# Kernel tuning notes

Measured on AMD Instinct MI355X. Metric: run time of the kernel, lower is better.

The kernel has to match this reference:

```python
"""Hybrid chunk-causal streaming-encoder trunk: two layers plus a final RMSNorm.

Even layers: stick-breaking attention (A) and differential attention with T5
relative-position bias (B) as parallel head groups sharing one combined input
projection and one output projection. Odd layers: chunkwise-recurrent
retention with multi-scale decay (C) and a chunked gMLP spatial-gating
token-mixing MLP (D) as parallel head groups, again with one input and one
output projection. Every layer is followed by a gated ConvFFN (causal
depthwise conv, width 3). Pre-RMSNorm, plain residual adds.

Input  x: (BATCH, SEQ, D_MODEL) float32
Output  : (BATCH, SEQ, D_MODEL)
"""
import math
import jax, jax.numpy as jnp
from jax import lax
import numpy as np

D_MODEL = 2048
BATCH = 2
SEQ = 4096
DEPTH = 2

CHUNK = 64
QBLOCK = 128
N_EVEN = (DEPTH + 1) // 2
N_ODD = DEPTH // 2
EPS = 1e-6

H_A = 8
DH_A = 128
H_B = 4
DK_B = 128
DV_B = 2 * DK_B
NUM_BUCKETS = 32
MAX_DISTANCE = 128
H_C = 4
DK_C = 128
DV_C = 2 * DK_C
ROPE_BASE = 10000.0
D_D = 1024
G_D = 4
SGU_LEN = 128
D_FF = 5632
CONV_WIDTH = 3

AB_IN = 3 * H_A * DH_A + 2 * H_B * 2 * DK_B + H_B * DV_B
AB_WIDTH = H_A * DH_A + H_B * DV_B
CD_IN = 2 * H_C * DK_C + 2 * H_C * DV_C + 2 * D_D
CD_WIDTH = H_C * DV_C + D_D


def _rmsnorm(x, g):
    x32 = x.astype(jnp.float32)
    y = x32 * lax.rsqrt(jnp.mean(x32 * x32, axis=-1, keepdims=True) + EPS)
    return (y * g.astype(jnp.float32)).astype(x.dtype)


def _layernorm(x, g, b):
    x32 = x.astype(jnp.float32)
    mu = jnp.mean(x32, axis=-1, keepdims=True)
    var = jnp.mean(jnp.square(x32 - mu), axis=-1, keepdims=True)
    y = (x32 - mu) * lax.rsqrt(var + EPS)
    return (y * g.astype(jnp.float32) + b.astype(jnp.float32)).astype(x.dtype)


def _heads(t, n_heads, dh):
    b, s, _ = t.shape
    return t.reshape(b, s, n_heads, dh).transpose(0, 2, 1, 3)


def _merge_heads(t):
    b, h, s, d = t.shape
    return t.transpose(0, 2, 1, 3).reshape(b, s, h * d)


def _rel_bucket(rel):
    """T5 bidirectional bucket of rel = key_pos - query_pos (int32)."""
    nb = NUM_BUCKETS // 2
    max_exact = nb // 2
    ret = jnp.where(rel > 0, nb, 0)
    n = jnp.abs(rel)
    n_f = jnp.maximum(n, 1).astype(jnp.float32)
    large = max_exact + (jnp.log(n_f / max_exact) / math.log(MAX_DISTANCE / max_exact)
                         * (nb - max_exact)).astype(jnp.int32)
    large = jnp.minimum(large, nb - 1)
    return ret + jnp.where(n < max_exact, n, large)


def _stick_breaking(q, k, v):
    """q,k,v: (B,H,S,d). A[t,s] = sigmoid(z_ts) * prod_{s<j<t} (1 - sigmoid(z_tj)), s < t."""
    b, h, s, dh = q.shape
    scale = dh ** -0.5
    kpos = jnp.arange(s)

    def block(i):
        start = i * QBLOCK
        qpos = start + jnp.arange(QBLOCK)
        q_blk = lax.dynamic_slice_in_dim(q, start, QBLOCK, axis=2)
        z = jnp.einsum('bhqd,bhkd->bhqk', q_blk, k).astype(jnp.float32) * scale
        earlier = kpos[None, :] < qpos[:, None]
        log_1m = jnp.where(earlier, jax.nn.log_sigmoid(-z), 0.0)
        after = lax.cumsum(log_1m, axis=3, reverse=True) - log_1m
        w = jnp.where(earlier, jnp.exp(jax.nn.log_sigmoid(z) + after), 0.0)
        return jnp.einsum('bhqk,bhkd->bhqd', w.astype(v.dtype), v)

    out = lax.map(block, jnp.arange(s // QBLOCK))
    return out.transpose(1, 2, 0, 3, 4).reshape(b, h, s, dh)


def _diff_attention(q1, q2, k1, k2, v, rel_bias, lam):
    """Differential attention with chunk-causal mask and T5 bias.
    q*,k*: (B,H,S,dk); v: (B,H,S,dv); rel_bias: (NUM_BUCKETS,H); lam scalar."""
    b, h, s, dk = q1.shape
    dv = v.shape[-1]
    scale = dk ** -0.5
    kpos = jnp.arange(s)

    def block(i):
        start = i * QBLOCK
        qpos = start + jnp.arange(QBLOCK)
        bucket = _rel_bucket(kpos[None, :] - qpos[:, None])
        bias = jnp.transpose(rel_bias[bucket], (2, 0, 1)).astype(jnp.float32)
        allowed = (kpos[None, :] // CHUNK) <= (qpos[:, None] // CHUNK)

        def probs(qq, kk):
            q_blk = lax.dynamic_slice_in_dim(qq, start, QBLOCK, axis=2)
            logits = jnp.einsum('bhqd,bhkd->bhqk', q_blk, kk).astype(jnp.float32) * scale + bias
            return jax.nn.softmax(jnp.where(allowed, logits, -jnp.inf), axis=-1)

        a = probs(q1, k1) - lam * probs(q2, k2)
        return jnp.einsum('bhqk,bhkd->bhqd', a.astype(v.dtype), v)

    out = lax.map(block, jnp.arange(s // QBLOCK))
    return out.transpose(1, 2, 0, 3, 4).reshape(b, h, s, dv)


def _rotary(t):
    """Rotate-half rotary on (B,H,S,d), float32."""
    s, d = t.shape[2], t.shape[3]
    inv_freq = ROPE_BASE ** (-jnp.arange(0, d, 2, dtype=jnp.float32) / d)
    ang = jnp.arange(s, dtype=jnp.float32)[:, None] * inv_freq[None, :]
    cos = jnp.concatenate([jnp.cos(ang), jnp.cos(ang)], axis=-1)
    sin = jnp.concatenate([jnp.sin(ang), jnp.sin(ang)], axis=-1)
    t1, t2 = jnp.split(t, 2, axis=-1)
    return t * cos + jnp.concatenate([-t2, t1], axis=-1) * sin


def _retention(q, k, v):
    """Chunkwise-recurrent retention, float32. q,k: (B,H,S,dk); v: (B,H,S,dv).
    Decay D[t,s] = gamma_h^|t-s| if chunk(s) <= chunk(t) else 0."""
    b, h, s, dk = q.shape
    dv = v.shape[-1]
    n = s // CHUNK
    log_g = jnp.log(1.0 - 2.0 ** (-5.0 - jnp.arange(h, dtype=jnp.float32)))
    idx = jnp.arange(CHUNK, dtype=jnp.float32)
    intra_decay = jnp.exp(log_g[:, None, None] * jnp.abs(idx[:, None] - idx[None, :]))
    q_decay = jnp.exp(log_g[:, None] * (idx + 1.0))
    k_decay = jnp.exp(log_g[:, None] * (CHUNK - 1.0 - idx))
    chunk_decay = jnp.exp(log_g * CHUNK)

    qc = q.reshape(b, h, n, CHUNK, dk)
    kc = k.reshape(b, h, n, CHUNK, dk)
    vc = v.reshape(b, h, n, CHUNK, dv)
    scores = jnp.einsum('bhncd,bhnmd->bhncm', qc, kc) * intra_decay[None, :, None]
    intra = jnp.einsum('bhncm,bhnme->bhnce', scores, vc)
    kv = jnp.einsum('bhncd,bhnce->bhnde', kc * k_decay[None, :, None, :, None], vc)

    def step(state, kv_n):
        return chunk_decay[None, :, None, None] * state + kv_n, state

    _, prev = lax.scan(step, jnp.zeros((b, h, dk, dv), jnp.float32),
                       kv.transpose(2, 0, 1, 3, 4))
    cross = jnp.einsum('bhncd,nbhde->bhnce', qc, prev) * q_decay[None, :, None, :, None]
    return (intra + cross).reshape(b, h, s, dv)


def _spatial_gate(v, w_s, b_s):
    """v: (B,S,D_D); w_s: (G_D,L,L); b_s: (G_D,L). Chunk-causal block-lower mask."""
    b, s, _ = v.shape
    vg = v.reshape(b, s // SGU_LEN, SGU_LEN, G_D, D_D // G_D)
    pos = jnp.arange(SGU_LEN)
    mask = (pos[None, :] // CHUNK) <= (pos[:, None] // CHUNK)
    w = jnp.where(mask[None], w_s, 0.0)
    out = jnp.einsum('gij,bnjgc->bnigc', w, vg) + b_s.T[None, None, :, :, None]
    return out.reshape(b, s, D_D)


def _mixer_ab(h, w_in, w_out, rel_bias, lam_vecs, subln_g, lam_init):
    b, s, _ = h.shape
    p = h @ w_in
    sa = H_A * DH_A
    sbq = H_B * 2 * DK_B
    qa, ka, va, qb, kb, vb = jnp.split(
        p, np.cumsum([sa, sa, sa, sbq, sbq])[:5].tolist(), axis=-1)
    o_a = _stick_breaking(_heads(qa, H_A, DH_A), _heads(ka, H_A, DH_A), _heads(va, H_A, DH_A))
    qb = qb.reshape(b, s, H_B, 2, DK_B).transpose(0, 2, 3, 1, 4)
    kb = kb.reshape(b, s, H_B, 2, DK_B).transpose(0, 2, 3, 1, 4)
    lv = lam_vecs.astype(jnp.float32)
    lam = jnp.exp(jnp.sum(lv[0] * lv[1])) - jnp.exp(jnp.sum(lv[2] * lv[3])) + lam_init
    o_b = _diff_attention(qb[:, :, 0], qb[:, :, 1], kb[:, :, 0], kb[:, :, 1],
                          _heads(vb, H_B, DV_B), rel_bias, lam)
    o_b = _rmsnorm(o_b, subln_g) * (1.0 - lam_init)
    return jnp.concatenate([_merge_heads(o_a), _merge_heads(o_b)], axis=-1) @ w_out


def _mixer_cd(h, w_in, w_out, ret_norm_g, ln_g, ln_b, sgu_w, sgu_b):
    sq = H_C * DK_C
    sv = H_C * DV_C
    qc, kc, vc, gc, zd = jnp.split(
        h @ w_in, np.cumsum([sq, sq, sv, sv])[:4].tolist(), axis=-1)
    q = _rotary(_heads(qc, H_C, DK_C).astype(jnp.float32)) * (DK_C ** -0.5)
    k = _rotary(_heads(kc, H_C, DK_C).astype(jnp.float32))
    y = _retention(q, k, _heads(vc, H_C, DV_C).astype(jnp.float32))
    y = _rmsnorm(y, ret_norm_g).astype(h.dtype)
    o_c = jax.nn.silu(gc) * _merge_heads(y)
    u, v = jnp.split(jax.nn.gelu(zd), 2, axis=-1)
    o_d = u * _spatial_gate(_layernorm(v, ln_g, ln_b), sgu_w, sgu_b)
    return jnp.concatenate([o_c, o_d], axis=-1) @ w_out


def _conv_ffn(h, w_up, conv_w, conv_b, w_down):
    s = h.shape[1]
    up = h @ w_up
    padded = jnp.pad(up, ((0, 0), (CONV_WIDTH - 1, 0), (0, 0)))
    c = conv_b + sum(conv_w[j] * padded[:, j:j + s] for j in range(CONV_WIDTH))
    a, g = jnp.split(c, 2, axis=-1)
    return (jax.nn.silu(g) * a) @ w_down


def setup_inputs(seed: int = 0) -> dict:
    key = jax.random.key(seed)
    ks = jax.random.split(key, 20)
    nrm = jax.random.normal
    f32 = jnp.float32
    return {
        "x": nrm(ks[0], (BATCH, SEQ, D_MODEL), f32),
        "norm_mix_g": 1.0 + 0.02 * nrm(ks[1], (DEPTH, D_MODEL), f32),
        "norm_ffn_g": 1.0 + 0.02 * nrm(ks[2], (DEPTH, D_MODEL), f32),
        "final_norm_g": 1.0 + 0.02 * nrm(ks[3], (D_MODEL,), f32),
        "rel_bias": 0.2 * nrm(ks[4], (NUM_BUCKETS, H_B), f32),
        "ab_w_in": nrm(ks[5], (N_EVEN, D_MODEL, AB_IN), f32) * D_MODEL ** -0.5,
        "ab_w_out": nrm(ks[6], (N_EVEN, AB_WIDTH, D_MODEL), f32) * AB_WIDTH ** -0.5,
        "diff_lambda": 0.1 * nrm(ks[7], (N_EVEN, 4, DK_B), f32),
        "diff_subln_g": 1.0 + 0.02 * nrm(ks[8], (N_EVEN, DV_B), f32),
        "cd_w_in": nrm(ks[9], (N_ODD, D_MODEL, CD_IN), f32) * D_MODEL ** -0.5,
        "cd_w_out": nrm(ks[10], (N_ODD, CD_WIDTH, D_MODEL), f32) * CD_WIDTH ** -0.5,
        "ret_norm_g": 1.0 + 0.02 * nrm(ks[11], (N_ODD, DV_C), f32),
        "sgu_ln_g": 1.0 + 0.02 * nrm(ks[12], (N_ODD, D_D), f32),
        "sgu_ln_b": 0.02 * nrm(ks[13], (N_ODD, D_D), f32),
        "sgu_w": nrm(ks[14], (N_ODD, G_D, SGU_LEN, SGU_LEN), f32) * SGU_LEN ** -0.5,
        "sgu_b": 1.0 + 0.02 * nrm(ks[15], (N_ODD, G_D, SGU_LEN), f32),
        "ffn_w_up": nrm(ks[16], (DEPTH, D_MODEL, 2 * D_FF), f32) * D_MODEL ** -0.5,
        "ffn_conv_w": nrm(ks[17], (DEPTH, CONV_WIDTH, 2 * D_FF), f32) * CONV_WIDTH ** -0.5,
        "ffn_conv_b": 0.02 * nrm(ks[18], (DEPTH, 2 * D_FF), f32),
        "ffn_w_down": nrm(ks[19], (DEPTH, D_FF, D_MODEL), f32) * D_FF ** -0.5,
    }


def reference(x, norm_mix_g, norm_ffn_g, final_norm_g, rel_bias, ab_w_in, ab_w_out,
              diff_lambda, diff_subln_g, cd_w_in, cd_w_out, ret_norm_g, sgu_ln_g,
              sgu_ln_b, sgu_w, sgu_b, ffn_w_up, ffn_conv_w, ffn_conv_b, ffn_w_down):
    for layer in range(DEPTH):
        h = _rmsnorm(x, norm_mix_g[layer])
        j = layer // 2
        if layer % 2 == 0:
            lam_init = 0.8 - 0.6 * math.exp(-0.3 * layer)
            x = x + _mixer_ab(h, ab_w_in[j], ab_w_out[j], rel_bias, diff_lambda[j],
                              diff_subln_g[j], lam_init)
        else:
            x = x + _mixer_cd(h, cd_w_in[j], cd_w_out[j], ret_norm_g[j], sgu_ln_g[j],
                              sgu_ln_b[j], sgu_w[j], sgu_b[j])
        h = _rmsnorm(x, norm_ffn_g[layer])
        x = x + _conv_ffn(h, ffn_w_up[layer], ffn_conv_w[layer], ffn_conv_b[layer],
                          ffn_w_down[layer])
    return _rmsnorm(x, final_norm_g)
```

## Files before the change

### kernel.hip

```cpp
#include <hip/hip_runtime.h>
#include <hip/hip_bf16.h>
#include <cstdio>
#include <cstdint>

#ifndef PROBE_PHASE
#define PROBE_PHASE -1
#endif
#ifndef PROBE_SEL
#define PROBE_SEL 0
#endif
#ifndef PROBE_NPH
#define PROBE_NPH 1
#endif
#ifndef MK_PER_PHASE
#define MK_PER_PHASE 0
#endif

namespace pg8 {
#define PG8_LAS __attribute__((address_space(3)))
typedef unsigned short bf16_t;
typedef short bf16x8 __attribute__((ext_vector_type(8)));
typedef float f32x4 __attribute__((ext_vector_type(4)));
typedef unsigned u32x4 __attribute__((ext_vector_type(4)));
constexpr int BM = 256, BK = 64, HALF = 128, HTB = HALF * BK * 2, STAGE_BYTES = 8 * HTB, NXCD = 8, WGM = 8;

__host__ __device__ __forceinline__ int lds_byte(int r, int c) { const int st = (r >> 4) * 2 + (c >> 5), rr = r & 15, cc = c & 31, ob = rr * 64 + cc * 2; return st * 1024 + (ob ^ (((ob >> 9) & 1) << 5)); }
__host__ __device__ __forceinline__ void stage_rc(int b, int& R, int& C) { const int st = b / 1024, sb = b % 1024, swz = sb ^ (((sb >> 9) & 1) << 5); R = (st >> 1) * 16 + swz / 64; C = (st & 1) * 32 + (swz % 64) / 2; }
__host__ __device__ __forceinline__ int perm32(int rho) { const int n = rho >> 4, i = rho & 15; return 8 * (i >> 2) + 4 * n + (i & 3); }

struct Unit { int pm, pn; };
struct Gemm { const bf16_t* A; const bf16_t* Bt; int M, N, K; };

struct StaticOrder {
    int nM, nN, nwg, G, c;
    __host__ __device__ void init(int M, int N, int G_, int c_) { nM = M / BM; nN = N / BM; nwg = nM * nN; G = G_; c = c_; }
    __host__ __device__ __attribute__((always_inline)) bool next(int i, Unit& u) const {
        const long L = (long)i * G + c; if (L >= nwg) return false;
        int wgid = (int)L; { const int q = nwg / NXCD, r = nwg % NXCD, xcd = wgid % NXCD, off = wgid / NXCD; wgid = (xcd < r ? xcd * (q + 1) : r * (q + 1) + (xcd - r) * q) + off; }
        const int nig = WGM * nN, gid = wgid / nig, fm = gid * WGM, gsz = (nM - fm) < WGM ? (nM - fm) : WGM;
        u.pm = fm + ((wgid % nig) % gsz); u.pn = (wgid % nig) / gsz; return true;
    }
    __device__ __forceinline__ void a_ready(const Unit&) const {}
    __device__ __forceinline__ void done(const Unit&) const {}
};

__device__ __forceinline__ unsigned cvt_pk_bf16(float lo, float hi) { unsigned r; asm volatile("v_cvt_pk_bf16_f32 %0, %1, %2" : "=v"(r) : "v"(lo), "v"(hi)); return r; }

__device__ __forceinline__ float gelu_tanh_e(float x) { const float u = 0.7978845608028654f * (x + 0.044715f * x * x * x); const float t = 1.f - 2.f / (__expf(2.f * u) + 1.f); return 0.5f * x * (1.f + t); }
struct EpiBf16 {
    static constexpr bool PERM = true, AFTER_DRAIN = false;
    bf16_t* O; int ldc; const unsigned long long* ss; unsigned long long* lnsum; int ln_pn0, ln_pn1;
    __device__ __forceinline__ void operator()(const f32x4 (&acc)[2][2][4][2], const Unit& u, int wr, int wc, int fr, int fq) const {
        const int row0 = u.pm * BM + wr * 64 + fr; const int col0 = u.pn * BM + wc * 32 + 8 * fq;
        const bool do_ln = lnsum != nullptr && u.pn >= ln_pn0 && u.pn < ln_pn1;
        unsigned long long ssv[2][4];
#pragma unroll
        for (int ai = 0; ai < 2; ++ai)
#pragma unroll
            for (int m = 0; m < 4; ++m) ssv[ai][m] = ss ? __hip_atomic_load(ss + row0 + ai * HALF + m * 16, __ATOMIC_RELAXED, __HIP_MEMORY_SCOPE_AGENT) : 0ull;
#pragma unroll
        for (int ai = 0; ai < 2; ++ai)
#pragma unroll
            for (int m = 0; m < 4; ++m) { const int row = row0 + ai * HALF + m * 16; bf16_t* rowp = O + (size_t)row * ldc + col0;
                const float sc = ss ? __builtin_amdgcn_rsqf((float)ssv[ai][m] * (1.f / 16777216.f / 2048.f) + 1e-6f) : 1.f;
                float s1 = 0.f, s2 = 0.f;
#pragma unroll
                for (int bj = 0; bj < 2; ++bj) { const f32x4 v0 = acc[ai][bj][m][0] * sc, v1 = acc[ai][bj][m][1] * sc;
                    u32x4 w; w.x = cvt_pk_bf16(v0[0], v0[1]); w.y = cvt_pk_bf16(v0[2], v0[3]); w.z = cvt_pk_bf16(v1[0], v1[1]); w.w = cvt_pk_bf16(v1[2], v1[3]);
                    *(u32x4*)(rowp + bj * HALF) = w;
                    if (do_ln) {
#pragma unroll
                        for (int q = 0; q < 4; ++q) { const float a = gelu_tanh_e(v0[q]), b = gelu_tanh_e(v1[q]); s1 += a + b; s2 += a * a + b * b; } } }
                if (do_ln) { s1 += __shfl_xor(s1, 16); s1 += __shfl_xor(s1, 32); s2 += __shfl_xor(s2, 16); s2 += __shfl_xor(s2, 32);
                    if (fq == 0) { atomicAdd(lnsum + 2 * row, (unsigned long long)(long long)(s1 * 16777216.f)); atomicAdd(lnsum + 2 * row + 1, (unsigned long long)(long long)(s2 * 16777216.f)); } } }
    }
};
struct EpiRes {
    static constexpr bool PERM = true, AFTER_DRAIN = false;
    const float* basef; bf16_t* xb; int ldc; unsigned long long* ss;
    __device__ __forceinline__ void operator()(const f32x4 (&acc)[2][2][4][2], const Unit& u, int wr, int wc, int fr, int fq) const {
        const int row0 = u.pm * BM + wr * 64 + fr; const int col0 = u.pn * BM + wc * 32 + 8 * fq;
        f32x4 b0[2][4][2], b1[2][4][2];
#pragma unroll
        for (int ai = 0; ai < 2; ++ai)
#pragma unroll
            for (int m = 0; m < 4; ++m) { const size_t off = (size_t)(row0 + ai * HALF + m * 16) * ldc + col0;
#pragma unroll
                for (int bj = 0; bj < 2; ++bj) {
                    if (basef) { b0[ai][m][bj] = *(const f32x4*)(basef + off + bj * HALF); b1[ai][m][bj] = *(const f32x4*)(basef + off + bj * HALF + 4); }
                    else { const u32x4 w = *(const u32x4*)(xb + off + bj * HALF);
                        b0[ai][m][bj] = (f32x4){__builtin_bit_cast(float, w.x << 16), __builtin_bit_cast(float, w.x & 0xffff0000u), __builtin_bit_cast(float, w.y << 16), __builtin_bit_cast(float, w.y & 0xffff0000u)};
                        b1[ai][m][bj] = (f32x4){__builtin_bit_cast(float, w.z << 16), __builtin_bit_cast(float, w.z & 0xffff0000u), __builtin_bit_cast(float, w.w << 16), __builtin_bit_cast(float, w.w & 0xffff0000u)}; } } }
#pragma unroll
        for (int ai = 0; ai < 2; ++ai)
#pragma unroll
            for (int m = 0; m < 4; ++m) { const int row = row0 + ai * HALF + m * 16; const size_t off = (size_t)row * ldc + col0; float sq = 0.f;
#pragma unroll
                for (int bj = 0; bj < 2; ++bj) {
                    const f32x4 o0 = b0[ai][m][bj] + acc[ai][bj][m][0], o1 = b1[ai][m][bj] + acc[ai][bj][m][1];
                    u32x4 w; w.x = cvt_pk_bf16(o0[0], o0[1]); w.y = cvt_pk_bf16(o0[2], o0[3]); w.z = cvt_pk_bf16(o1[0], o1[1]); w.w = cvt_pk_bf16(o1[2], o1[3]);
                    *(u32x4*)(xb + off + bj * HALF) = w;
#pragma unroll
                    for (int q = 0; q < 4; ++q) { const unsigned ww = q == 0 ? w.x : q == 1 ? w.y : q == 2 ? w.z : w.w; const float lo = __builtin_bit_cast(float, ww << 16), hi = __builtin_bit_cast(float, ww & 0xffff0000u); sq += lo * lo + hi * hi; } }
                sq += __shfl_xor(sq, 16); sq += __shfl_xor(sq, 32);
                if (fq == 0) atomicAdd(ss + row, (unsigned long long)(sq * 16777216.f)); }
    }
};

struct EpiConv {
    static constexpr bool PERM = true, AFTER_DRAIN = false;
    bf16_t* act; const unsigned long long* ss; const float* cw; const float* cb; bf16_t* halo; PG8_LAS unsigned char* lds0;
    static constexpr int NFF = 5632, NFF2 = 11264;
    static constexpr int HX = STAGE_BYTES + 1024, CPAR = HX + 4096;
    __device__ __forceinline__ static int hxi(int wr, int ai, int rs, int bj, int wc, int fq) { return ((((((wr * 2 + ai) * 2 + rs) * 2 + bj) * 4 + wc) * 4 + fq) * 16); }
    __device__ __forceinline__ static u32x4 bperm4(int addr, u32x4 v) {
        u32x4 r; r.x = (unsigned)__builtin_amdgcn_ds_bpermute(addr, (int)v.x); r.y = (unsigned)__builtin_amdgcn_ds_bpermute(addr, (int)v.y);
        r.z = (unsigned)__builtin_amdgcn_ds_bpermute(addr, (int)v.z); r.w = (unsigned)__builtin_amdgcn_ds_bpermute(addr, (int)v.w); return r; }
    __device__ __forceinline__ void operator()(const f32x4 (&acc)[2][2][4][2], const Unit& u, int wr, int wc, int fr, int fq) const {
        asm volatile("" : "+v"(fr), "+v"(fq));
        typedef float f32x2 __attribute__((ext_vector_type(2)));
        const int lane = fq * 16 + fr, tid = (wr * 4 + wc) * 64 + lane;
        { PG8_LAS unsigned* cp = (PG8_LAS unsigned*)(lds0 + CPAR);
#pragma unroll
          for (int e = 0; e < 2; ++e) { const int idx = tid * 2 + e, bj = idx >> 9, j = (idx >> 7) & 3, c = idx & 127; const int gcol = bj * NFF + u.pn * 128 + c;
              const float f = (j < 3 ? cw[(size_t)j * NFF2 + gcol] : cb[gcol]) * (bj ? -1.4426950408889634f : -0.6931471805599453f);
              const unsigned b = cvt_pk_bf16(f, 0.f) & 0xffffu;
              cp[idx] = j < 3 ? ((c & 1) ? (b << 16) : b) : __builtin_bit_cast(unsigned, f); } }
        u32x4 pk[2][2][4];
        unsigned long long ssv[2][4];
#pragma unroll
        for (int ai = 0; ai < 2; ++ai)
#pragma unroll
            for (int m = 0; m < 4; ++m) ssv[ai][m] = __hip_atomic_load(ss + u.pm * BM + ai * HALF + wr * 64 + m * 16 + fr, __ATOMIC_RELAXED, __HIP_MEMORY_SCOPE_AGENT);
#pragma unroll
        for (int ai = 0; ai < 2; ++ai)
#pragma unroll
            for (int m = 0; m < 4; ++m) {
                const float sc = __builtin_amdgcn_rsqf((float)ssv[ai][m] * (1.f / 16777216.f / 2048.f) + 1e-6f);
#pragma unroll
                for (int bj = 0; bj < 2; ++bj) { const f32x4 v0 = acc[ai][bj][m][0] * sc, v1 = acc[ai][bj][m][1] * sc;
                    pk[ai][bj][m] = (u32x4){cvt_pk_bf16(v0[0], v0[1]), cvt_pk_bf16(v0[2], v0[3]), cvt_pk_bf16(v1[0], v1[1]), cvt_pk_bf16(v1[2], v1[3])}; } }
        const int pcol = u.pn * 256 + wc * 32 + 8 * fq;
        if (fr >= 14) {
#pragma unroll
            for (int ai = 0; ai < 2; ++ai)
#pragma unroll
                for (int bj = 0; bj < 2; ++bj) *(PG8_LAS u32x4*)(lds0 + HX + hxi(wr, ai, fr - 14, bj, wc, fq)) = pk[ai][bj][3];
            if (wr == 1) {
#pragma unroll
                for (int bj = 0; bj < 2; ++bj) *(u32x4*)(halo + ((size_t)u.pm * 4 + 2 + (fr - 14)) * NFF2 + pcol + bj * HALF) = pk[1][bj][3]; } }
        if (wr == 0 && fr < 2) {
#pragma unroll
            for (int bj = 0; bj < 2; ++bj) *(u32x4*)(halo + ((size_t)u.pm * 4 + fr) * NFF2 + pcol + bj * HALF) = pk[0][bj][0]; }
        asm volatile("s_waitcnt lgkmcnt(0)" ::: "memory"); __builtin_amdgcn_s_barrier(); asm volatile("" ::: "memory");
        const int i1 = ((lane & 48) | ((fr + 15) & 15)) * 4, i2 = ((lane & 48) | ((fr + 14) & 15)) * 4;
        const int ca = u.pn * 128 + wc * 32 + 8 * fq;
        typedef __bf16 bf16x2_t __attribute__((ext_vector_type(2)));
#define PG8_W(v_, q_) ((q_) == 0 ? (v_).x : (q_) == 1 ? (v_).y : (q_) == 2 ? (v_).z : (v_).w)
#define PG8_DOT2(x_, w_, c_) __builtin_amdgcn_fdot2_f32_bf16(__builtin_bit_cast(bf16x2_t, (unsigned)(x_)), __builtin_bit_cast(bf16x2_t, (unsigned)(w_)), (c_), false)
        u32x4 wt[2][3][2]; f32x4 bs[2][2];
        { const PG8_LAS unsigned* cpl = (const PG8_LAS unsigned*)(lds0 + CPAR) + wc * 32 + 8 * fq;
#pragma unroll
          for (int bj = 0; bj < 2; ++bj) {
#pragma unroll
              for (int j = 0; j < 3; ++j) { wt[bj][j][0] = *(const PG8_LAS u32x4*)(cpl + bj * 512 + j * 128); wt[bj][j][1] = *(const PG8_LAS u32x4*)(cpl + bj * 512 + j * 128 + 4); }
              bs[bj][0] = *(const PG8_LAS f32x4*)(cpl + bj * 512 + 384); bs[bj][1] = *(const PG8_LAS f32x4*)(cpl + bj * 512 + 388); } }
#pragma unroll
        for (int ai = 0; ai < 2; ++ai) {
            const bool top = (wr == 0 && ai == 0);
            u32x4 q1[2], q2[2];
            if (top) { q1[0] = (u32x4){0u, 0u, 0u, 0u}; q1[1] = q1[0]; q2[0] = q1[0]; q2[1] = q1[0]; }
            else { const int swr = wr == 1 ? 0 : 1, sai = wr == 1 ? ai : 0;
#pragma unroll
                for (int bj = 0; bj < 2; ++bj) { const u32x4 h14 = *(const PG8_LAS u32x4*)(lds0 + HX + hxi(swr, sai, 0, bj, wc, fq)), h15 = *(const PG8_LAS u32x4*)(lds0 + HX + hxi(swr, sai, 1, bj, wc, fq));
                    q1[bj] = h15; q2[bj] = fr == 0 ? h14 : h15; } }
#pragma unroll
            for (int m = 0; m < 4; ++m) {
                float cv[2][8];
#pragma unroll
                for (int bj = 0; bj < 2; ++bj) { const u32x4 cur = pk[ai][bj][m];
                    const u32x4 s1 = bperm4(i1, cur), s2 = bperm4(i2, cur);
                    const u32x4 p1 = fr == 0 ? q1[bj] : s1, p2 = fr < 2 ? q2[bj] : s2;
                    q1[bj] = s1; q2[bj] = s2;
#pragma unroll
                    for (int c = 0; c < 8; ++c) { const int q = c >> 1;
                        float y;
                        asm("v_dot2_f32_bf16 %0, %1, %2, %3" : "=v"(y) : "v"(PG8_W(p2, q)), "v"(PG8_W(wt[bj][0][c >> 2], c & 3)), "v"(bs[bj][c >> 2][c & 3]));
                        y = PG8_DOT2(PG8_W(p1, q), PG8_W(wt[bj][1][c >> 2], c & 3), y);
                        cv[bj][c] = PG8_DOT2(PG8_W(cur, q), PG8_W(wt[bj][2][c >> 2], c & 3), y); } }
                float o[8];
#pragma unroll
                for (int q = 0; q < 4; ++q) { const f32x2 t = {cv[1][2 * q], cv[1][2 * q + 1]}, av = {cv[0][2 * q], cv[0][2 * q + 1]};
                    const f32x2 e = {__builtin_amdgcn_exp2f(t.x), __builtin_amdgcn_exp2f(t.y)}; const f32x2 d = e + 1.f;
                    const f32x2 r = {__builtin_amdgcn_rcpf(d.x), __builtin_amdgcn_rcpf(d.y)}; const f32x2 ov = av * t * r; o[2 * q] = ov.x; o[2 * q + 1] = ov.y; }
                u32x4 out; out.x = cvt_pk_bf16(o[0], o[1]); out.y = cvt_pk_bf16(o[2], o[3]); out.z = cvt_pk_bf16(o[4], o[5]); out.w = cvt_pk_bf16(o[6], o[7]);
                const int row = u.pm * BM + ai * HALF + wr * 64 + m * 16 + fr;
                if (!(top && m == 0 && fr < 2)) *(u32x4*)(act + (size_t)row * NFF + ca) = out;
                __builtin_amdgcn_sched_barrier(0); } }
#undef PG8_DOT2
#undef PG8_W
    }
};

struct EpiFinal {
    static constexpr bool PERM = true, AFTER_DRAIN = true;
    const bf16_t* xb; int ldc; unsigned long long* ss; unsigned* cnt; const float* g; float* out;
    __device__ __forceinline__ void fused(f32x4 (&acc)[2][2][4][2], const Unit& u, int wr, int wc, int fr, int fq, PG8_LAS unsigned char* lds, int wid, int lane) const {
        const int row0 = u.pm * BM + wr * 64 + fr; const int col0 = u.pn * BM + wc * 32 + 8 * fq;
        u32x4 bw[2][4][2];
#pragma unroll
        for (int ai = 0; ai < 2; ++ai)
#pragma unroll
            for (int m = 0; m < 4; ++m)
#pragma unroll
                for (int bj = 0; bj < 2; ++bj) bw[ai][m][bj] = *(const u32x4*)(xb + (size_t)(row0 + ai * HALF + m * 16) * ldc + col0 + bj * HALF);
        float sqv[2][4];
#pragma unroll
        for (int ai = 0; ai < 2; ++ai)
#pragma unroll
            for (int m = 0; m < 4; ++m) { float sq = 0.f;
#pragma unroll
                for (int bj = 0; bj < 2; ++bj) { const u32x4 w = bw[ai][m][bj];
                    const f32x4 b0 = {__builtin_bit_cast(float, w.x << 16), __builtin_bit_cast(float, w.x & 0xffff0000u), __builtin_bit_cast(float, w.y << 16), __builtin_bit_cast(float, w.y & 0xffff0000u)};
                    const f32x4 b1 = {__builtin_bit_cast(float, w.z << 16), __builtin_bit_cast(float, w.z & 0xffff0000u), __builtin_bit_cast(float, w.w << 16), __builtin_bit_cast(float, w.w & 0xffff0000u)};
                    const f32x4 o0 = b0 + acc[ai][bj][m][0], o1 = b1 + acc[ai][bj][m][1]; acc[ai][bj][m][0] = o0; acc[ai][bj][m][1] = o1;
                    sq += (o0[0] * o0[0] + o0[1] * o0[1]) + (o0[2] * o0[2] + o0[3] * o0[3]) + (o1[0] * o1[0] + o1[1] * o1[1]) + (o1[2] * o1[2] + o1[3] * o1[3]); }
                sq += __shfl_xor(sq, 16); sq += __shfl_xor(sq, 32); sqv[ai][m] = sq; }
        unsigned long long keep = 0ull, kr[2][4];
        if (fq == 0) {
#pragma unroll
            for (int ai = 0; ai < 2; ++ai)
#pragma unroll
                for (int m = 0; m < 4; ++m) kr[ai][m] = atomicAdd(ss + row0 + ai * HALF + m * 16, (unsigned long long)(sqv[ai][m] * 16777216.f));
#pragma unroll
            for (int ai = 0; ai < 2; ++ai)
#pragma unroll
                for (int m = 0; m < 4; ++m) keep += kr[ai][m]; }
        asm volatile("s_waitcnt vmcnt(0)" :: "v"((unsigned)keep), "v"((unsigned)(keep >> 32)) : "memory");
        if (lane == 0) __hip_atomic_fetch_add(cnt + 64 * u.pm, 1u, __ATOMIC_RELAXED, __HIP_MEMORY_SCOPE_AGENT);
        if (wid == 0) { unsigned sp = 0;
            while ((unsigned)__builtin_amdgcn_readfirstlane(__hip_atomic_load(cnt + 64 * u.pm, __ATOMIC_RELAXED, __HIP_MEMORY_SCOPE_AGENT)) < 64u) { __builtin_amdgcn_s_sleep(2); if (++sp > (1u << 22)) break; } }
        asm volatile("s_waitcnt vmcnt(0) lgkmcnt(0)" ::: "memory"); __builtin_amdgcn_s_barrier(); asm volatile("" ::: "memory");
        unsigned long long ssv[2][4];
#pragma unroll
        for (int ai = 0; ai < 2; ++ai)
#pragma unroll
            for (int m = 0; m < 4; ++m) ssv[ai][m] = __hip_atomic_load(ss + row0 + ai * HALF + m * 16, __ATOMIC_RELAXED, __HIP_MEMORY_SCOPE_AGENT);
#pragma unroll
        for (int ai = 0; ai < 2; ++ai)
#pragma unroll
            for (int m = 0; m < 4; ++m) { const int row = row0 + ai * HALF + m * 16; const size_t off = (size_t)row * ldc + col0;
                const float rstd = __builtin_amdgcn_rsqf((float)ssv[ai][m] * (1.f / 16777216.f / 2048.f) + 1e-6f);
#pragma unroll
                for (int bj = 0; bj < 2; ++bj) { const f32x4 g0 = *(const f32x4*)(g + col0 + bj * HALF), g1 = *(const f32x4*)(g + col0 + bj * HALF + 4);
                    *(f32x4*)(out + off + bj * HALF) = acc[ai][bj][m][0] * rstd * g0; *(f32x4*)(out + off + bj * HALF + 4) = acc[ai][bj][m][1] * rstd * g1; } }
    }
};

template <class Epi, class Sched, bool ALIGN_EPI = false, bool SP2 = false>
__device__ __forceinline__ void gemm_phase(PG8_LAS unsigned char* lds, const Gemm g, const Sched& S, const Epi& E, const int tid) {
    const int wid = __builtin_amdgcn_readfirstlane(tid >> 6), lane = tid & 63, wr = wid >> 2, wc = wid & 3, fr = lane & 15, fq = lane >> 4;
    const int K = g.K, nt = K / BK;
    unsigned voffA[2], voffB[2];
#pragma unroll
    for (int i = 0; i < 2; ++i) { int R, C; stage_rc(tid * 16 + i * 8192, R, C); const int Rb = Epi::PERM ? ((R & ~31) + perm32(R & 31)) : R;
        voffA[i] = (unsigned)(R * K + C) * 2u; voffB[i] = (unsigned)(Rb * K + C) * 2u; }
    const size_t kstep = (size_t)(BK * 2);
    const size_t hstep = (size_t)HALF * K * 2;
    const size_t tstep = 2 * hstep;
    const unsigned ldsw = (unsigned)wid * 1024u;
    const int aoff = lds_byte(wr * 64 + fr, fq * 8), boff = lds_byte(wc * 32 + fr, fq * 8);
#define PG8_SA(b, h) (((b) * 2 + (h)) * HTB)
#define PG8_SB(b, h) ((4 + (b) * 2 + (h)) * HTB)
#define PG8_STAGE(bufoff, gbase, voff) do { _Pragma("unroll") for (int _i = 0; _i < 2; ++_i) \
        __builtin_amdgcn_global_load_lds((const unsigned*)((const char*)(gbase) + (voff)[_i]), (PG8_LAS unsigned*)(lds + (bufoff) + ldsw + _i * 8192), 16, 0, 0); } while (0)
#define PG8_LDA(dst, b, h) do { _Pragma("unroll") for (int m = 0; m < 4; ++m) _Pragma("unroll") for (int k = 0; k < 2; ++k) dst[m][k] = *(const PG8_LAS bf16x8*)(lds + PG8_SA(b, h) + aoff + m * 2048 + k * 1024); } while (0)
#define PG8_LDB(dst, b, h) do { _Pragma("unroll") for (int n = 0; n < 2; ++n) _Pragma("unroll") for (int k = 0; k < 2; ++k) dst[n][k] = *(const PG8_LAS bf16x8*)(lds + PG8_SB(b, h) + boff + n * 2048 + k * 1024); } while (0)
#define PG8_MMA(ai, bj, At, Bt) do { __builtin_amdgcn_s_setprio(1); _Pragma("unroll") for (int m = 0; m < 4; ++m) _Pragma("unroll") for (int n = 0; n < 2; ++n) _Pragma("unroll") for (int k = 0; k < 2; ++k) \
        acc[ai][bj][m][n] = __builtin_amdgcn_mfma_f32_16x16x32_bf16(Bt[n][k], At[m][k], acc[ai][bj][m][n], 0, 0, 0); __builtin_amdgcn_s_setprio(0); } while (0)
#define PG8_WAIT_V(n) asm volatile("s_waitcnt vmcnt(" #n ")" ::: "memory")
#define PG8_WAIT_L(n) asm volatile("s_waitcnt lgkmcnt(" #n ")" ::: "memory")
#define PG8_BAR __builtin_amdgcn_s_barrier()
#define PG8_SCHED __builtin_amdgcn_sched_barrier(0)
    Unit cur, nxt; int ui = 0;
    if (!S.next(0, cur)) return;
    f32x4 acc[2][2][4][2];
#pragma unroll
    for (int a = 0; a < 2; ++a)
#pragma unroll
        for (int b = 0; b < 2; ++b)
#pragma unroll
            for (int m = 0; m < 4; ++m)
#pragma unroll
                for (int n = 0; n < 2; ++n) acc[a][b][m][n] = (f32x4){0.f, 0.f, 0.f, 0.f};
    bf16x8 At[4][2], B0[2][2], B1[2][2];
    const char* cA = (const char*)g.A + (size_t)cur.pm * tstep; const char* cB = (const char*)g.Bt + (size_t)cur.pn * tstep;
    S.a_ready(cur);
    if constexpr (SP2) {
        PG8_STAGE(PG8_SB(0, 0), cB, voffB); PG8_STAGE(PG8_SB(0, 1), cB + hstep, voffB); PG8_STAGE(PG8_SA(0, 0), cA, voffA); PG8_STAGE(PG8_SA(0, 1), cA + hstep, voffA);
        if (wr == 1) PG8_BAR;
        PG8_WAIT_V(2); PG8_BAR;
        PG8_STAGE(PG8_SB(1, 0), cB + kstep, voffB); PG8_STAGE(PG8_SA(1, 0), cA + kstep, voffA); PG8_STAGE(PG8_SB(1, 1), cB + hstep + kstep, voffB);
        PG8_WAIT_V(6); PG8_BAR;
    } else {
        PG8_STAGE(PG8_SB(0, 0), cB, voffB); PG8_STAGE(PG8_SA(0, 0), cA, voffA); PG8_STAGE(PG8_SB(0, 1), cB + hstep, voffB); PG8_STAGE(PG8_SA(0, 1), cA + hstep, voffA);
        if (wr == 1) PG8_BAR;
        PG8_WAIT_V(4); PG8_BAR;
        PG8_STAGE(PG8_SB(1, 0), cB + kstep, voffB); PG8_STAGE(PG8_SA(1, 0), cA + kstep, voffA); PG8_STAGE(PG8_SB(1, 1), cB + hstep + kstep, voffB);
        PG8_WAIT_V(6); PG8_BAR;
    }
    for (;;) {
        const bool has_next = S.next(ui + 1, nxt);
        const char* nA = has_next ? (const char*)g.A + (size_t)nxt.pm * tstep : cA; const char* nB = has_next ? (const char*)g.Bt + (size_t)nxt.pn * tstep : cB;
        for (int t = 0; t < nt; t += 2) {
            const bool last = (t == nt - 2);
            const char* a1 = cA + (size_t)(t + 1) * kstep;
            const char* a2 = last ? nA : cA + (size_t)(t + 2) * kstep; const char* b2 = last ? nB : cB + (size_t)(t + 2) * kstep;
            const char* a3 = a2 + kstep; const char* b3 = b2 + kstep;
            if (last && has_next) S.a_ready(nxt);
            if constexpr (SP2) {
            PG8_LDB(B0, 0, 0); PG8_LDB(B1, 0, 1); PG8_SCHED; PG8_LDA(At, 0, 0); PG8_STAGE(PG8_SA(1, 1), a1 + hstep, voffA);
            PG8_WAIT_V(8); PG8_WAIT_L(0); PG8_BAR; PG8_MMA(0, 0, At, B0); PG8_MMA(0, 1, At, B1); PG8_BAR; PG8_SCHED;
            PG8_LDA(At, 0, 1); PG8_STAGE(PG8_SB(0, 0), b2, voffB); PG8_STAGE(PG8_SB(0, 1), b2 + hstep, voffB); PG8_STAGE(PG8_SA(0, 0), a2, voffA);
            PG8_WAIT_V(8); PG8_WAIT_L(0); PG8_BAR; PG8_MMA(1, 0, At, B0); PG8_MMA(1, 1, At, B1); PG8_BAR; PG8_SCHED;
            PG8_LDB(B0, 1, 0); PG8_LDB(B1, 1, 1); PG8_SCHED; PG8_LDA(At, 1, 0); PG8_STAGE(PG8_SA(0, 1), a2 + hstep, voffA);
            PG8_WAIT_V(8); PG8_WAIT_L(0); PG8_BAR; PG8_MMA(0, 0, At, B0); PG8_MMA(0, 1, At, B1); PG8_BAR; PG8_SCHED;
            PG8_LDA(At, 1, 1); PG8_STAGE(PG8_SB(1, 0), b3, voffB); PG8_STAGE(PG8_SB(1, 1), b3 + hstep, voffB); PG8_STAGE(PG8_SA(1, 0), a3, voffA);
            PG8_WAIT_V(8); PG8_WAIT_L(0); PG8_BAR; PG8_MMA(1, 0, At, B0); PG8_MMA(1, 1, At, B1); PG8_BAR; PG8_SCHED;
            } else {
            PG8_LDB(B0, 0, 0); PG8_SCHED; PG8_LDA(At, 0, 0); PG8_STAGE(PG8_SA(1, 1), a1 + hstep, voffA);
            PG8_WAIT_L(8); PG8_BAR; PG8_WAIT_L(0); PG8_MMA(0, 0, At, B0); PG8_BAR; PG8_SCHED;
            PG8_LDB(B1, 0, 1); PG8_STAGE(PG8_SB(0, 0), b2, voffB);
            PG8_BAR; PG8_WAIT_L(0); PG8_MMA(0, 1, At, B1); PG8_BAR;
            PG8_LDA(At, 0, 1); PG8_STAGE(PG8_SA(0, 0), a2, voffA);
            PG8_BAR; PG8_WAIT_L(0); PG8_MMA(1, 0, At, B0); PG8_BAR; PG8_SCHED;
            PG8_STAGE(PG8_SB(0, 1), b2 + hstep, voffB);
            PG8_WAIT_V(6); PG8_BAR; PG8_MMA(1, 1, At, B1); PG8_BAR;
            PG8_LDB(B0, 1, 0); PG8_SCHED; PG8_LDA(At, 1, 0); PG8_STAGE(PG8_SA(0, 1), a2 + hstep, voffA);
            PG8_WAIT_L(8); PG8_BAR; PG8_WAIT_L(0); PG8_MMA(0, 0, At, B0); PG8_BAR; PG8_SCHED;
            PG8_LDB(B1, 1, 1); PG8_STAGE(PG8_SB(1, 0), b3, voffB);
            PG8_BAR; PG8_WAIT_L(0); PG8_MMA(0, 1, At, B1); PG8_BAR;
            PG8_LDA(At, 1, 1); PG8_STAGE(PG8_SA(1, 0), a3, voffA);
            PG8_BAR; PG8_WAIT_L(0); PG8_MMA(1, 0, At, B0); PG8_BAR; PG8_SCHED;
            PG8_STAGE(PG8_SB(1, 1), b3 + hstep, voffB);
            PG8_WAIT_V(6); PG8_BAR; PG8_MMA(1, 1, At, B1); PG8_BAR;
            }
        }
        if constexpr (ALIGN_EPI) { if (wr == 0) PG8_BAR; }
        if constexpr (!Epi::AFTER_DRAIN) { E(acc, cur, wr, wc, fr, fq); S.done(cur); }
        if (!has_next) break;
#pragma unroll
        for (int a = 0; a < 2; ++a)
#pragma unroll
            for (int b = 0; b < 2; ++b)
#pragma unroll
                for (int m = 0; m < 4; ++m)
#pragma unroll
                    for (int n = 0; n < 2; ++n) acc[a][b][m][n] = (f32x4){0.f, 0.f, 0.f, 0.f};
        cur = nxt; cA = nA; cB = nB; ++ui;
        if constexpr (ALIGN_EPI) { if (wr == 1) PG8_BAR; }
    }
    PG8_WAIT_V(0);
    if constexpr (!ALIGN_EPI) { if (wr == 0) PG8_BAR; }
    PG8_BAR;
    if constexpr (Epi::AFTER_DRAIN) { E.fused(acc, cur, wr, wc, fr, fq, lds, wid, lane); }
#undef PG8_SA
#undef PG8_SB
#undef PG8_STAGE
#undef PG8_LDA
#undef PG8_LDB
#undef PG8_MMA
#undef PG8_WAIT_V
#undef PG8_WAIT_L
#undef PG8_BAR
#undef PG8_SCHED
}
}

constexpr int DM = 2048, BATCH = 2, SEQ = 4096, MTOK = BATCH * SEQ;
constexpr int AB_IN = 6144, CD_IN = 5120, DFF = 5632, DFF2 = 11264;
constexpr float EPS = 1e-6f;
constexpr int NWAVES = 8;

#define GAS __attribute__((address_space(1)))
#define LAS __attribute__((address_space(3)))
typedef unsigned short bf16;
typedef unsigned v4u __attribute__((ext_vector_type(4)));
typedef unsigned v2u __attribute__((ext_vector_type(2)));
typedef float f32x4 __attribute__((ext_vector_type(4)));
typedef float f32x16 __attribute__((ext_vector_type(16)));
typedef short bf16x8 __attribute__((ext_vector_type(8)));
typedef short s16x4 __attribute__((ext_vector_type(4)));
typedef GAS unsigned gu32;
#define RLX_AGENT __ATOMIC_RELAXED, __HIP_MEMORY_SCOPE_AGENT
#define LDS_WAIT() asm volatile("s_waitcnt lgkmcnt(0)" ::: "memory")
#define VM_WAIT() asm volatile("s_waitcnt vmcnt(0)" ::: "memory")
__device__ __forceinline__ unsigned f2bf(float f) { unsigned u = __builtin_bit_cast(unsigned, f); return (u + 0x7fffu + ((u >> 16) & 1u)) >> 16; }
__device__ __forceinline__ unsigned pk2(float lo, float hi) { return f2bf(lo) | (f2bf(hi) << 16); }
__device__ __forceinline__ float bf2f(unsigned u16) { return __builtin_bit_cast(float, u16 << 16); }
__device__ __forceinline__ float bflo(unsigned w) { return __builtin_bit_cast(float, w << 16); }
__device__ __forceinline__ float bfhi(unsigned w) { return __builtin_bit_cast(float, w & 0xffff0000u); }
__device__ __forceinline__ float wave_sum(float v) {
#pragma unroll
    for (int o = 1; o < 64; o <<= 1) v += __shfl_xor(v, o);
    return v;
}
__device__ __forceinline__ float gelu_tanh(float x) {
    const float u = 0.7978845608028654f * (x + 0.044715f * x * x * x);
    const float t = 1.f - 2.f / (__expf(2.f * u) + 1.f);
    return 0.5f * x * (1.f + t);
}
__device__ __forceinline__ float silu_f(float x) { return x / (1.f + __expf(-x)); }

constexpr size_t MiB = 1u << 20;
constexpr size_t WS_CTL = 0, CTL_ZERO_BYTES = 1 * MiB;
constexpr size_t WS_SS = 128 * 1024;
constexpr size_t WS_LNS = 512 * 1024;
constexpr size_t WS_CNT = 768 * 1024;
constexpr size_t WS_SCAL = 1 * MiB;
constexpr size_t WS_ROPE = 2 * MiB;
constexpr size_t WS_W_ABIN = 4 * MiB;
constexpr size_t WS_W_ABOUT = WS_W_ABIN + 24 * MiB;
constexpr size_t WS_W_CDIN = WS_W_ABOUT + 8 * MiB;
constexpr size_t WS_W_CDOUT = WS_W_CDIN + 20 * MiB;
constexpr size_t WS_W_UP0 = WS_W_CDOUT + 8 * MiB;
constexpr size_t WS_W_UP1 = WS_W_UP0 + 44 * MiB;
constexpr size_t WS_W_DN0 = WS_W_UP1 + 44 * MiB;
constexpr size_t WS_W_DN1 = WS_W_DN0 + 22 * MiB;
constexpr size_t WS_XN = WS_W_DN1 + 22 * MiB;
constexpr size_t WS_O = WS_XN + 32 * MiB;
constexpr size_t WS_X = WS_O + 32 * MiB;
constexpr size_t WS_ACT = WS_X + 64 * MiB;
constexpr size_t WS_R1 = WS_ACT + 88 * MiB;
constexpr size_t WS_P = WS_R1;
constexpr size_t WS_OB = WS_R1 + 96 * MiB;
constexpr size_t WS_KV = WS_R1 + 96 * MiB;
constexpr size_t WS_PREV = WS_KV + 64 * MiB;
constexpr size_t WS_UP = WS_R1;
constexpr size_t WS_HALO = WS_R1 + 192 * MiB;
constexpr size_t WS_SCR = WS_HALO + 4 * MiB;
constexpr size_t WS_END = WS_SCR + 32 * MiB;

constexpr int RING_BYTES = 131072;
constexpr int LDSCTL_OFF = RING_BYTES, MISC_OFF = LDSCTL_OFF + 320;
constexpr int LDS_BYTES = 147456;

#define XB_TMO      128
#define XB_XCNT(j)  (256  + 64 * (j))
#define XB_XSUB(j)  (1280 + 64 * (j))
#define XB_XGEN(j)  (2304 + 64 * (j))
#define XB_TOP      3328
#define XB_TOPGEN   3392
#define XCD_BAR_WORDS 3456
#define XB_SPIN_CAP (1u << 20)
__device__ __forceinline__ unsigned xb_ld(unsigned* p)              { return __hip_atomic_load(p, __ATOMIC_RELAXED, __HIP_MEMORY_SCOPE_AGENT); }
__device__ __forceinline__ unsigned xb_add(unsigned* p, unsigned v) { return __hip_atomic_fetch_add(p, v, __ATOMIC_RELAXED, __HIP_MEMORY_SCOPE_AGENT); }
__device__ __forceinline__ unsigned xb_xcc_id() { return (unsigned)__builtin_amdgcn_s_getreg((3 << 11) | 20) & 0xFu; }
#define XB_SPIN(cond, bar) do { unsigned _sp = 0; while (cond) { __builtin_amdgcn_s_sleep(1); \
    if ((++_sp & 255u) == 0u) { if (xb_ld(&(bar)[XB_TMO])) break; if (_sp > XB_SPIN_CAP) { atomicAdd(&(bar)[XB_TMO], 1u); break; } } } } while (0)
#ifndef XB_FLAT
#define XB_FLAT 0
#endif
struct XcdBarrier { unsigned* bar; unsigned x; volatile LAS unsigned* st; };
#if XB_FLAT == 1
__device__ __forceinline__ XcdBarrier xcd_barrier_post(unsigned* bar, volatile LAS unsigned* st) {
    XcdBarrier b; b.bar = bar; b.x = xb_xcc_id(); b.st = st;
    return b;
}
__device__ __forceinline__ void xcd_barrier(const XcdBarrier& b) {
    asm volatile("s_waitcnt vmcnt(0)" ::: "memory");
    __syncthreads();
    if (threadIdx.x < 64) {
        unsigned* bar = b.bar; const unsigned ln = threadIdx.x;
        const unsigned k = b.st[0];
        const unsigned target = (k + 1u) * (gridDim.x * gridDim.y * gridDim.z);
        if (ln == 0) {
            __builtin_amdgcn_fence(__ATOMIC_RELEASE, "agent");
            asm volatile("s_waitcnt vmcnt(0)" ::: "memory");
            (void)__hip_atomic_fetch_add(&bar[XB_XSUB(b.x)], 1u, __ATOMIC_RELAXED, __HIP_MEMORY_SCOPE_AGENT);
            b.st[0] = k + 1u; }
        unsigned sp = 0u;
        for (;;) {
            unsigned v = ln < 16u ? xb_ld(&bar[XB_XSUB(ln)]) : 0u;
            v += __shfl_xor(v, 1); v += __shfl_xor(v, 2); v += __shfl_xor(v, 4); v += __shfl_xor(v, 8);
            v = __builtin_amdgcn_readfirstlane(v);
            if (v >= target) break;
            __builtin_amdgcn_s_sleep(1);
            if ((++sp & 255u) == 0u) { if (__builtin_amdgcn_readfirstlane(xb_ld(&bar[XB_TMO]))) break; if (sp > XB_SPIN_CAP) { if (ln == 0) atomicAdd(&bar[XB_TMO], 1u); break; } }
        }
        __builtin_amdgcn_fence(__ATOMIC_ACQUIRE, "agent");
        asm volatile("s_waitcnt vmcnt(0)" ::: "memory");
    }
    __syncthreads();
}
#else
__device__ __forceinline__ XcdBarrier xcd_barrier_post(unsigned* bar, volatile LAS unsigned* st) {
    XcdBarrier b; b.bar = bar; b.x = xb_xcc_id(); b.st = st;
    if (threadIdx.x == 0) (void)xb_add(&bar[XB_XCNT(b.x)], 1u);
    return b;
}
__device__ __forceinline__ void xcd_barrier_complete(unsigned* bar, unsigned x, unsigned& nloc, unsigned& nx) {
    const unsigned G = gridDim.x * gridDim.y * gridDim.z;
    unsigned sum, cnt, mine, sp = 0u;
    for (;;) {
        sum = 0u; cnt = 0u; mine = 0u;
#pragma unroll
        for (unsigned j = 0; j < 16; ++j) { const unsigned c = xb_ld(&bar[XB_XCNT(j)]); sum += c; cnt += (c > 0u) ? 1u : 0u; mine = (j == x) ? c : mine; }
        if (sum == G) break;
        __builtin_amdgcn_s_sleep(1);
        if ((++sp & 255u) == 0u) { if (xb_ld(&bar[XB_TMO])) break; if (sp > XB_SPIN_CAP) { atomicAdd(&bar[XB_TMO], 1u); break; } }
    }
    nloc = mine > 0u ? mine : 1u; nx = cnt > 0u ? cnt : 1u;
}
__device__ __forceinline__ void xcd_barrier(const XcdBarrier& b) {
    asm volatile("s_waitcnt vmcnt(0)" ::: "memory");
    __syncthreads();
    if (threadIdx.x == 0) {
        unsigned* bar = b.bar;
        __builtin_amdgcn_s_waitcnt(0);
        unsigned nloc = b.st[0], nx = b.st[1];
        if (nloc == 0u) { xcd_barrier_complete(bar, b.x, nloc, nx); b.st[0] = nloc; b.st[1] = nx; }
        const unsigned old = xb_add(&bar[XB_XSUB(b.x)], 1u);
        const unsigned gen = old / nloc;
#if XB_FLAT == 2
        if (old + 1u == (gen + 1u) * nloc) {
            __builtin_amdgcn_fence(__ATOMIC_RELEASE, "agent");
            asm volatile("s_waitcnt vmcnt(0)" ::: "memory");
            (void)__hip_atomic_fetch_add(&bar[XB_TOP], 1u, __ATOMIC_RELAXED, __HIP_MEMORY_SCOPE_AGENT); }
        { const unsigned target = (gen + 1u) * nx;
          XB_SPIN(xb_ld(&bar[XB_TOP]) < target, bar); }
        __builtin_amdgcn_fence(__ATOMIC_ACQUIRE, "agent");
        asm volatile("s_waitcnt vmcnt(0)" ::: "memory");
#elif XB_FLAT == 3
        if (old + 1u == (gen + 1u) * nloc) {
            __builtin_amdgcn_fence(__ATOMIC_RELEASE, "agent");
            asm volatile("s_waitcnt vmcnt(0)" ::: "memory");
            (void)__hip_atomic_fetch_add(&bar[XB_TOP], 1u, __ATOMIC_RELAXED, __HIP_MEMORY_SCOPE_AGENT);
            { const unsigned target = (gen + 1u) * nx;
              XB_SPIN(xb_ld(&bar[XB_TOP]) < target, bar); }
            __builtin_amdgcn_fence(__ATOMIC_ACQUIRE, "agent");
            (void)__hip_atomic_fetch_add(&bar[XB_XGEN(b.x)], 1u, __ATOMIC_RELAXED, __HIP_MEMORY_SCOPE_AGENT);
            asm volatile("s_waitcnt vmcnt(0)" ::: "memory");
        } else {
            XB_SPIN(xb_ld(&bar[XB_XGEN(b.x)]) == gen, bar);
            __builtin_amdgcn_fence(__ATOMIC_ACQUIRE, "agent");
            asm volatile("s_waitcnt vmcnt(0)" ::: "memory");
        }
#else
        if (old + 1u == (gen + 1u) * nloc) {
            __builtin_amdgcn_fence(__ATOMIC_RELEASE, "agent");
            asm volatile("s_waitcnt vmcnt(0)" ::: "memory");
            const unsigned og = xb_add(&bar[XB_TOP], 1u);
            const unsigned tg = og / nx;
            if (og + 1u == (tg + 1u) * nx) xb_add(&bar[XB_TOPGEN], 1u);
            else XB_SPIN(xb_ld(&bar[XB_TOPGEN]) == tg, bar);
            __builtin_amdgcn_fence(__ATOMIC_ACQUIRE, "agent");
            xb_add(&bar[XB_XGEN(b.x)], 1u);
            asm volatile("s_waitcnt vmcnt(0)" ::: "memory");
        } else {
            XB_SPIN(xb_ld(&bar[XB_XGEN(b.x)]) == gen, bar);
            __builtin_amdgcn_fence(__ATOMIC_ACQUIRE, "agent");
            asm volatile("s_waitcnt vmcnt(0)" ::: "memory");
        }
#endif
    }
    __syncthreads();
}

#endif

#ifndef ATT_SDEPTH
#define ATT_SDEPTH 1
#endif
namespace att {
constexpr int D = 128, QBLK = 32, KVBLK = 64;
constexpr float SCALE = 0.088388347648318440f;
constexpr float THR = 8.f;
constexpr int SHM_V = KVBLK * D * 2, SHM_K = KVBLK * D * 2;
constexpr int OFF_WS = 2 * SHM_V + 2 * SHM_K;
constexpr int OFF_TB = OFF_WS + 8 * 64 * 4;
constexpr int OFF_FLG = OFF_TB + 448 * 4;
#define KSWZ(row, colB) ((row) * 256 + ((colB) ^ (((row) & 7) << 4)))
#define SBAR() __builtin_amdgcn_sched_barrier(0)
__device__ __forceinline__ int crow(int r, int hi) { return (r & 3) + 8 * (r >> 2) + 4 * hi; }
__device__ __forceinline__ unsigned cvtpk(float lo, float hi) { unsigned r; asm volatile("v_cvt_pk_bf16_f32 %0, %1, %2" : "=v"(r) : "v"(lo), "v"(hi)); return r; }

__device__ __forceinline__ void partialSM(f32x16& p0, f32x16& p1, float& m_reg, float& mn, float& alpha) {
  constexpr float C = SCALE * 1.4426950408889634f;
  float pmax = p0[0];
#pragma unroll
  for (int r = 1; r < 16; ++r) pmax = fmaxf(pmax, p0[r]);
#pragma unroll
  for (int r = 0; r < 16; ++r) pmax = fmaxf(pmax, p1[r]);
  { auto rr = __builtin_amdgcn_permlane32_swap(__float_as_uint(pmax), __float_as_uint(pmax), false, false);
    pmax = fmaxf(__uint_as_float(rr[0]), __uint_as_float(rr[1])); }
  if (__builtin_expect(__all(pmax - m_reg <= THR / SCALE), 1)) { mn = m_reg; alpha = 1.f; }
  else { mn = fmaxf(m_reg, pmax); alpha = __builtin_amdgcn_exp2f((m_reg - mn) * C); m_reg = mn; }
  float mnC = -mn * C;
#pragma unroll
  for (int r = 0; r < 16; ++r) p0[r] = fmaf(p0[r], C, mnC);
#pragma unroll
  for (int r = 0; r < 16; ++r) p1[r] = fmaf(p1[r], C, mnC);
#pragma unroll
  for (int r = 0; r < 16; ++r) p0[r] = __builtin_amdgcn_exp2f(p0[r]);
}
#define PK4(P, BASE, OUT) do { unsigned a0 = cvtpk(P[BASE + 0], P[BASE + 1]), a1 = cvtpk(P[BASE + 2], P[BASE + 3]);   \
    unsigned b0 = cvtpk(P[BASE + 4], P[BASE + 5]), b1 = cvtpk(P[BASE + 6], P[BASE + 7]);                              \
    auto r0 = __builtin_amdgcn_permlane32_swap(a0, b0, false, false); auto r1 = __builtin_amdgcn_permlane32_swap(a1, b1, false, false); \
    v4u w = {r0[0], r1[0], r0[1], r1[1]}; OUT = *reinterpret_cast<bf16x8*>(&w); } while (0)
__device__ __forceinline__ void finishSM(f32x16& p0, f32x16& p1, float alpha, float& l_reg, bf16x8& pa0, bf16x8& pa1, bf16x8& pa2, bf16x8& pa3) {
#pragma unroll
  for (int r = 0; r < 16; ++r) p1[r] = __builtin_amdgcn_exp2f(p1[r]);
  float ps = 0;
#pragma unroll
  for (int r = 0; r < 16; ++r) ps += p0[r];
#pragma unroll
  for (int r = 0; r < 16; ++r) ps += p1[r];
  { auto rr = __builtin_amdgcn_permlane32_swap(__float_as_uint(ps), __float_as_uint(ps), false, false);
    ps = __uint_as_float(rr[0]) + __uint_as_float(rr[1]); }
  l_reg = l_reg * alpha + ps;
  PK4(p0, 0, pa0); PK4(p0, 8, pa1); PK4(p1, 0, pa2); PK4(p1, 8, pa3);
}
__device__ __forceinline__ void packP(const f32x16& p0, const f32x16& p1, bf16x8& pa0, bf16x8& pa1, bf16x8& pa2, bf16x8& pa3) {
  PK4(p0, 0, pa0); PK4(p0, 8, pa1); PK4(p1, 0, pa2); PK4(p1, 8, pa3);
}
__device__ __forceinline__ void qkt(f32x16& p0, f32x16& p1, const char* Ks, const bf16x8* qr, int r32, int hi) {
  p0 = f32x16{}; p1 = f32x16{};
#pragma unroll
  for (int d0 = 0; d0 < 8; ++d0) { int cb = (d0 * 16 + hi * 8) * 2;
    bf16x8 b0 = *reinterpret_cast<const bf16x8*>(Ks + KSWZ(r32, cb));
    bf16x8 b1 = *reinterpret_cast<const bf16x8*>(Ks + KSWZ(32 + r32, cb));
    p0 = __builtin_amdgcn_mfma_f32_32x32x16_bf16(b0, qr[d0], p0, 0, 0, 0);
    p1 = __builtin_amdgcn_mfma_f32_32x32x16_bf16(b1, qr[d0], p1, 0, 0, 0); }
}
__device__ __forceinline__ int v_st(int k, int c) { const int kk = (k & ~0xC) | ((k & 4) << 1) | ((k & 8) >> 1); return ((kk >> 3) * 4 + (c >> 5)) * 512 + ((kk & 7) * 32 + (c & 31)) * 2; }
__device__ __forceinline__ int v_rd_base(int lane) { return ((lane & 3) << 3) | (((lane >> 2) & 3) << 6) | (((lane >> 4) & 1) << 5) | (((lane >> 5) & 1) << 8); }
constexpr int v_rd_off(int d0, int ks, int half) { return d0 * 512 + ks * 4096 + half * 2048; }
template <int OFF> __device__ __forceinline__ s16x4 tr_read(int vb) {
  s16x4 r; asm volatile("ds_read_b64_tr_b16 %0, %1 offset:%2" : "=&v"(r) : "v"(vb), "i"(OFF) : "memory"); return r;
}
template <int D0> __device__ __forceinline__ void pv_one(f32x16& od, int vb, bf16x8 pa0, bf16x8 pa1, bf16x8 pa2, bf16x8 pa3) {
  const s16x4 l0 = tr_read<v_rd_off(D0, 0, 0)>(vb), h0 = tr_read<v_rd_off(D0, 0, 1)>(vb), l1 = tr_read<v_rd_off(D0, 1, 0)>(vb), h1 = tr_read<v_rd_off(D0, 1, 1)>(vb);
  const s16x4 l2 = tr_read<v_rd_off(D0, 2, 0)>(vb), h2 = tr_read<v_rd_off(D0, 2, 1)>(vb), l3 = tr_read<v_rd_off(D0, 3, 0)>(vb), h3 = tr_read<v_rd_off(D0, 3, 1)>(vb);
  asm volatile("s_waitcnt lgkmcnt(0)" ::: "memory"); SBAR();
#define PKV(L, H) (bf16x8){L[0], L[1], L[2], L[3], H[0], H[1], H[2], H[3]}
  od = __builtin_amdgcn_mfma_f32_32x32x16_bf16(pa0, PKV(l0, h0), od, 0, 0, 0);
  od = __builtin_amdgcn_mfma_f32_32x32x16_bf16(pa1, PKV(l1, h1), od, 0, 0, 0);
  od = __builtin_amdgcn_mfma_f32_32x32x16_bf16(pa2, PKV(l2, h2), od, 0, 0, 0);
  od = __builtin_amdgcn_mfma_f32_32x32x16_bf16(pa3, PKV(l3, h3), od, 0, 0, 0);
#undef PKV
}
__device__ __forceinline__ void pv_d0(f32x16* o, int vb, bf16x8 pa0, bf16x8 pa1, bf16x8 pa2, bf16x8 pa3) {
  pv_one<0>(o[0], vb, pa0, pa1, pa2, pa3); pv_one<1>(o[1], vb, pa0, pa1, pa2, pa3); pv_one<2>(o[2], vb, pa0, pa1, pa2, pa3); pv_one<3>(o[3], vb, pa0, pa1, pa2, pa3);
}

__device__ __forceinline__ void* uniform_ptr(const void* p) { const unsigned long long v = (unsigned long long)p;
  const unsigned lo = (unsigned)__builtin_amdgcn_readfirstlane((int)(unsigned)v), hi = (unsigned)__builtin_amdgcn_readfirstlane((int)(unsigned)(v >> 32)); return (void*)(((unsigned long long)hi << 32) | lo); }
__device__ __forceinline__ bf16x8 mk8a(s16x4 l, s16x4 h) { return (bf16x8){l[0], l[1], l[2], l[3], h[0], h[1], h[2], h[3]}; }
__device__ __forceinline__ bf16x8 bload16(__amdgpu_buffer_rsrc_t rs, int voff, int soff) {
  const v4u w = __builtin_amdgcn_raw_buffer_load_b128(rs, voff, soff, 0); return __builtin_bit_cast(bf16x8, w); }
template <int LDP, int LDO>
__device__ __forceinline__ void attnB_unit(const bf16* __restrict__ Qb, const bf16* Pbase, int koff, int voff, float* __restrict__ Ob, int qb, char* lds) {
  const __amdgpu_buffer_rsrc_t rs = __builtin_amdgcn_make_buffer_rsrc(uniform_ptr(Pbase), 0, SEQ * LDP * 2, 0x00020000);
  int tid = threadIdx.x; asm volatile("" : "+v"(tid));
  const int wid = tid >> 6, lane = tid & 63, r32 = lane & 31, hi = lane >> 5;
  char* V_lds = lds; char* K_lds = lds + 2 * SHM_V;
  float* ws = (float*)(lds + OFF_WS) + wid * 64; float* li_l = ws; float* al_l = ws + 32;
  const float* tb = (const float*)(lds + OFF_TB);
  float m_reg = -1e30f, l_reg = 0; f32x16 o[4] = {}; bf16x8 qr[8];
  const bf16* Qw = Qb + (long)(wid * QBLK + r32) * LDP + hi * 8;
#pragma unroll
  for (int d0 = 0; d0 < 8; ++d0) qr[d0] = *reinterpret_cast<const bf16x8*>(Qw + d0 * 16);
  const int sr = tid >> 4, sc = (tid & 15) * 8, vst0 = v_st(sr, sc), vst1 = v_st(32 + sr, sc);
  const int vb0 = (int)(uintptr_t)V_lds + v_rd_base(lane);
  constexpr int SDEPTH = ATT_SDEPTH;
  struct { bf16x8 vs0, vs1, ks0, ks1; } sr_[SDEPTH];
  const int vo0 = (sr * LDP + sc) * 2, vo1 = vo0 + 32 * LDP * 2;
#define SLOAD(i, k0) do { const int sV_ = (voff + (k0) * LDP) * 2, sK_ = (koff + (k0) * LDP) * 2; \
    sr_[i].vs0 = bload16(rs, vo0, sV_); sr_[i].vs1 = bload16(rs, vo1, sV_); sr_[i].ks0 = bload16(rs, vo0, sK_); sr_[i].ks1 = bload16(rs, vo1, sK_); } while (0)
#define SWRITE(b, i) do { *(bf16x8*)(V_lds + (b) * SHM_V + vst0) = sr_[i].vs0;          \
    *(bf16x8*)(V_lds + (b) * SHM_V + vst1) = sr_[i].vs1; int kc = sc * 2;               \
    *(bf16x8*)(K_lds + (b) * SHM_K + KSWZ(sr, kc)) = sr_[i].ks0;                       \
    *(bf16x8*)(K_lds + (b) * SHM_K + KSWZ(32 + sr, kc)) = sr_[i].ks1; } while (0)
#define SWAIT() do { if constexpr (SDEPTH == 2) asm volatile("s_waitcnt vmcnt(4)" ::: "memory"); else asm volatile("s_waitcnt vmcnt(0)" ::: "memory"); } while (0)
#define RESC(a) do { if (__any((a) < 1.f)) { if (hi == 0) al_l[r32] = (a); asm volatile("s_waitcnt lgkmcnt(0)" ::: "memory"); \
    _Pragma("unroll") for (int d = 0; d < 4; ++d) _Pragma("unroll") for (int r = 0; r < 16; ++r) o[d][r] *= al_l[crow(r, hi)]; } } while (0)
  const int NT = 4 * qb + 4, chunk_w = 4 * qb + (wid >> 1);
  const int ib0 = 4 * hi - 256 * qb - 32 * wid - r32 + 127 + 256;
#ifdef NO_FIX
#define FIX(P0, P1, j) do {} while (0)
#else
#define FIX(P0, P1, j) do { if ((j) > chunk_w) { _Pragma("unroll") for (int r = 0; r < 16; ++r) { P0[r] = -1e30f; P1[r] = -1e30f; } } \
    else if ((j) >= NT - 6) { const float* tbj = tb + (ib0 + 64 * (j)); \
      _Pragma("unroll") for (int r = 0; r < 16; ++r) { P0[r] += tbj[(r & 3) + 8 * (r >> 2)]; P1[r] += tbj[32 + (r & 3) + 8 * (r >> 2)]; } } } while (0)
#endif
  f32x16 pA0, pA1, pB0, pB1; float mnA, mnB, alA, alB; bf16x8 pa0, pa1, pa2, pa3;
  constexpr int SE = 0, SO = SDEPTH - 1;
  SLOAD(SE, 0); asm volatile("s_waitcnt vmcnt(0)" ::: "memory"); SWRITE(0, SE); __syncthreads();
  qkt(pA0, pA1, K_lds, qr, r32, hi); FIX(pA0, pA1, 0); partialSM(pA0, pA1, m_reg, mnA, alA);
  SLOAD(SO, KVBLK); if constexpr (SDEPTH == 2) { if (2 < NT) SLOAD(SE, 2 * KVBLK); }
  SWAIT(); SWRITE(1, SO); __syncthreads();
  for (int j = 1; j + 1 < NT; j += 2) {
    SBAR(); qkt(pB0, pB1, K_lds + SHM_K, qr, r32, hi);
    finishSM(pA0, pA1, alA, l_reg, pa0, pa1, pa2, pa3); SBAR();
    SLOAD(SO, (j + SDEPTH) * KVBLK); SBAR();
    pv_d0(o, vb0, pa0, pa1, pa2, pa3); FIX(pB0, pB1, j); partialSM(pB0, pB1, m_reg, mnB, alB);
    __syncthreads(); SWAIT(); SWRITE(0, SE);
    RESC(alB); __syncthreads();
    SBAR(); qkt(pA0, pA1, K_lds, qr, r32, hi);
    finishSM(pB0, pB1, alB, l_reg, pa0, pa1, pa2, pa3); SBAR();
    if (SDEPTH == 1 || j + 3 < NT) SLOAD(SE, (j + 1 + SDEPTH) * KVBLK); SBAR();
    pv_d0(o, vb0 + SHM_V, pa0, pa1, pa2, pa3); FIX(pA0, pA1, j + 1); partialSM(pA0, pA1, m_reg, mnA, alA);
    __syncthreads(); SWAIT(); SWRITE(1, SO);
    RESC(alA); __syncthreads();
  }
  SBAR(); qkt(pB0, pB1, K_lds + SHM_K, qr, r32, hi);
  finishSM(pA0, pA1, alA, l_reg, pa0, pa1, pa2, pa3); SBAR();
  pv_d0(o, vb0, pa0, pa1, pa2, pa3); FIX(pB0, pB1, NT - 1); partialSM(pB0, pB1, m_reg, mnB, alB);
  __syncthreads(); RESC(alB);
  finishSM(pB0, pB1, alB, l_reg, pa0, pa1, pa2, pa3); SBAR();
  pv_d0(o, vb0 + SHM_V, pa0, pa1, pa2, pa3);
  if (hi == 0) li_l[r32] = l_reg; asm volatile("s_waitcnt lgkmcnt(0)" ::: "memory");
  float rli[16];
#pragma unroll
  for (int r = 0; r < 16; ++r) rli[r] = __builtin_amdgcn_rcpf(li_l[crow(r, hi)]);
  float* Ow = Ob + (long)(wid * QBLK) * LDO;
#pragma unroll
  for (int r = 0; r < 16; ++r) { int orow = crow(r, hi);
#pragma unroll
    for (int d0 = 0; d0 < 4; ++d0) Ow[(long)orow * LDO + d0 * 32 + r32] = o[d0][r] * rli[r]; }
  __syncthreads();
#undef SLOAD
#undef SWRITE
#undef SWAIT
#undef RESC
#undef FIX
}

__device__ __forceinline__ void glds16_asm(const void* gsrc, unsigned lds_dst) { unsigned keep;
  asm volatile("s_mov_b32 %0, m0\n\ts_mov_b32 m0, %2\n\ts_nop 0\n\tglobal_load_lds_dwordx4 %1, off\n\ts_mov_b32 m0, %0" : "=&s"(keep) : "v"(gsrc), "s"(lds_dst) : "memory"); }
constexpr int B2_K = 0, B2_V = 2 * SHM_K, B2_P = B2_V + 4 * SHM_V, B2_X = 131072 + 1024;
constexpr int B2_AL = B2_X, B2_FL = B2_AL + 1024, B2_LI = B2_FL + 64, B2_TB = B2_LI + 512;
template <int LDP, int LDO>
__device__ __forceinline__ void attnB2_unit(const bf16* __restrict__ Qb, const bf16* Pbase, int koff, int voff, float* __restrict__ Ob, int q128, char* lds, int sel = 0) {
  int tid = threadIdx.x; asm volatile("" : "+v"(tid));
  const int wid = __builtin_amdgcn_readfirstlane(tid >> 6), lane = tid & 63, r32 = lane & 31, hi = lane >> 5, pw = wid & 3;
  const int NT = 2 * q128 + 2;
  const unsigned lbase = (unsigned)__builtin_amdgcn_readfirstlane((int)(uintptr_t)lds);
  const bf16* Ksrc; const bf16* Vsrc[4];
  { const int row0 = 8 * wid + (lane >> 4), row1 = row0 + 4;
    Ksrc = Pbase + koff + (size_t)row0 * LDP + (((lane & 15) ^ (row0 & 7)) << 3);
    (void)row1; }
  const int kx1 = (int)((((lane & 15) ^ ((8 * wid + (lane >> 4) + 4) & 7)) << 3)) - (int)((((lane & 15) ^ ((8 * wid + (lane >> 4)) & 7)) << 3));
#pragma unroll
  for (int q = 0; q < 4; ++q) { const int ci = wid * 4 + q, vt = ci >> 4, cs = ci & 15, st = cs * 2 + (lane >> 5);
    const int kk = (st >> 2) * 8 + ((lane >> 2) & 7), k = (kk & ~0xC) | ((kk & 4) << 1) | ((kk & 8) >> 1), c = vt * 128 + (st & 3) * 32 + (lane & 3) * 8;
    Vsrc[q] = Pbase + voff + (size_t)k * LDP + c; }
#define B2DMA_K(t_, b_) do { const bf16* ks_ = Ksrc + (size_t)(t_) * KVBLK * LDP; const unsigned kd_ = (unsigned)__builtin_amdgcn_readfirstlane((int)(lbase + B2_K + (b_) * SHM_K + wid * 2048)); \
    glds16_asm(ks_, kd_); glds16_asm(ks_ + 4 * LDP + kx1, kd_ + 1024); } while (0)
#define B2DMA_V(t_, b_) do { _Pragma("unroll") for (int q = 0; q < 4; ++q) { const int ci_ = wid * 4 + q; \
      glds16_asm(Vsrc[q] + (size_t)(t_) * KVBLK * LDP, (unsigned)__builtin_amdgcn_readfirstlane((int)(lbase + B2_V + (b_) * 2 * SHM_V + (ci_ >> 4) * SHM_V + (ci_ & 15) * 1024))); } } while (0)
#define B2SYNC() do { asm volatile("s_waitcnt vmcnt(0)" ::: "memory"); __syncthreads(); } while (0)
  typedef __attribute__((address_space(3))) float lds_f32; typedef __attribute__((address_space(3))) int lds_i32;
  lds_f32* al_s = (lds_f32*)(uintptr_t)(lbase + B2_AL); lds_i32* fl_s = (lds_i32*)(uintptr_t)(lbase + B2_FL); lds_f32* li_s = (lds_f32*)(uintptr_t)(lbase + B2_LI);
  B2DMA_K(0, 0); B2DMA_V(0, 0); B2DMA_K(1, 1);
  if (wid < 4) {
    const float* tb = (const float*)(lds + B2_TB);
    const int chunk_w = 2 * q128 + (pw >> 1);
    const int ib0 = 4 * hi - 128 * q128 - 32 * pw - r32 + 127 + 256;
    float m_reg = -1e30f, l_reg = 0.f; bf16x8 qr[8];
    { const bf16* Qw = Qb + (long)(pw * QBLK + r32) * LDP + hi * 8;
#pragma unroll
      for (int d0 = 0; d0 < 8; ++d0) qr[d0] = *reinterpret_cast<const bf16x8*>(Qw + d0 * 16); }
    B2SYNC();
#define B2PROD(t_) do { f32x16 p0, p1; qkt(p0, p1, lds + B2_K + ((t_) & 1) * SHM_K, qr, r32, hi); \
      if ((t_) > chunk_w) { _Pragma("unroll") for (int r = 0; r < 16; ++r) { p0[r] = -1e30f; p1[r] = -1e30f; } } \
      else if ((t_) >= NT - 4) { const float* tbj = tb + (ib0 + 64 * (t_)); \
        _Pragma("unroll") for (int r = 0; r < 16; ++r) { p0[r] += tbj[(r & 3) + 8 * (r >> 2)]; p1[r] += tbj[32 + (r & 3) + 8 * (r >> 2)]; } } \
      float mn_, al_; partialSM(p0, p1, m_reg, mn_, al_); bf16x8 pa0, pa1, pa2, pa3; finishSM(p0, p1, al_, l_reg, pa0, pa1, pa2, pa3); \
      char* pb_ = lds + B2_P + ((((t_) & 1) * 4 + pw) * 4) * 1024 + lane * 16; \
      *(bf16x8*)(pb_) = pa0; *(bf16x8*)(pb_ + 1024) = pa1; *(bf16x8*)(pb_ + 2048) = pa2; *(bf16x8*)(pb_ + 3072) = pa3; \
      if (hi == 0) al_s[(((t_) & 1) * 4 + pw) * 32 + r32] = al_; \
      const int any_ = __any(al_ < 1.f) ? 1 : 0; if (lane == 0) fl_s[((t_) & 1) * 4 + pw] = any_; } while (0)
    B2PROD(0);
    B2SYNC();
    for (int j = 0; j < NT; ++j) {
      if (j + 2 < NT) B2DMA_K(j + 2, j & 1);
      if (j + 1 < NT) B2DMA_V(j + 1, (j + 1) & 1);
      if (j + 1 < NT && !(sel & 4)) B2PROD(j + 1);
      B2SYNC();
    }
    if (hi == 0) li_s[pw * 32 + r32] = __builtin_amdgcn_rcpf(l_reg);
    __syncthreads();
#undef B2PROD
  } else {
    f32x16 o[8] = {};
    const int vb0 = (int)(uintptr_t)(lds + B2_V) + v_rd_base(lane);
    B2SYNC();
    B2SYNC();
    for (int j = 0; j < NT; ++j) {
      if (j + 2 < NT) B2DMA_K(j + 2, j & 1);
      if (j + 1 < NT) B2DMA_V(j + 1, (j + 1) & 1);
      if (!(sel & 8)) { const int bsel = j & 1;
        if (fl_s[bsel * 4 + pw]) { const lds_f32* ap = al_s + (bsel * 4 + pw) * 32;
#pragma unroll
          for (int d = 0; d < 8; ++d)
#pragma unroll
            for (int r = 0; r < 16; ++r) o[d][r] *= ap[crow(r, hi)]; }
        const char* pb_ = lds + B2_P + ((bsel * 4 + pw) * 4) * 1024 + lane * 16;
        const bf16x8 pa0 = *(const bf16x8*)(pb_), pa1 = *(const bf16x8*)(pb_ + 1024), pa2 = *(const bf16x8*)(pb_ + 2048), pa3 = *(const bf16x8*)(pb_ + 3072);
        pv_d0(o, vb0 + bsel * 2 * SHM_V, pa0, pa1, pa2, pa3); pv_d0(o + 4, vb0 + bsel * 2 * SHM_V + SHM_V, pa0, pa1, pa2, pa3); }
      B2SYNC();
    }
    __syncthreads();
    float rli[16];
#pragma unroll
    for (int r = 0; r < 16; ++r) rli[r] = li_s[pw * 32 + crow(r, hi)];
    float* Ow = Ob + (long)(pw * QBLK) * LDO;
#pragma unroll
    for (int r = 0; r < 16; ++r) { const int orow = crow(r, hi);
#pragma unroll
      for (int d = 0; d < 8; ++d) Ow[(long)orow * LDO + d * 32 + r32] = o[d][r] * rli[r]; }
  }
  __syncthreads();
#undef B2DMA_K
#undef B2DMA_V
#undef B2SYNC
}

template <int LDP, int LDO>
__device__ __forceinline__ void attnA_unit(const bf16* __restrict__ Qb, const bf16* Pbase, int koff, int voff, bf16* __restrict__ Ob, int qb, char* lds) {
  const __amdgpu_buffer_rsrc_t rs = __builtin_amdgcn_make_buffer_rsrc(uniform_ptr(Pbase), 0, SEQ * LDP * 2, 0x00020000);
  int tid = threadIdx.x; asm volatile("" : "+v"(tid));
  const int wid = __builtin_amdgcn_readfirstlane(tid >> 6), lane = tid & 63, r32 = lane & 31, hi = lane >> 5;
  char* K_lds = lds + wid * 16384; char* V_lds = K_lds + 8192;
  f32x16 o[4] = {}; bf16x8 qr[8];
  const bf16* Qw = Qb + (long)(wid * QBLK + r32) * LDP + hi * 8;
#pragma unroll
  for (int d0 = 0; d0 < 8; ++d0) qr[d0] = *reinterpret_cast<const bf16x8*>(Qw + d0 * 16);
  const int srow = lane >> 1, scol = (lane & 1) * 64;
  const int vo = (srow * LDP + scol) * 2;
  const int vb0 = (int)(uintptr_t)V_lds + v_rd_base(lane);
  const int krow = lane >> 4, kch = lane & 15;
  const unsigned klds = (unsigned)__builtin_amdgcn_readfirstlane((int)(uintptr_t)K_lds);
  const bf16* Ksrc = Pbase + koff;
  float R = 0.f;
  const int htd = 8 * qb + wid;
  bf16x8 tv[8];
#define AKDMA(ht_) do { _Pragma("unroll") for (int j = 0; j < 8; ++j) { const int row_ = 4 * j + krow; \
      __builtin_amdgcn_global_load_lds((const unsigned*)(Ksrc + (size_t)((ht_) * 32 + row_) * LDP + ((kch ^ (row_ & 7)) << 3)), (__attribute__((address_space(3))) unsigned*)(uintptr_t)(klds + j * 1024), 16, 0, 0); } } while (0)
#define AVLOAD(ht_) do { const int sV_ = __builtin_amdgcn_readfirstlane((voff + (ht_) * 32 * LDP) * 2); _Pragma("unroll") for (int j = 0; j < 8; ++j) tv[j] = bload16(rs, vo + 16 * j, sV_); } while (0)
  AKDMA(htd); AVLOAD(htd);
  for (int ht = htd; ht >= 0; --ht) {
    asm volatile("s_waitcnt vmcnt(0)" ::: "memory");
#pragma unroll
    for (int j = 0; j < 8; ++j) *(bf16x8*)(V_lds + v_st(srow, scol + 8 * j)) = tv[j];
    if (ht > 0) AVLOAD(ht - 1);
    asm volatile("s_waitcnt lgkmcnt(0)" ::: "memory");
    f32x16 p0 = f32x16{};
#pragma unroll
    for (int d0 = 0; d0 < 8; ++d0) { const int cb = (d0 * 16 + hi * 8) * 2;
      const bf16x8 b0 = *reinterpret_cast<const bf16x8*>(K_lds + KSWZ(r32, cb));
      p0 = __builtin_amdgcn_mfma_f32_32x32x16_bf16(b0, qr[d0], p0, 0, 0, 0); }
    asm volatile("s_waitcnt lgkmcnt(0)" : "+v"(p0) :: "memory");
    if (ht > 0) AKDMA(ht - 1);
    const int lim = (ht == htd) ? r32 : 32;
    float qs[4], oq[4]; f32x16 Ln;
#pragma unroll
    for (int g = 0; g < 4; ++g) { float s_ = 0.f;
#pragma unroll
      for (int i = 0; i < 4; ++i) { const int r = 4 * g + i; const float x = p0[r] * SCALE; p0[r] = x;
        const float sp = __logf(1.f + __expf(-fabsf(x))); const float ln = (crow(r, hi) < lim) ? -(fmaxf(x, 0.f) + sp) : 0.f;
        Ln[r] = ln; s_ += ln; }
      qs[g] = s_; }
#pragma unroll
    for (int g = 0; g < 4; ++g) oq[g] = __shfl_xor(qs[g], 32);
    float run = 0.f;
#pragma unroll
    for (int g = 3; g >= 0; --g) { float E = R + run + (hi == 0 ? oq[g] : 0.f);
#pragma unroll
      for (int i = 3; i >= 0; --i) { const int r = 4 * g + i;
        const bool valid = crow(r, hi) < lim;
        const float w = valid ? __expf(Ln[r] + p0[r] + E) : 0.f; E += Ln[r]; p0[r] = w; }
      run += qs[g] + oq[g]; }
    R += run;
    bf16x8 pa0, pa1; PK4(p0, 0, pa0); PK4(p0, 8, pa1);
#define AV_ONE(D0) do { const s16x4 l0 = tr_read<v_rd_off(D0, 0, 0)>(vb0), h0 = tr_read<v_rd_off(D0, 0, 1)>(vb0), l1 = tr_read<v_rd_off(D0, 1, 0)>(vb0), h1 = tr_read<v_rd_off(D0, 1, 1)>(vb0); \
      asm volatile("s_waitcnt lgkmcnt(0)" ::: "memory"); SBAR(); \
      o[D0] = __builtin_amdgcn_mfma_f32_32x32x16_bf16(pa0, mk8a(l0, h0), o[D0], 0, 0, 0); o[D0] = __builtin_amdgcn_mfma_f32_32x32x16_bf16(pa1, mk8a(l1, h1), o[D0], 0, 0, 0); } while (0)
    AV_ONE(0); AV_ONE(1); AV_ONE(2); AV_ONE(3);
#undef AV_ONE
    if (__all(R < -104.f)) break;
  }
#undef AKDMA
#undef AVLOAD
  asm volatile("s_waitcnt vmcnt(0)" ::: "memory");
  bf16* Ow = Ob + (long)(wid * QBLK) * LDO;
#pragma unroll
  for (int r = 0; r < 16; ++r) { const int orow = crow(r, hi);
#pragma unroll
    for (int d0 = 0; d0 < 4; ++d0) Ow[(long)orow * LDO + d0 * 32 + r32] = (bf16)f2bf(o[d0][r]); }
  __syncthreads();
}
__device__ __forceinline__ bf16x8 mk8(s16x4 l, s16x4 h) { return (bf16x8){l[0], l[1], l[2], l[3], h[0], h[1], h[2], h[3]}; }
__device__ __forceinline__ v4u pack8(const float* f) { v4u w; w.x = cvtpk(f[0], f[1]); w.y = cvtpk(f[2], f[3]); w.z = cvtpk(f[4], f[5]); w.w = cvtpk(f[6], f[7]); return w; }
__device__ __forceinline__ void rot8(v4u lo4, v4u hi4, const float2* cs, float mul, float* ol, float* oh) {
#pragma unroll
  for (int q = 0; q < 4; ++q) { const float2 c0 = cs[2 * q], c1 = cs[2 * q + 1];
    const float l0 = bflo(lo4[q]), l1 = bfhi(lo4[q]), h0 = bflo(hi4[q]), h1 = bfhi(hi4[q]);
    ol[2 * q] = (l0 * c0.x - h0 * c0.y) * mul; ol[2 * q + 1] = (l1 * c1.x - h1 * c1.y) * mul;
    oh[2 * q] = (h0 * c0.x + l0 * c0.y) * mul; oh[2 * q + 1] = (h1 * c1.x + l1 * c1.y) * mul; }
}
template <int LDP>
__device__ __forceinline__ void ret_kv_unit(const bf16* __restrict__ P, const float2* __restrict__ ROPE, bf16* __restrict__ kvo, int b, int h, int n, char* lds) {
  int tid = threadIdx.x; asm volatile("" : "+v"(tid));
  const int wid = tid >> 6, lane = tid & 63, r32 = lane & 31, hi = lane >> 5;
  char* Vt = lds; char* Kt = lds + 2 * SHM_V;
  const size_t t0 = (size_t)b * SEQ + 64 * n;
  const float lg = __logf(1.f - exp2f(-5.f - (float)h));
  {
    bf16x8 vv[4];
#pragma unroll
    for (int it = 0; it < 4; ++it) { const int task = it * 512 + tid, vt = task >> 10, row = (task >> 4) & 63, sc = (task & 15) * 8;
      vv[it] = *reinterpret_cast<const bf16x8*>(P + (t0 + row) * LDP + 1024 + h * 256 + vt * 128 + sc); }
    const int m = tid >> 3, dc = (tid & 7) * 8; const bf16* kr = P + (t0 + m) * LDP + 512 + h * 128;
    const v4u lo4 = *(const v4u*)(kr + dc), hi4 = *(const v4u*)(kr + 64 + dc);
    float2 csv[8]; { const float2* cs = ROPE + (size_t)(64 * n + m) * 64 + dc;
#pragma unroll
      for (int q = 0; q < 8; ++q) csv[q] = cs[q]; }
#pragma unroll
    for (int it = 0; it < 4; ++it) { const int task = it * 512 + tid, vt = task >> 10, row = (task >> 4) & 63, sc = (task & 15) * 8;
      *(bf16x8*)(Vt + vt * SHM_V + v_st(row, sc)) = vv[it]; }
    float ol[8], oh[8]; rot8(lo4, hi4, csv, __expf(lg * (float)(63 - m)), ol, oh);
    *(v4u*)(Kt + v_st(m, dc)) = pack8(ol); *(v4u*)(Kt + v_st(m, 64 + dc)) = pack8(oh); }
  __syncthreads();
  const int vbA = (int)(uintptr_t)(Vt + (wid >> 2) * SHM_V) + v_rd_base(lane) + (wid & 3) * 512;
  const int vbB = (int)(uintptr_t)Kt + v_rd_base(lane);
  bf16x8 a[4];
  { const s16x4 l0 = tr_read<v_rd_off(0, 0, 0)>(vbA), h0 = tr_read<v_rd_off(0, 0, 1)>(vbA), l1 = tr_read<v_rd_off(0, 1, 0)>(vbA), h1 = tr_read<v_rd_off(0, 1, 1)>(vbA);
    const s16x4 l2 = tr_read<v_rd_off(0, 2, 0)>(vbA), h2 = tr_read<v_rd_off(0, 2, 1)>(vbA), l3 = tr_read<v_rd_off(0, 3, 0)>(vbA), h3 = tr_read<v_rd_off(0, 3, 1)>(vbA);
    asm volatile("s_waitcnt lgkmcnt(0)" ::: "memory"); SBAR();
    a[0] = mk8(l0, h0); a[1] = mk8(l1, h1); a[2] = mk8(l2, h2); a[3] = mk8(l3, h3); }
  f32x16 acc[4] = {};
  pv_one<0>(acc[0], vbB, a[0], a[1], a[2], a[3]); pv_one<1>(acc[1], vbB, a[0], a[1], a[2], a[3]); pv_one<2>(acc[2], vbB, a[0], a[1], a[2], a[3]); pv_one<3>(acc[3], vbB, a[0], a[1], a[2], a[3]);
#pragma unroll
  for (int db = 0; db < 4; ++db)
#pragma unroll
    for (int r = 0; r < 16; ++r) kvo[(size_t)(32 * wid + crow(r, hi)) * 128 + 32 * db + r32] = (bf16)f2bf(acc[db][r]);
  __syncthreads();
}
template <int LDP, int LDO>
__device__ __forceinline__ void ret_out_unit(const bf16* __restrict__ P, const float2* __restrict__ ROPE, const bf16* __restrict__ PREV, const float* __restrict__ rg, bf16* __restrict__ O, int b, int h, int np, char* lds) {
  int tid = threadIdx.x; asm volatile("" : "+v"(tid));
  const int wid = tid >> 6, lane = tid & 63, r32 = lane & 31, hi = lane >> 5;
  const int cw = wid >> 2, qh = (wid >> 1) & 1, eh = wid & 1, bh = b * 4 + h;
  constexpr int CH = 3 * SHM_V;
  float* red = (float*)(lds + 2 * CH);
  const float lg = __logf(1.f - exp2f(-5.f - (float)h));
  { v4u klo[2], khi[2]; float2 csv[2][8]; bf16x8 vv[2][4]; const int m = tid >> 3, dc = (tid & 7) * 8;
#pragma unroll
    for (int cc = 0; cc < 2; ++cc) { const int n = 2 * np + cc; const size_t t0 = (size_t)b * SEQ + 64 * n;
      const bf16* kr = P + (t0 + m) * LDP + 512 + h * 128; klo[cc] = *(const v4u*)(kr + dc); khi[cc] = *(const v4u*)(kr + 64 + dc);
      const float2* cs = ROPE + (size_t)(64 * n + m) * 64 + dc;
#pragma unroll
      for (int q = 0; q < 8; ++q) csv[cc][q] = cs[q];
#pragma unroll
      for (int it = 0; it < 4; ++it) { const int task = it * 512 + tid, vt = task >> 10, row = (task >> 4) & 63, sc = (task & 15) * 8;
        vv[cc][it] = *reinterpret_cast<const bf16x8*>(P + (t0 + row) * LDP + 1024 + h * 256 + vt * 128 + sc); } }
#pragma unroll
    for (int cc = 0; cc < 2; ++cc) { float ol[8], oh[8]; rot8(klo[cc], khi[cc], csv[cc], 1.f, ol, oh);
      *(v4u*)(lds + cc * CH + KSWZ(m, dc * 2)) = pack8(ol); *(v4u*)(lds + cc * CH + KSWZ(m, (64 + dc) * 2)) = pack8(oh);
#pragma unroll
      for (int it = 0; it < 4; ++it) { const int task = it * 512 + tid, vt = task >> 10, row = (task >> 4) & 63, sc = (task & 15) * 8;
        *(bf16x8*)(lds + cc * CH + SHM_V + vt * SHM_V + v_st(row, sc)) = vv[cc][it]; } } }
  const int n = 2 * np + cw; const size_t tq = (size_t)b * SEQ + 64 * n + 32 * qh + r32;
  bf16x8 qr[8];
  { const bf16* qrow = P + tq * LDP + h * 128 + hi * 8; const float2* cs = ROPE + (size_t)(64 * n + 32 * qh + r32) * 64 + hi * 8;
#pragma unroll
    for (int d0 = 0; d0 < 4; ++d0) { const v4u lo4 = *(const v4u*)(qrow + d0 * 16), hi4 = *(const v4u*)(qrow + 64 + d0 * 16);
      float ol[8], oh[8]; rot8(lo4, hi4, cs + d0 * 16, SCALE, ol, oh);
      const v4u wl = pack8(ol), wh = pack8(oh); qr[d0] = __builtin_bit_cast(bf16x8, wl); qr[d0 + 4] = __builtin_bit_cast(bf16x8, wh); } }
  f32x16 o[4] = {};
  { const bf16* pv = PREV + ((size_t)bh * 64 + n) * 32768 + (size_t)(128 * eh + r32) * 128 + hi * 8;
    bf16x8 bc[8], bn[8];
#pragma unroll
    for (int ks = 0; ks < 8; ++ks) bc[ks] = *reinterpret_cast<const bf16x8*>(pv + ks * 16);
#pragma unroll
    for (int d0 = 0; d0 < 4; ++d0) {
      if (d0 < 3) {
#pragma unroll
        for (int ks = 0; ks < 8; ++ks) bn[ks] = *reinterpret_cast<const bf16x8*>(pv + (size_t)(32 * (d0 + 1)) * 128 + ks * 16); }
      __builtin_amdgcn_sched_barrier(0);
#pragma unroll
      for (int ks = 0; ks < 8; ++ks) o[d0] = __builtin_amdgcn_mfma_f32_32x32x16_bf16(qr[ks], bc[ks], o[d0], 0, 0, 0);
      __builtin_amdgcn_sched_barrier(0);
      if (d0 < 3) {
#pragma unroll
        for (int ks = 0; ks < 8; ++ks) bc[ks] = bn[ks]; } } }
#pragma unroll
  for (int r = 0; r < 16; ++r) { const float qd = __expf(lg * (float)(32 * qh + crow(r, hi) + 1));
#pragma unroll
    for (int d0 = 0; d0 < 4; ++d0) o[d0][r] *= qd; }
  __syncthreads();
  { f32x16 p0, p1; qkt(p0, p1, lds + cw * CH, qr, r32, hi);
    const int c = 32 * qh + r32;
#pragma unroll
    for (int r = 0; r < 16; ++r) { const int m0 = crow(r, hi), m1 = m0 + 32; const int d0_ = c > m0 ? c - m0 : m0 - c, d1_ = c > m1 ? c - m1 : m1 - c;
      p0[r] *= __expf(lg * (float)d0_); p1[r] *= __expf(lg * (float)d1_); }
    bf16x8 pa0, pa1, pa2, pa3; packP(p0, p1, pa0, pa1, pa2, pa3);
    pv_d0(o, (int)(uintptr_t)(lds + cw * CH + SHM_V + eh * SHM_V) + v_rd_base(lane), pa0, pa1, pa2, pa3); }
  { float ssq[16];
#pragma unroll
    for (int r = 0; r < 16; ++r) { float s_ = (o[0][r] * o[0][r] + o[1][r] * o[1][r]) + (o[2][r] * o[2][r] + o[3][r] * o[3][r]);
      s_ += __shfl_xor(s_, 1); s_ += __shfl_xor(s_, 2); s_ += __shfl_xor(s_, 4); s_ += __shfl_xor(s_, 8); s_ += __shfl_xor(s_, 16); ssq[r] = s_; }
    if (r32 == 0) {
#pragma unroll
      for (int r = 0; r < 16; ++r) red[wid * 32 + crow(r, hi)] = ssq[r]; }
    __syncthreads();
    const size_t trow0 = (size_t)b * SEQ + 64 * n + 32 * qh;
    bf16 gv[16][4];
#pragma unroll
    for (int r = 0; r < 16; ++r)
#pragma unroll
      for (int d0 = 0; d0 < 4; ++d0) gv[r][d0] = P[(trow0 + crow(r, hi)) * LDP + 2048 + h * 256 + 128 * eh + 32 * d0 + r32];
#pragma unroll
    for (int r = 0; r < 16; ++r) { const int rl = crow(r, hi); const float tot = red[wid * 32 + rl] + red[(wid ^ 1) * 32 + rl]; const float rstd = rsqrtf(tot * (1.f / 256.f) + 1e-6f);
      const size_t row = trow0 + rl;
#pragma unroll
      for (int d0 = 0; d0 < 4; ++d0) { const int e = 128 * eh + 32 * d0 + r32;
        const float gate = silu_f(bf2f(gv[r][d0]));
        O[row * LDO + h * 256 + e] = (bf16)f2bf(o[d0][r] * rstd * rg[e] * gate); } } }
  __syncthreads();
}
template <int LDP, int LDO>
__device__ __forceinline__ void sgu_unit(const bf16* __restrict__ P, const unsigned long long* __restrict__ lnsum, const float* __restrict__ lng, const float* __restrict__ lnb, const float* __restrict__ Wg, const float* __restrict__ bs,
                                         bf16* __restrict__ O, size_t t0, int g, char* lds) {
  int tid = threadIdx.x; asm volatile("" : "+v"(tid));
  const int wid = tid >> 6, lane = tid & 63, r32 = lane & 31, hi = lane >> 5;
  { const int cc = (tid & 31) * 8;
    v4u vin[8]; unsigned long long s1v[8], s2v[8];
#pragma unroll
    for (int it = 0; it < 8; ++it) { const int j = it * 16 + (tid >> 5);
      vin[it] = *(const v4u*)(P + (t0 + j) * LDP + 4096 + g * 256 + cc); s1v[it] = lnsum[2 * (t0 + j)]; s2v[it] = lnsum[2 * (t0 + j) + 1]; }
    const f32x4 g0 = *(const f32x4*)(lng + g * 256 + cc), g1 = *(const f32x4*)(lng + g * 256 + cc + 4), b0 = *(const f32x4*)(lnb + g * 256 + cc), b1 = *(const f32x4*)(lnb + g * 256 + cc + 4);
#pragma unroll
    for (int it = 0; it < 8; ++it) { const int j = it * 16 + (tid >> 5); const v4u v4 = vin[it];
      const float s1 = (float)(long long)s1v[it] * (1.f / 16777216.f), s2 = (float)(long long)s2v[it] * (1.f / 16777216.f); const float mean = s1 * (1.f / 1024.f); const float rstd = rsqrtf(fmaxf(s2 * (1.f / 1024.f) - mean * mean, 0.f) + 1e-6f);
      float y[8];
#pragma unroll
      for (int q = 0; q < 4; ++q) { y[2 * q] = gelu_tanh(bflo(v4[q])); y[2 * q + 1] = gelu_tanh(bfhi(v4[q])); }
#pragma unroll
      for (int q = 0; q < 4; ++q) { y[q] = (y[q] - mean) * rstd * g0[q] + b0[q]; y[4 + q] = (y[4 + q] - mean) * rstd * g1[q] + b1[q]; }
      *(v4u*)(lds + ((j >> 6) * 2 + (cc >> 7)) * SHM_V + v_st(j & 63, cc & 127)) = pack8(y); } }
  const int ib = wid & 3, ct = wid >> 2;
  bf16x8 wa[8];
  { const float* wr = Wg + (size_t)(32 * ib + r32) * 128 + hi * 8;
#pragma unroll
    for (int ks = 0; ks < 8; ++ks) { if (ks < 4 || ib >= 2) { const f32x4 a0 = *(const f32x4*)(wr + ks * 16), a1 = *(const f32x4*)(wr + ks * 16 + 4);
        v4u w; w.x = cvtpk(a0[0], a0[1]); w.y = cvtpk(a0[2], a0[3]); w.z = cvtpk(a1[0], a1[1]); w.w = cvtpk(a1[2], a1[3]); wa[ks] = __builtin_bit_cast(bf16x8, w); }
      else wa[ks] = (bf16x8){0, 0, 0, 0, 0, 0, 0, 0}; } }
  __syncthreads();
  f32x16 o[4] = {};
  pv_d0(o, (int)(uintptr_t)(lds + (0 * 2 + ct) * SHM_V) + v_rd_base(lane), wa[0], wa[1], wa[2], wa[3]);
  if (ib >= 2) pv_d0(o, (int)(uintptr_t)(lds + (1 * 2 + ct) * SHM_V) + v_rd_base(lane), wa[4], wa[5], wa[6], wa[7]);
  { bf16 uv[16][4];
#pragma unroll
    for (int r = 0; r < 16; ++r)
#pragma unroll
      for (int d0 = 0; d0 < 4; ++d0) uv[r][d0] = P[(t0 + 32 * ib + crow(r, hi)) * LDP + 3072 + g * 256 + 128 * ct + 32 * d0 + r32];
#pragma unroll
    for (int r = 0; r < 16; ++r) { const int i = 32 * ib + crow(r, hi); const float bi = bs[i]; const size_t row = t0 + i;
#pragma unroll
      for (int d0 = 0; d0 < 4; ++d0) { const int c = 128 * ct + 32 * d0 + r32;
        const float uu = gelu_tanh(bf2f(uv[r][d0]));
        O[row * LDO + 1024 + g * 256 + c] = (bf16)f2bf(uu * (o[d0][r] + bi)); } } }
  __syncthreads();
}
#undef SBAR
}

__device__ __forceinline__ f32x4 mma16(bf16x8 a, bf16x8 b, f32x4 c) { return __builtin_amdgcn_mfma_f32_16x16x32_bf16(a, b, c, 0, 0, 0); }

struct Args { const float* in[20]; float* out; unsigned char* ws; int ph_lo, ph_hi, sel, li; };

constexpr int N_PHASES = 17;

__global__ void __launch_bounds__(NWAVES * 64, 2) mega_fwd(Args args) {
    extern __shared__ __attribute__((aligned(16))) unsigned char lds[];
    LAS unsigned char* ldsl = (LAS unsigned char*)lds;
    const int G = gridDim.x; const int bx = blockIdx.x;
    const int vcu = (G % 8 == 0) ? (bx % 8) * (G / 8) + bx / 8 : bx;
#define PHASE_ENV() \
    const __attribute__((address_space(4))) Args* ap_ = (const __attribute__((address_space(4))) Args*)__builtin_amdgcn_kernarg_segment_ptr(); asm volatile("" : "+s"(ap_)); \
    int tid = threadIdx.x; asm volatile("" : "+v"(tid)); const int lane = tid & 63, wave = __builtin_amdgcn_readfirstlane(tid >> 6); (void)lane; \
    unsigned char* const ws = ap_->ws; const int gw = vcu * NWAVES + wave, NGW = G * NWAVES; const int gt = vcu * (NWAVES * 64) + tid, NGT = G * NWAVES * 64; \
    const float* const x_in = ap_->in[0]; \
    bf16* const W_ABIN = (bf16*)(ws + WS_W_ABIN); bf16* const W_ABOUT = (bf16*)(ws + WS_W_ABOUT); bf16* const W_CDIN = (bf16*)(ws + WS_W_CDIN); bf16* const W_CDOUT = (bf16*)(ws + WS_W_CDOUT); \
    bf16* const W_UP0 = (bf16*)(ws + WS_W_UP0); bf16* const W_UP1 = (bf16*)(ws + WS_W_UP1); bf16* const W_DN0 = (bf16*)(ws + WS_W_DN0); bf16* const W_DN1 = (bf16*)(ws + WS_W_DN1); \
    bf16* const XN = (bf16*)(ws + WS_XN); bf16* const OB16 = (bf16*)(ws + WS_O); float* const X = (float*)(ws + WS_X); bf16* const ACT = (bf16*)(ws + WS_ACT); \
    bf16* const P = (bf16*)(ws + WS_P); float* const OBF = (float*)(ws + WS_OB); bf16* const KV = (bf16*)(ws + WS_KV); bf16* const PREV = (bf16*)(ws + WS_PREV); bf16* const UP = (bf16*)(ws + WS_UP); \
    unsigned long long* const SS = (unsigned long long*)(ws + WS_SS); (void)SS; unsigned long long* const LNS = (unsigned long long*)(ws + WS_LNS); (void)LNS; bf16* const HALO = (bf16*)(ws + WS_HALO); (void)HALO; bf16* const SCR = (bf16*)(ws + WS_SCR); (void)SCR; float* const SCAL = (float*)(ws + WS_SCAL); float2* const ROPE = (float2*)(ws + WS_ROPE); \
    (void)gw; (void)NGW; (void)gt; (void)NGT; (void)x_in; (void)W_ABIN; (void)W_ABOUT; (void)W_CDIN; (void)W_CDOUT; (void)W_UP0; (void)W_UP1; (void)W_DN0; (void)W_DN1; (void)XN; (void)OB16; (void)X; (void)ACT; (void)P; (void)OBF; (void)KV; (void)PREV; (void)UP; (void)SCAL; (void)ROPE;
#define AIN(k) (ap_->in[k])

#if !MK_PER_PHASE
    for (int u = threadIdx.x; u < (LDS_BYTES - LDSCTL_OFF) / 4; u += NWAVES * 64) ((LAS unsigned*)(ldsl + LDSCTL_OFF))[u] = 0u;
    __syncthreads();
    XcdBarrier bar = xcd_barrier_post((unsigned*)(args.ws + WS_CTL) + 4096 + args.li * XCD_BAR_WORDS, (volatile LAS unsigned*)(ldsl + MISC_OFF) + 8);
#define GRID_BAR() xcd_barrier(bar)
#else
#define GRID_BAR() do {} while (0)
#endif
    const int lo = args.ph_lo, hi_ph = args.ph_hi;
#ifndef PH_MASK
#define PH_MASK 0xFFFFFFu
#endif
#define IN(k) (((PH_MASK >> (k)) & 1u) && lo <= (k) && (k) < hi_ph)
#define SEAM(k) do { if (IN(k) && IN((k) + 1)) GRID_BAR(); } while (0)
#ifndef REPEAT_MASK
#define REPEAT_MASK 0u
#endif
#define NREP(k) (((REPEAT_MASK >> (k)) & 1u) ? 2 : 1)

#define RAW_TO_XN(SRC, SSP) do { \
        for (int m = gw; m < MTOK; m += NGW) { const GAS f32x4* xr = (const GAS f32x4*)((SRC) + (size_t)m * DM) + lane; f32x4 v[8]; float s = 0.f; \
            _Pragma("unroll") for (int j = 0; j < 8; ++j) { v[j] = xr[64 * j]; s += (v[j].x * v[j].x + v[j].y * v[j].y) + (v[j].z * v[j].z + v[j].w * v[j].w); } \
            s = wave_sum(s); if (lane == 0) (SSP)[m] = (unsigned long long)(s * 16777216.f); \
            GAS v2u* o8 = (GAS v2u*)(XN + (size_t)m * DM) + lane; \
            _Pragma("unroll") for (int j = 0; j < 8; ++j) { v2u w; w.x = pk2(v[j].x, v[j].y); w.y = pk2(v[j].z, v[j].w); o8[64 * j] = w; } } } while (0)

#ifndef CT_P5
#define CT_P5 4300
#endif
    constexpr int CT_ABIN = 32 * (AB_IN / 64), CT_SQ = 32 * (DM / 64), CT_CDIN = 32 * (CD_IN / 64), CT_UP = 32 * (DFF2 / 64), CT_DN = (DFF / 64) * (DM / 64);
    constexpr int CT_L0 = CT_ABIN + CT_SQ + CT_UP + CT_DN, CT_ALL = CT_L0 + CT_CDIN + CT_SQ + CT_UP + CT_DN, CT_S1 = CT_L0 + CT_P5, CT_S2 = CT_ALL - CT_DN;
#define CONVERT_TILES(FIRST, LAST, W_ID, N_W) do { \
        LAS unsigned* T = (LAS unsigned*)(ldsl + wave * 9216); \
        const int rp = lane >> 4, cq = lane & 15; \
        struct TileRef { const float* src; bf16* dst; const float* gk; int K, N, perm; }; \
        auto tile_ref = [&](int it, TileRef& t) -> int { \
            int r = it; \
            if (r < CT_ABIN) { t = TileRef{AIN(5), W_ABIN, AIN(1), DM, AB_IN, 0}; return r; } r -= CT_ABIN; \
            if (r < CT_SQ) { t = TileRef{AIN(6), W_ABOUT, nullptr, DM, DM, 0}; return r; } r -= CT_SQ; \
            if (r < CT_UP) { t = TileRef{AIN(16), W_UP0, AIN(2), DM, DFF2, 1}; return r; } r -= CT_UP; \
            if (r < CT_DN) { t = TileRef{AIN(19), W_DN0, nullptr, DFF, DM, 0}; return r; } r -= CT_DN; \
            if (r < CT_CDIN) { t = TileRef{AIN(9), W_CDIN, AIN(1) + DM, DM, CD_IN, 0}; return r; } r -= CT_CDIN; \
            if (r < CT_SQ) { t = TileRef{AIN(10), W_CDOUT, nullptr, DM, DM, 0}; return r; } r -= CT_SQ; \
            if (r < CT_UP) { t = TileRef{AIN(16) + (size_t)DM * DFF2, W_UP1, AIN(2) + DM, DM, DFF2, 1}; return r; } r -= CT_UP; \
            t = TileRef{AIN(19) + (size_t)DFF * DM, W_DN1, nullptr, DFF, DM, 0}; return r; \
        }; \
        f32x4 va[8], vb[8]; float ga[8], gb[8]; \
        auto tile_load = [&](int it) { \
            TileRef t; const int r = tile_ref(it, t); const int nblk = t.N / 64, kb = r / nblk, nb = r % nblk; \
            const float* p = t.src + (size_t)(kb * 64 + 2 * rp) * t.N + nb * 64 + 4 * cq; \
            _Pragma("unroll") \
            for (int i = 0; i < 8; ++i) { va[i] = __builtin_nontemporal_load((const f32x4*)(p + (size_t)(8 * i) * t.N)); vb[i] = __builtin_nontemporal_load((const f32x4*)(p + (size_t)(8 * i + 1) * t.N)); \
                ga[i] = t.gk ? t.gk[kb * 64 + 8 * i + 2 * rp] : 1.f; gb[i] = t.gk ? t.gk[kb * 64 + 8 * i + 2 * rp + 1] : 1.f; } \
        }; \
        const int ct_last = (LAST), ct_step = (N_W); \
        int it = (FIRST) + (W_ID); \
        if (it < ct_last) tile_load(it); \
        while (it < ct_last) { \
            _Pragma("unroll") \
            for (int i = 0; i < 8; ++i) { \
                _Pragma("unroll") \
                for (int j = 0; j < 4; ++j) T[(4 * cq + j) * 36 + 4 * i + rp] = pk2(va[i][j] * ga[i], vb[i][j] * gb[i]); } \
            TileRef t; const int r = tile_ref(it, t); const int nblk = t.N / 64, kb = r / nblk, nb = r % nblk; \
            const int n0_ = nb * 64; const int drow0 = !t.perm ? n0_ : (n0_ < DFF ? (n0_ >> 7) * 256 + (n0_ & 127) : ((n0_ - DFF) >> 7) * 256 + 128 + ((n0_ - DFF) & 127)); \
            const int nxt = it + ct_step; \
            if (nxt < ct_last) tile_load(nxt); \
            LDS_WAIT(); asm volatile("" ::: "memory"); \
            _Pragma("unroll") \
            for (int o = 0; o < 8; ++o) { const int idx = o * 64 + lane, n = idx >> 3, c = idx & 7; \
                const v4u w = *(const LAS v4u*)(T + n * 36 + 4 * c); \
                *(GAS v4u*)(t.dst + (size_t)(drow0 + n) * t.K + kb * 64 + 8 * c) = w; } \
            LDS_WAIT(); asm volatile("" ::: "memory"); \
            it = nxt; \
        } \
    } while (0)

    for (int rep_ = 0; rep_ < NREP(0); ++rep_) if (IN(0)) { if (rep_) GRID_BAR(); PHASE_ENV();
        if (G == 256) { CONVERT_TILES(0, CT_L0, gw, NGW); } else { CONVERT_TILES(0, CT_ALL, gw, NGW); }
        for (int e = gt; e < SEQ * 64; e += NGT) { const int pos = e >> 6, i = e & 63;
            double f = 1.0; for (int k = 0; k < i; ++k) f *= 0.8659643233600653;
            const float ang = (float)pos * (float)f;
            double rev = (double)ang * 0.15915494309189535; rev -= floor(rev);
            const float rv = (float)rev;
            ROPE[e] = make_float2(__builtin_amdgcn_cosf(rv), __builtin_amdgcn_sinf(rv)); }
        if (vcu == 0 && wave == 0) { const float* lv = AIN(7);
            float a = lv[lane] * lv[128 + lane] + lv[64 + lane] * lv[192 + lane]; float b = lv[256 + lane] * lv[384 + lane] + lv[320 + lane] * lv[448 + lane];
            a = wave_sum(a); b = wave_sum(b);
            if (lane == 0) SCAL[0] = expf(a) - expf(b) + 0.2f; }
        RAW_TO_XN(x_in, SS);
    }
    SEAM(0);

    for (int rep_ = 0; rep_ < NREP(1); ++rep_) if (IN(1)) { if (rep_) GRID_BAR(); PHASE_ENV(); pg8::Gemm g{XN, W_ABIN, MTOK, AB_IN, DM}; pg8::StaticOrder S; S.init(MTOK, AB_IN, G, bx);
        pg8::EpiBf16 E{P, AB_IN, SS, nullptr, 0, 0}; pg8::gemm_phase<pg8::EpiBf16, pg8::StaticOrder, true, true>(ldsl, g, S, E, tid); }
    SEAM(1);

    for (int rep_ = 0; rep_ < NREP(2); ++rep_) if (IN(2)) { if (rep_) GRID_BAR(); PHASE_ENV();
#ifndef NO_B
        if (!(ap_->sel & 1)) { const int bh = vcu >> 5, comp = (vcu >> 4) & 1, s = vcu & 15, b = bh >> 2, h = bh & 3;
          float* tb = (float*)(lds + att::B2_TB);
          if (tid < 448) { const int rel = tid - 256 - 127, n = rel < 0 ? -rel : rel; int bucket = (n < 8) ? n : 8 + (31 - __clz((n * n) >> 6)); if (n >= 8 && bucket > 15) bucket = 15; if (rel > 0) bucket += 16;
              const float* rb = AIN(4); tb[tid] = (rel >= -127 && rel <= 63) ? (rb[bucket * 4 + h] - rb[15 * 4 + h]) * (1.f / att::SCALE) : 0.f; }
          __syncthreads();
          const bf16* Pb = P + (size_t)b * SEQ * AB_IN;
          for (int i = 0; i < 2; ++i) { const int q128 = i ? 31 - s : s;
              att::attnB2_unit<AB_IN, 1024>(Pb + (size_t)(128 * q128) * AB_IN + 3072 + h * 256 + comp * 128, Pb, 4096 + h * 256 + comp * 128, 5120 + h * 256,
                                            OBF + (size_t)comp * MTOK * 1024 + (size_t)(b * SEQ + 128 * q128) * 1024 + h * 256, q128, (char*)lds, ap_->sel); } }
#endif
#ifndef NO_A
#ifndef NREP_A
#define NREP_A 1
#endif
        for (int ra_ = 0; ra_ < NREP_A; ++ra_) if (!(ap_->sel & 2))
        { const int bh = vcu >> 4, qb = vcu & 15, b = bh >> 3, h = bh & 7;
          const bf16* Pb = P + (size_t)b * SEQ * AB_IN;
          att::attnA_unit<AB_IN, DM>(Pb + (size_t)(256 * qb) * AB_IN + h * 128, Pb, 1024 + h * 128, 2048 + h * 128, OB16 + (size_t)(b * SEQ + 256 * qb) * DM + h * 128, qb, (char*)lds); }
#endif
    }
    SEAM(2);

    for (int rep_ = 0; rep_ < NREP(3); ++rep_) if (IN(3)) { if (rep_) GRID_BAR(); PHASE_ENV();
        const float lam = SCAL[0]; const float* sg = AIN(8);
        f32x4 g4[4];
#pragma unroll
        for (int q = 0; q < 4; ++q) g4[q] = *(const f32x4*)(sg + (lane & 15) * 16 + q * 4);
        for (int row0 = gw * 2; row0 < MTOK; row0 += NGW * 2) { f32x4 a[2][4], c[2][4];
#pragma unroll
            for (int rr = 0; rr < 2; ++rr)
#pragma unroll
                for (int q = 0; q < 4; ++q) { a[rr][q] = *(const f32x4*)(OBF + (size_t)(row0 + rr) * 1024 + lane * 16 + q * 4); c[rr][q] = *(const f32x4*)(OBF + (size_t)MTOK * 1024 + (size_t)(row0 + rr) * 1024 + lane * 16 + q * 4); }
#pragma unroll
            for (int rr = 0; rr < 2; ++rr) { float ss = 0.f;
#pragma unroll
                for (int q = 0; q < 4; ++q) { a[rr][q] = a[rr][q] - lam * c[rr][q]; ss += (a[rr][q].x * a[rr][q].x + a[rr][q].y * a[rr][q].y) + (a[rr][q].z * a[rr][q].z + a[rr][q].w * a[rr][q].w); }
                ss += __shfl_xor(ss, 1); ss += __shfl_xor(ss, 2); ss += __shfl_xor(ss, 4); ss += __shfl_xor(ss, 8);
                const float rs = rsqrtf(ss * (1.f / 256.f) + EPS) * 0.8f;
                v4u w0, w1;
                w0.x = pk2(a[rr][0].x * rs * g4[0].x, a[rr][0].y * rs * g4[0].y); w0.y = pk2(a[rr][0].z * rs * g4[0].z, a[rr][0].w * rs * g4[0].w);
                w0.z = pk2(a[rr][1].x * rs * g4[1].x, a[rr][1].y * rs * g4[1].y); w0.w = pk2(a[rr][1].z * rs * g4[1].z, a[rr][1].w * rs * g4[1].w);
                w1.x = pk2(a[rr][2].x * rs * g4[2].x, a[rr][2].y * rs * g4[2].y); w1.y = pk2(a[rr][2].z * rs * g4[2].z, a[rr][2].w * rs * g4[2].w);
                w1.z = pk2(a[rr][3].x * rs * g4[3].x, a[rr][3].y * rs * g4[3].y); w1.w = pk2(a[rr][3].z * rs * g4[3].z, a[rr][3].w * rs * g4[3].w);
                bf16* op = OB16 + (size_t)(row0 + rr) * DM + 1024 + lane * 16; *(v4u*)op = w0; *(v4u*)(op + 8) = w1; } }
    }
    SEAM(3);

    for (int rep_ = 0; rep_ < NREP(4); ++rep_) if (IN(4)) { if (rep_) GRID_BAR(); PHASE_ENV(); pg8::Gemm g{OB16, W_ABOUT, MTOK, DM, DM}; pg8::StaticOrder S; S.init(MTOK, DM, G, bx);
        pg8::EpiRes E{nullptr, XN, DM, SS + 1 * MTOK}; pg8::gemm_phase<pg8::EpiRes, pg8::StaticOrder, false, true>(ldsl, g, S, E, tid); }
    SEAM(4);

#ifndef FIX_IN_DOWN
#define FIX_IN_DOWN 1
#endif
#if FIX_IN_DOWN
#define FIX_PHASE(PB, L) if (IN(PB) && !IN(PB + 1) && IN(PB + 2)) GRID_BAR();
#define FIX_LOCAL(L) { pg8::Unit fu; for (int fi = 0; S.next(fi, fu); ++fi) conv_fix_panel(HALO, ACT, AIN(17) + (size_t)(L) * 3 * DFF2, AIN(18) + (size_t)(L) * DFF2, fu.pm, tid); \
          asm volatile("s_waitcnt vmcnt(0)" ::: "memory"); __syncthreads(); }
#else
#define FIX_PHASE(PB, L) \
    for (int rep_ = 0; rep_ < NREP(PB + 1); ++rep_) if (IN(PB + 1)) { if (rep_) GRID_BAR(); PHASE_ENV(); conv_fix(HALO, ACT, AIN(17) + (size_t)(L) * 3 * DFF2, AIN(18) + (size_t)(L) * DFF2, gt, NGT); } \
    SEAM(PB + 1);
#define FIX_LOCAL(L)
#endif
#define FFN_PHASES(PB, WUP, WDN, L, SSIN, SSOUT) \
    for (int rep_ = 0; rep_ < NREP(PB); ++rep_) if (IN(PB)) { if (rep_) GRID_BAR(); PHASE_ENV(); pg8::Gemm g{XN, WUP, MTOK, DFF2, DM}; pg8::StaticOrder S; S.init(MTOK, DFF2, G, bx); \
        pg8::EpiConv E{ACT, SS + (SSIN) * MTOK, AIN(17) + (size_t)(L) * 3 * DFF2, AIN(18) + (size_t)(L) * DFF2, HALO, ldsl}; \
        pg8::gemm_phase<pg8::EpiConv, pg8::StaticOrder, true, true>(ldsl, g, S, E, tid); \
        if (G == 256 && bx >= 128) { if ((PB) == 5) { CONVERT_TILES(CT_L0, CT_S1, (bx - 128) * NWAVES + wave, 128 * NWAVES); } else { CONVERT_TILES(CT_S2, CT_ALL, (bx - 128) * NWAVES + wave, 128 * NWAVES); } } } \
    SEAM(PB); \
    FIX_PHASE(PB, L) \
    for (int rep_ = 0; rep_ < NREP(PB + 2); ++rep_) if (IN(PB + 2)) { if (rep_) GRID_BAR(); PHASE_ENV(); pg8::Gemm g{ACT, WDN, MTOK, DM, DFF}; pg8::StaticOrder S; S.init(MTOK, DM, G, bx); \
        FIX_LOCAL(L) \
        if ((L) == 1 && G == 256) { pg8::EpiFinal E{XN, DM, SS + (SSOUT) * MTOK, (unsigned*)(ws + WS_CNT), AIN(3), ap_->out}; pg8::gemm_phase<pg8::EpiFinal, pg8::StaticOrder, false, true>(ldsl, g, S, E, tid); } \
        else { pg8::EpiRes E{nullptr, XN, DM, SS + (SSOUT) * MTOK}; pg8::gemm_phase<pg8::EpiRes, pg8::StaticOrder, false, true>(ldsl, g, S, E, tid); } } \
    SEAM(PB + 2);

    auto conv_fix = [&](const bf16* halo, bf16* act, const float* cw, const float* cb, int gt_, int ngt_) {
        constexpr int NCH = DFF / 8;
        for (int task = gt_; task < NCH * 64; task += ngt_) { const int ch = task % NCH, rr = (task / NCH) & 1, pm = task / (2 * NCH), n0 = ch * 8;
            const int pca = (n0 >> 7) * 256 + (n0 & 127); const bool first = (pm & 15) == 0;
            const bf16* H = halo + (size_t)pm * 4 * DFF2; const bf16* Hp = H - (size_t)4 * DFF2;
            float cv[2][8];
#pragma unroll
            for (int bj = 0; bj < 2; ++bj) { const int pc = pca + bj * 128, cc = bj * DFF + n0; const v4u z = {0u, 0u, 0u, 0u};
                const v4u c0 = *(const v4u*)(H + pc), c1 = *(const v4u*)(H + DFF2 + pc);
                const v4u q254 = first ? z : *(const v4u*)(Hp + 2 * DFF2 + pc), q255 = first ? z : *(const v4u*)(Hp + 3 * DFF2 + pc);
                const v4u x2 = rr == 0 ? q254 : q255, x1 = rr == 0 ? q255 : c0, x0 = rr == 0 ? c0 : c1;
#pragma unroll
                for (int q = 0; q < 4; ++q) {
                    cv[bj][2 * q] = cb[cc + 2 * q] + cw[cc + 2 * q] * bflo(x2[q]) + cw[DFF2 + cc + 2 * q] * bflo(x1[q]) + cw[2 * DFF2 + cc + 2 * q] * bflo(x0[q]);
                    cv[bj][2 * q + 1] = cb[cc + 2 * q + 1] + cw[cc + 2 * q + 1] * bfhi(x2[q]) + cw[DFF2 + cc + 2 * q + 1] * bfhi(x1[q]) + cw[2 * DFF2 + cc + 2 * q + 1] * bfhi(x0[q]); } }
            float o[8];
#pragma unroll
            for (int q = 0; q < 8; ++q) o[q] = silu_f(cv[1][q]) * cv[0][q];
            v4u w; w.x = pk2(o[0], o[1]); w.y = pk2(o[2], o[3]); w.z = pk2(o[4], o[5]); w.w = pk2(o[6], o[7]);
            *(v4u*)(act + (size_t)(pm * 256 + rr) * DFF + n0) = w; }
    };

    auto conv_fix_panel = [&](const bf16* halo, bf16* act, const float* cw, const float* cb, int pm, int t_) __attribute__((always_inline)) {
        constexpr int NCH = DFF / 8; const bool first = (pm & 15) == 0;
        const bf16* H = halo + (size_t)pm * 4 * DFF2; const bf16* Hp = H - (size_t)4 * DFF2;
        for (int ch = t_; ch < NCH; ch += NWAVES * 64) { const int n0 = ch * 8, pca = (n0 >> 7) * 256 + (n0 & 127);
            float cv[2][2][8];
#pragma unroll
            for (int bj = 0; bj < 2; ++bj) { const int pc = pca + bj * 128, cc = bj * DFF + n0; const v4u z = {0u, 0u, 0u, 0u};
                const v4u c0 = *(const v4u*)(H + pc), c1 = *(const v4u*)(H + DFF2 + pc);
                const v4u q254 = first ? z : *(const v4u*)(Hp + 2 * DFF2 + pc), q255 = first ? z : *(const v4u*)(Hp + 3 * DFF2 + pc);
                float w0[8], w1[8], w2[8], bb[8];
#pragma unroll
                for (int hf = 0; hf < 2; ++hf) { const f32x4 a0 = *(const f32x4*)(cw + cc + 4 * hf), a1 = *(const f32x4*)(cw + DFF2 + cc + 4 * hf), a2 = *(const f32x4*)(cw + 2 * DFF2 + cc + 4 * hf), a3 = *(const f32x4*)(cb + cc + 4 * hf);
                    w0[4 * hf] = a0.x; w0[4 * hf + 1] = a0.y; w0[4 * hf + 2] = a0.z; w0[4 * hf + 3] = a0.w; w1[4 * hf] = a1.x; w1[4 * hf + 1] = a1.y; w1[4 * hf + 2] = a1.z; w1[4 * hf + 3] = a1.w;
                    w2[4 * hf] = a2.x; w2[4 * hf + 1] = a2.y; w2[4 * hf + 2] = a2.z; w2[4 * hf + 3] = a2.w; bb[4 * hf] = a3.x; bb[4 * hf + 1] = a3.y; bb[4 * hf + 2] = a3.z; bb[4 * hf + 3] = a3.w; }
#pragma unroll
                for (int q = 0; q < 4; ++q) { const int e0 = 2 * q, e1 = 2 * q + 1;
                    cv[0][bj][e0] = bb[e0] + w0[e0] * bflo(q254[q]) + w1[e0] * bflo(q255[q]) + w2[e0] * bflo(c0[q]);
                    cv[0][bj][e1] = bb[e1] + w0[e1] * bfhi(q254[q]) + w1[e1] * bfhi(q255[q]) + w2[e1] * bfhi(c0[q]);
                    cv[1][bj][e0] = bb[e0] + w0[e0] * bflo(q255[q]) + w1[e0] * bflo(c0[q]) + w2[e0] * bflo(c1[q]);
                    cv[1][bj][e1] = bb[e1] + w0[e1] * bfhi(q255[q]) + w1[e1] * bfhi(c0[q]) + w2[e1] * bfhi(c1[q]); } }
#pragma unroll
            for (int rr = 0; rr < 2; ++rr) { float o[8];
#pragma unroll
                for (int q = 0; q < 8; ++q) o[q] = silu_f(cv[rr][1][q]) * cv[rr][0][q];
                v4u w; w.x = pk2(o[0], o[1]); w.y = pk2(o[2], o[3]); w.z = pk2(o[4], o[5]); w.w = pk2(o[6], o[7]);
                *(v4u*)(act + (size_t)(pm * 256 + rr) * DFF + n0) = w; } }
    };

    FFN_PHASES(5, W_UP0, W_DN0, 0, 1, 2)

    for (int rep_ = 0; rep_ < NREP(8); ++rep_) if (IN(8)) { if (rep_) GRID_BAR(); PHASE_ENV(); pg8::Gemm g{XN, W_CDIN, MTOK, CD_IN, DM}; pg8::StaticOrder S; S.init(MTOK, CD_IN, G, bx);
        pg8::EpiBf16 E{P, CD_IN, SS + 2 * MTOK, LNS, 16, 20}; pg8::gemm_phase<pg8::EpiBf16, pg8::StaticOrder, true, true>(ldsl, g, S, E, tid);
        if (G == 256 && bx >= 128) { CONVERT_TILES(CT_S1, CT_S2, (bx - 128) * NWAVES + wave, 128 * NWAVES); } }
    SEAM(8);

    for (int rep_ = 0; rep_ < NREP(9); ++rep_) if (IN(9)) { if (rep_) GRID_BAR(); PHASE_ENV();
        for (int u = vcu; u < 8 * 64; u += G) { const int bh = u >> 6, n = u & 63;
            att::ret_kv_unit<CD_IN>(P, ROPE, KV + ((size_t)bh * 64 + n) * 32768, bh >> 2, bh & 3, n, (char*)lds); }
        for (int u = vcu; u < 256; u += G) { const int g = u & 3, nbk = (u >> 2) & 31, b = u >> 7;
            att::sgu_unit<CD_IN, DM>(P, LNS, AIN(12), AIN(13), AIN(14) + (size_t)g * 128 * 128, AIN(15) + g * 128, OB16, (size_t)b * SEQ + 128 * nbk, g, (char*)lds); }
    }
    SEAM(9);

    for (int rep_ = 0; rep_ < NREP(10); ++rep_) if (IN(10)) { if (rep_) GRID_BAR(); PHASE_ENV();
        if (wave < 4) for (int e4 = (vcu * 4 + wave) * 64 + lane; e4 < 8 * 256 * 128 / 4; e4 += G * 4 * 64) { const int e = e4 * 4; const int bh = e >> 15, h = bh & 3; const int r = e & 32767;
            const float g64 = __expf(64.f * __logf(1.f - exp2f(-5.f - (float)h)));
            const bf16* src = KV + (size_t)bh * 64 * 32768 + r; bf16* dst = PREV + (size_t)bh * 64 * 32768 + r; float st[4] = {0.f, 0.f, 0.f, 0.f};
#pragma unroll 16
            for (int n = 0; n < 64; ++n) { const v2u kv = *(const v2u*)(src + (size_t)n * 32768);
                v2u w; w.x = pk2(st[0], st[1]); w.y = pk2(st[2], st[3]); *(v2u*)(dst + (size_t)n * 32768) = w;
                st[0] = g64 * st[0] + bflo(kv.x); st[1] = g64 * st[1] + bfhi(kv.x); st[2] = g64 * st[2] + bflo(kv.y); st[3] = g64 * st[3] + bfhi(kv.y); } }
    }
    SEAM(10);

    for (int rep_ = 0; rep_ < NREP(11); ++rep_) if (IN(11)) { if (rep_) GRID_BAR(); PHASE_ENV();
        for (int u = vcu; u < 256; u += G) { const int bh = u >> 5, np = u & 31;
            att::ret_out_unit<CD_IN, DM>(P, ROPE, PREV, AIN(11), OB16, bh >> 2, bh & 3, np, (char*)lds); }
    }
    SEAM(11);

    for (int rep_ = 0; rep_ < NREP(12); ++rep_) if (IN(12)) { if (rep_) GRID_BAR(); PHASE_ENV(); pg8::Gemm g{OB16, W_CDOUT, MTOK, DM, DM}; pg8::StaticOrder S; S.init(MTOK, DM, G, bx);
        pg8::EpiRes E{nullptr, XN, DM, SS + 3 * MTOK}; pg8::gemm_phase<pg8::EpiRes, pg8::StaticOrder, false, true>(ldsl, g, S, E, tid); }
    SEAM(12);

    FFN_PHASES(13, W_UP1, W_DN1, 1, 3, 4)

    for (int rep_ = 0; rep_ < NREP(16); ++rep_) if (IN(16) && G != 256) { if (rep_) GRID_BAR(); PHASE_ENV(); const float* fg = AIN(3); const unsigned long long* ss4 = SS + 4 * MTOK;
        for (int m0 = gw * 4; m0 < MTOK; m0 += NGW * 4) { v4u v[4][4]; float rstd[4];
#pragma unroll
            for (int rr = 0; rr < 4; ++rr) { const GAS v4u* xr = (const GAS v4u*)(XN + (size_t)(m0 + rr) * DM) + lane;
#pragma unroll
                for (int j = 0; j < 4; ++j) v[rr][j] = xr[64 * j];
                rstd[rr] = rsqrtf((float)ss4[m0 + rr] * (1.f / 16777216.f / DM) + EPS); }
#pragma unroll
            for (int rr = 0; rr < 4; ++rr) { float* orow = ap_->out + (size_t)(m0 + rr) * DM;
#pragma unroll
                for (int j = 0; j < 4; ++j) { const int c0 = (64 * j + lane) * 8; const f32x4 g0 = *(const f32x4*)(fg + c0), g1 = *(const f32x4*)(fg + c0 + 4); const float r_ = rstd[rr];
                    const f32x4 o0 = {bflo(v[rr][j].x) * r_ * g0.x, bfhi(v[rr][j].x) * r_ * g0.y, bflo(v[rr][j].y) * r_ * g0.z, bfhi(v[rr][j].y) * r_ * g0.w};
                    const f32x4 o1 = {bflo(v[rr][j].z) * r_ * g1.x, bfhi(v[rr][j].z) * r_ * g1.y, bflo(v[rr][j].w) * r_ * g1.z, bfhi(v[rr][j].w) * r_ * g1.w};
                    *(GAS f32x4*)(orow + c0) = o0; *(GAS f32x4*)(orow + c0 + 4) = o1; } } }
    }
#undef IN
#undef SEAM
}

extern "C" void kernel_launch(void* const* d_in, const int* in_sizes, int n_in, void* d_out, int out_size, void* d_ws, size_t ws_size, hipStream_t stream) {
    static int grid = 0;
    if (grid == 0) {
        if (n_in != 20 || in_sizes[0] != MTOK * DM || out_size != MTOK * DM || ws_size < WS_END) {
            fprintf(stderr, "kernel_launch: unexpected shapes: n_in %d in0 %d out %d ws %zu (need >= %zu)\n", n_in, n_in > 0 ? in_sizes[0] : -1, out_size, ws_size, (size_t)WS_END); grid = -1; return; }
        int dev = 0, cus = 0;
        if (hipGetDevice(&dev) != hipSuccess || hipDeviceGetAttribute(&cus, hipDeviceAttributeMultiprocessorCount, dev) != hipSuccess) { grid = -1; return; }
        if (hipFuncSetAttribute((const void*)mega_fwd, hipFuncAttributeMaxDynamicSharedMemorySize, LDS_BYTES) != hipSuccess) { fprintf(stderr, "kernel_launch: hipFuncSetAttribute failed\n"); grid = -1; return; }
        int per_cu = 0;
        if (hipOccupancyMaxActiveBlocksPerMultiprocessor(&per_cu, (const void*)mega_fwd, NWAVES * 64, LDS_BYTES) != hipSuccess || per_cu < 1) { fprintf(stderr, "kernel_launch: occupancy query says %d blocks per CU\n", per_cu); }
        (void)hipGetLastError();
        grid = cus;
    }
    if (grid < 0) return;
    hipMemsetAsync((char*)d_ws + WS_CTL, 0, CTL_ZERO_BYTES, stream);
    Args a{};
    for (int i = 0; i < 20; ++i) a.in[i] = (const float*)d_in[i];
    a.out = (float*)d_out; a.ws = (unsigned char*)d_ws;
#if MK_PER_PHASE
    for (int p = 0; p < N_PHASES; ++p) { a.ph_lo = p; a.ph_hi = p + 1; hipLaunchKernelGGL(mega_fwd, dim3(grid), dim3(NWAVES * 64), LDS_BYTES, stream, a); }
#else
    a.ph_lo = 0; a.ph_hi = (grid == 256) ? N_PHASES - 1 : N_PHASES; hipLaunchKernelGGL         (mega_fwd, dim3(grid), dim3(NWAVES * 64), LDS_BYTES, stream, a);
#if PROBE_PHASE >= 0
    a.ph_lo = PROBE_PHASE; a.ph_hi = PROBE_PHASE + PROBE_NPH; a.sel = PROBE_SEL; a.li = 1; hipLaunchKernelGGL(mega_fwd, dim3(grid), dim3(NWAVES * 64), LDS_BYTES, stream, a);
#endif
#endif
    const hipError_t le = hipPeekAtLastError();
    if (le != hipSuccess) fprintf(stderr, "kernel_launch: launch failed: %s\n", hipGetErrorName(le));
}
```

Before: 1.776 ms.

## Prefetch epilogue operands, seed residual accumulators, and tweak multiple phases

Several unrelated changes land together. GEMM epilogues now prefetch the next tile's row-norm sums and conv parameters, and residual GEMMs seed the accumulator with the residual loaded during the prologue. GELU uses a cheaper sigmoid-form approximation, and sum-of-squares uses bf16 dot2. The conv fix is run as a hook inside the GEMM prologue, tile conversion gets double-buffered swizzled LDS, and the B attention output moves to bf16. Other edits include a blocked output layout for the CD projection, reordered phase-0 work, and a workspace pointer shift for alignment. The aim is to hide global-memory latency and cut bandwidth, at the cost of higher register pressure and small numeric differences.

```diff
diff --git a/kernel.hip b/kernel.hip
--- a/kernel.hip
+++ b/kernel.hip
@@ -46,22 +46,31 @@
 
 __device__ __forceinline__ unsigned cvt_pk_bf16(float lo, float hi) { unsigned r; asm volatile("v_cvt_pk_bf16_f32 %0, %1, %2" : "=v"(r) : "v"(lo), "v"(hi)); return r; }
 
-__device__ __forceinline__ float gelu_tanh_e(float x) { const float u = 0.7978845608028654f * (x + 0.044715f * x * x * x); const float t = 1.f - 2.f / (__expf(2.f * u) + 1.f); return 0.5f * x * (1.f + t); }
+__device__ __forceinline__ float gelu_tanh_e(float x) { const float t = fmaf(x * x, 0.10294324f, 2.3022082f); return x * __builtin_amdgcn_rcpf(1.f + __builtin_amdgcn_exp2f(-x * t)); }
 struct EpiBf16 {
-    static constexpr bool PERM = true, AFTER_DRAIN = false;
-    bf16_t* O; int ldc; const unsigned long long* ss; unsigned long long* lnsum; int ln_pn0, ln_pn1;
-    __device__ __forceinline__ void operator()(const f32x4 (&acc)[2][2][4][2], const Unit& u, int wr, int wc, int fr, int fq) const {
+    static constexpr bool PERM = true, AFTER_DRAIN = false, ACC_INIT = false, HAS_PRE = true;
+    struct Pre { unsigned long long ssv[2][4]; };
+    bf16_t* O; int ldc; const unsigned long long* ss; unsigned long long* lnsum; int ln_pn0, ln_pn1; int blk_rows = 0;
+    __device__ __forceinline__ void pre_load(Pre& p, const Unit& u, int wr, int wc, int fr, int fq) const {
+        const int row0 = u.pm * BM + wr * 64 + fr;
+#pragma unroll
+        for (int ai = 0; ai < 2; ++ai)
+#pragma unroll
+            for (int m = 0; m < 4; ++m) p.ssv[ai][m] = ss ? __hip_atomic_load(ss + row0 + ai * HALF + m * 16, __ATOMIC_RELAXED, __HIP_MEMORY_SCOPE_AGENT) : 0ull;
+    }
+    __device__ __forceinline__ void operator()(const f32x4 (&acc)[2][2][4][2], const Unit& u, int wr, int wc, int fr, int fq, Pre& p, bool has_next, const Unit& nxt) const {
         const int row0 = u.pm * BM + wr * 64 + fr; const int col0 = u.pn * BM + wc * 32 + 8 * fq;
         const bool do_ln = lnsum != nullptr && u.pn >= ln_pn0 && u.pn < ln_pn1;
         unsigned long long ssv[2][4];
 #pragma unroll
         for (int ai = 0; ai < 2; ++ai)
 #pragma unroll
-            for (int m = 0; m < 4; ++m) ssv[ai][m] = ss ? __hip_atomic_load(ss + row0 + ai * HALF + m * 16, __ATOMIC_RELAXED, __HIP_MEMORY_SCOPE_AGENT) : 0ull;
+            for (int m = 0; m < 4; ++m) ssv[ai][m] = p.ssv[ai][m];
+        if (has_next) pre_load(p, nxt, wr, wc, fr, fq);
 #pragma unroll
         for (int ai = 0; ai < 2; ++ai)
 #pragma unroll
-            for (int m = 0; m < 4; ++m) { const int row = row0 + ai * HALF + m * 16; bf16_t* rowp = O + (size_t)row * ldc + col0;
+            for (int m = 0; m < 4; ++m) { const int row = row0 + ai * HALF + m * 16; bf16_t* rowp = blk_rows ? O + ((size_t)u.pn * blk_rows + row) * BM + wc * 32 + 8 * fq : O + (size_t)row * ldc + col0;
                 const float sc = ss ? __builtin_amdgcn_rsqf((float)ssv[ai][m] * (1.f / 16777216.f / 2048.f) + 1e-6f) : 1.f;
                 float s1 = 0.f, s2 = 0.f;
 #pragma unroll
@@ -76,39 +85,49 @@
     }
 };
 struct EpiRes {
-    static constexpr bool PERM = true, AFTER_DRAIN = false;
+    static constexpr bool PERM = true, AFTER_DRAIN = false, ACC_INIT = true, HAS_PRE = false;
+    struct Pre {};
     const float* basef; bf16_t* xb; int ldc; unsigned long long* ss;
+    __device__ __forceinline__ void init_load(u32x4 (&bw)[2][4][2], const Unit& u, int wr, int wc, int fr, int fq) const {
+        const int row0 = u.pm * BM + wr * 64 + fr; const int col0 = u.pn * BM + wc * 32 + 8 * fq;
+#pragma unroll
+        for (int ai = 0; ai < 2; ++ai)
+#pragma unroll
+            for (int m = 0; m < 4; ++m)
+#pragma unroll
+                for (int bj = 0; bj < 2; ++bj) bw[ai][m][bj] = *(const u32x4*)(xb + (size_t)(row0 + ai * HALF + m * 16) * ldc + col0 + bj * HALF);
+    }
+    __device__ __forceinline__ static void init_apply(f32x4 (&acc)[2][2][4][2], const u32x4 (&bw)[2][4][2]) {
+#pragma unroll
+        for (int ai = 0; ai < 2; ++ai)
+#pragma unroll
+            for (int m = 0; m < 4; ++m)
+#pragma unroll
+                for (int bj = 0; bj < 2; ++bj) { const u32x4 w = bw[ai][m][bj];
+                    acc[ai][bj][m][0] = (f32x4){__builtin_bit_cast(float, w.x << 16), __builtin_bit_cast(float, w.x & 0xffff0000u), __builtin_bit_cast(float, w.y << 16), __builtin_bit_cast(float, w.y & 0xffff0000u)};
+                    acc[ai][bj][m][1] = (f32x4){__builtin_bit_cast(float, w.z << 16), __builtin_bit_cast(float, w.z & 0xffff0000u), __builtin_bit_cast(float, w.w << 16), __builtin_bit_cast(float, w.w & 0xffff0000u)}; }
+    }
     __device__ __forceinline__ void operator()(const f32x4 (&acc)[2][2][4][2], const Unit& u, int wr, int wc, int fr, int fq) const {
         const int row0 = u.pm * BM + wr * 64 + fr; const int col0 = u.pn * BM + wc * 32 + 8 * fq;
-        f32x4 b0[2][4][2], b1[2][4][2];
 #pragma unroll
         for (int ai = 0; ai < 2; ++ai)
 #pragma unroll
-            for (int m = 0; m < 4; ++m) { const size_t off = (size_t)(row0 + ai * HALF + m * 16) * ldc + col0;
+            for (int m = 0; m < 4; ++m) { const int row = row0 + ai * HALF + m * 16; const size_t off = (size_t)row * ldc + col0; float sq = 0.f;
 #pragma unroll
                 for (int bj = 0; bj < 2; ++bj) {
-                    if (basef) { b0[ai][m][bj] = *(const f32x4*)(basef + off + bj * HALF); b1[ai][m][bj] = *(const f32x4*)(basef + off + bj * HALF + 4); }
-                    else { const u32x4 w = *(const u32x4*)(xb + off + bj * HALF);
-                        b0[ai][m][bj] = (f32x4){__builtin_bit_cast(float, w.x << 16), __builtin_bit_cast(float, w.x & 0xffff0000u), __builtin_bit_cast(float, w.y << 16), __builtin_bit_cast(float, w.y & 0xffff0000u)};
-                        b1[ai][m][bj] = (f32x4){__builtin_bit_cast(float, w.z << 16), __builtin_bit_cast(float, w.z & 0xffff0000u), __builtin_bit_cast(float, w.w << 16), __builtin_bit_cast(float, w.w & 0xffff0000u)}; } } }
-#pragma unroll
-        for (int ai = 0; ai < 2; ++ai)
-#pragma unroll
-            for (int m = 0; m < 4; ++m) { const int row = row0 + ai * HALF + m * 16; const size_t off = (size_t)row * ldc + col0; float sq = 0.f;
-#pragma unroll
-                for (int bj = 0; bj < 2; ++bj) {
-                    const f32x4 o0 = b0[ai][m][bj] + acc[ai][bj][m][0], o1 = b1[ai][m][bj] + acc[ai][bj][m][1];
+                    const f32x4 o0 = acc[ai][bj][m][0], o1 = acc[ai][bj][m][1];
                     u32x4 w; w.x = cvt_pk_bf16(o0[0], o0[1]); w.y = cvt_pk_bf16(o0[2], o0[3]); w.z = cvt_pk_bf16(o1[0], o1[1]); w.w = cvt_pk_bf16(o1[2], o1[3]);
                     *(u32x4*)(xb + off + bj * HALF) = w;
 #pragma unroll
-                    for (int q = 0; q < 4; ++q) { const unsigned ww = q == 0 ? w.x : q == 1 ? w.y : q == 2 ? w.z : w.w; const float lo = __builtin_bit_cast(float, ww << 16), hi = __builtin_bit_cast(float, ww & 0xffff0000u); sq += lo * lo + hi * hi; } }
+                    for (int q = 0; q < 4; ++q) { const unsigned ww = q == 0 ? w.x : q == 1 ? w.y : q == 2 ? w.z : w.w; typedef __bf16 bfp2 __attribute__((ext_vector_type(2))); const bfp2 wv = __builtin_bit_cast(bfp2, ww); sq = __builtin_amdgcn_fdot2_f32_bf16(wv, wv, sq, false); } }
                 sq += __shfl_xor(sq, 16); sq += __shfl_xor(sq, 32);
                 if (fq == 0) atomicAdd(ss + row, (unsigned long long)(sq * 16777216.f)); }
     }
 };
 
 struct EpiConv {
-    static constexpr bool PERM = true, AFTER_DRAIN = false;
+    static constexpr bool PERM = true, AFTER_DRAIN = false, ACC_INIT = false, HAS_PRE = true;
+    struct Pre { unsigned long long ssv[2][4]; float cpv[2]; };
     bf16_t* act; const unsigned long long* ss; const float* cw; const float* cb; bf16_t* halo; PG8_LAS unsigned char* lds0;
     static constexpr int NFF = 5632, NFF2 = 11264;
     static constexpr int HX = STAGE_BYTES + 1024, CPAR = HX + 4096;
@@ -116,14 +135,24 @@
     __device__ __forceinline__ static u32x4 bperm4(int addr, u32x4 v) {
         u32x4 r; r.x = (unsigned)__builtin_amdgcn_ds_bpermute(addr, (int)v.x); r.y = (unsigned)__builtin_amdgcn_ds_bpermute(addr, (int)v.y);
         r.z = (unsigned)__builtin_amdgcn_ds_bpermute(addr, (int)v.z); r.w = (unsigned)__builtin_amdgcn_ds_bpermute(addr, (int)v.w); return r; }
-    __device__ __forceinline__ void operator()(const f32x4 (&acc)[2][2][4][2], const Unit& u, int wr, int wc, int fr, int fq) const {
+    __device__ __forceinline__ void pre_load(Pre& p, const Unit& u, int wr, int wc, int fr, int fq) const {
+        const int lane = fq * 16 + fr, tid = (wr * 4 + wc) * 64 + lane;
+#pragma unroll
+        for (int ai = 0; ai < 2; ++ai)
+#pragma unroll
+            for (int m = 0; m < 4; ++m) p.ssv[ai][m] = __hip_atomic_load(ss + u.pm * BM + ai * HALF + wr * 64 + m * 16 + fr, __ATOMIC_RELAXED, __HIP_MEMORY_SCOPE_AGENT);
+#pragma unroll
+        for (int e = 0; e < 2; ++e) { const int idx = tid * 2 + e, bj = idx >> 9, j = (idx >> 7) & 3, c = idx & 127; const int gcol = bj * NFF + u.pn * 128 + c;
+            p.cpv[e] = j < 3 ? cw[(size_t)j * NFF2 + gcol] : cb[gcol]; }
+    }
+    __device__ __forceinline__ void operator()(const f32x4 (&acc)[2][2][4][2], const Unit& u, int wr, int wc, int fr, int fq, Pre& p, bool has_next, const Unit& nxt) const {
         asm volatile("" : "+v"(fr), "+v"(fq));
         typedef float f32x2 __attribute__((ext_vector_type(2)));
         const int lane = fq * 16 + fr, tid = (wr * 4 + wc) * 64 + lane;
         { PG8_LAS unsigned* cp = (PG8_LAS unsigned*)(lds0 + CPAR);
 #pragma unroll
-          for (int e = 0; e < 2; ++e) { const int idx = tid * 2 + e, bj = idx >> 9, j = (idx >> 7) & 3, c = idx & 127; const int gcol = bj * NFF + u.pn * 128 + c;
-              const float f = (j < 3 ? cw[(size_t)j * NFF2 + gcol] : cb[gcol]) * (bj ? -1.4426950408889634f : -0.6931471805599453f);
+          for (int e = 0; e < 2; ++e) { const int idx = tid * 2 + e, bj = idx >> 9, j = (idx >> 7) & 3, c = idx & 127;
+              const float f = p.cpv[e] * (bj ? -1.4426950408889634f : -0.6931471805599453f);
               const unsigned b = cvt_pk_bf16(f, 0.f) & 0xffffu;
               cp[idx] = j < 3 ? ((c & 1) ? (b << 16) : b) : __builtin_bit_cast(unsigned, f); } }
         u32x4 pk[2][2][4];
@@ -131,7 +160,8 @@
 #pragma unroll
         for (int ai = 0; ai < 2; ++ai)
 #pragma unroll
-            for (int m = 0; m < 4; ++m) ssv[ai][m] = __hip_atomic_load(ss + u.pm * BM + ai * HALF + wr * 64 + m * 16 + fr, __ATOMIC_RELAXED, __HIP_MEMORY_SCOPE_AGENT);
+            for (int m = 0; m < 4; ++m) ssv[ai][m] = p.ssv[ai][m];
+        if (has_next) pre_load(p, nxt, wr, wc, fr, fq);
 #pragma unroll
         for (int ai = 0; ai < 2; ++ai)
 #pragma unroll
@@ -203,29 +233,33 @@
 };
 
 struct EpiFinal {
-    static constexpr bool PERM = true, AFTER_DRAIN = true;
+    static constexpr bool PERM = true, AFTER_DRAIN = true, ACC_INIT = true, HAS_PRE = false;
+    struct Pre {};
     const bf16_t* xb; int ldc; unsigned long long* ss; unsigned* cnt; const float* g; float* out;
+    __device__ __forceinline__ void init_load(u32x4 (&bw)[2][4][2], const Unit& u, int wr, int wc, int fr, int fq) const {
+        const int row0 = u.pm * BM + wr * 64 + fr; const int col0 = u.pn * BM + wc * 32 + 8 * fq;
+#pragma unroll
+        for (int ai = 0; ai < 2; ++ai)
+#pragma unroll
+            for (int m = 0; m < 4; ++m)
+#pragma unroll
+                for (int bj = 0; bj < 2; ++bj) bw[ai][m][bj] = *(const u32x4*)(xb + (size_t)(row0 + ai * HALF + m * 16) * ldc + col0 + bj * HALF);
+    }
+    __device__ __forceinline__ static void init_apply(f32x4 (&acc)[2][2][4][2], const u32x4 (&bw)[2][4][2]) { EpiRes::init_apply(acc, bw); }
     __device__ __forceinline__ void fused(f32x4 (&acc)[2][2][4][2], const Unit& u, int wr, int wc, int fr, int fq, PG8_LAS unsigned char* lds, int wid, int lane) const {
         const int row0 = u.pm * BM + wr * 64 + fr; const int col0 = u.pn * BM + wc * 32 + 8 * fq;
-        u32x4 bw[2][4][2];
+        float sqv[2][4];
 #pragma unroll
         for (int ai = 0; ai < 2; ++ai)
 #pragma unroll
-            for (int m = 0; m < 4; ++m)
-#pragma unroll
-                for (int bj = 0; bj < 2; ++bj) bw[ai][m][bj] = *(const u32x4*)(xb + (size_t)(row0 + ai * HALF + m * 16) * ldc + col0 + bj * HALF);
-        float sqv[2][4];
-#pragma unroll
-        for (int ai = 0; ai < 2; ++ai)
-#pragma unroll
             for (int m = 0; m < 4; ++m) { float sq = 0.f;
 #pragma unroll
-                for (int bj = 0; bj < 2; ++bj) { const u32x4 w = bw[ai][m][bj];
-                    const f32x4 b0 = {__builtin_bit_cast(float, w.x << 16), __builtin_bit_cast(float, w.x & 0xffff0000u), __builtin_bit_cast(float, w.y << 16), __builtin_bit_cast(float, w.y & 0xffff0000u)};
-                    const f32x4 b1 = {__builtin_bit_cast(float, w.z << 16), __builtin_bit_cast(float, w.z & 0xffff0000u), __builtin_bit_cast(float, w.w << 16), __builtin_bit_cast(float, w.w & 0xffff0000u)};
-                    const f32x4 o0 = b0 + acc[ai][bj][m][0], o1 = b1 + acc[ai][bj][m][1]; acc[ai][bj][m][0] = o0; acc[ai][bj][m][1] = o1;
+                for (int bj = 0; bj < 2; ++bj) { const f32x4 o0 = acc[ai][bj][m][0], o1 = acc[ai][bj][m][1];
                     sq += (o0[0] * o0[0] + o0[1] * o0[1]) + (o0[2] * o0[2] + o0[3] * o0[3]) + (o1[0] * o1[0] + o1[1] * o1[1]) + (o1[2] * o1[2] + o1[3] * o1[3]); }
                 sq += __shfl_xor(sq, 16); sq += __shfl_xor(sq, 32); sqv[ai][m] = sq; }
+        f32x4 gq[2][2];
+#pragma unroll
+        for (int bj = 0; bj < 2; ++bj) { gq[bj][0] = *(const f32x4*)(g + col0 + bj * HALF); gq[bj][1] = *(const f32x4*)(g + col0 + bj * HALF + 4); }
         unsigned long long keep = 0ull, kr[2][4];
         if (fq == 0) {
 #pragma unroll
@@ -252,13 +286,14 @@
             for (int m = 0; m < 4; ++m) { const int row = row0 + ai * HALF + m * 16; const size_t off = (size_t)row * ldc + col0;
                 const float rstd = __builtin_amdgcn_rsqf((float)ssv[ai][m] * (1.f / 16777216.f / 2048.f) + 1e-6f);
 #pragma unroll
-                for (int bj = 0; bj < 2; ++bj) { const f32x4 g0 = *(const f32x4*)(g + col0 + bj * HALF), g1 = *(const f32x4*)(g + col0 + bj * HALF + 4);
+                for (int bj = 0; bj < 2; ++bj) { const f32x4 g0 = gq[bj][0], g1 = gq[bj][1];
                     *(f32x4*)(out + off + bj * HALF) = acc[ai][bj][m][0] * rstd * g0; *(f32x4*)(out + off + bj * HALF + 4) = acc[ai][bj][m][1] * rstd * g1; } }
     }
 };
 
-template <class Epi, class Sched, bool ALIGN_EPI = false, bool SP2 = false>
-__device__ __forceinline__ void gemm_phase(PG8_LAS unsigned char* lds, const Gemm g, const Sched& S, const Epi& E, const int tid) {
+struct NoHook { __device__ __forceinline__ void operator()() const {} };
+template <class Epi, class Sched, bool ALIGN_EPI = false, bool SP2 = false, class Hook = NoHook>
+__device__ __forceinline__ void gemm_phase(PG8_LAS unsigned char* lds, const Gemm g, const Sched& S, const Epi& E, const int tid, const Hook& before_a = Hook()) {
     const int wid = __builtin_amdgcn_readfirstlane(tid >> 6), lane = tid & 63, wr = wid >> 2, wc = wid & 3, fr = lane & 15, fq = lane >> 4;
     const int K = g.K, nt = K / BK;
     unsigned voffA[2], voffB[2];
@@ -284,7 +319,12 @@
 #define PG8_SCHED __builtin_amdgcn_sched_barrier(0)
     Unit cur, nxt; int ui = 0;
     if (!S.next(0, cur)) return;
+    typename Epi::Pre pre; (void)pre;
+    if constexpr (Epi::HAS_PRE) E.pre_load(pre, cur, wr, wc, fr, fq);
     f32x4 acc[2][2][4][2];
+    u32x4 ibw[2][4][2];
+    if constexpr (Epi::ACC_INIT) { static_assert(SP2, "ACC_INIT needs the SP2 prologue"); E.init_load(ibw, cur, wr, wc, fr, fq); }
+    else {
 #pragma unroll
     for (int a = 0; a < 2; ++a)
 #pragma unroll
@@ -293,13 +333,14 @@
             for (int m = 0; m < 4; ++m)
 #pragma unroll
                 for (int n = 0; n < 2; ++n) acc[a][b][m][n] = (f32x4){0.f, 0.f, 0.f, 0.f};
+    }
     bf16x8 At[4][2], B0[2][2], B1[2][2];
     const char* cA = (const char*)g.A + (size_t)cur.pm * tstep; const char* cB = (const char*)g.Bt + (size_t)cur.pn * tstep;
     S.a_ready(cur);
     if constexpr (SP2) {
-        PG8_STAGE(PG8_SB(0, 0), cB, voffB); PG8_STAGE(PG8_SB(0, 1), cB + hstep, voffB); PG8_STAGE(PG8_SA(0, 0), cA, voffA); PG8_STAGE(PG8_SA(0, 1), cA + hstep, voffA);
+        PG8_STAGE(PG8_SB(0, 0), cB, voffB); PG8_STAGE(PG8_SB(0, 1), cB + hstep, voffB); before_a(); PG8_STAGE(PG8_SA(0, 0), cA, voffA); PG8_STAGE(PG8_SA(0, 1), cA + hstep, voffA);
         if (wr == 1) PG8_BAR;
-        PG8_WAIT_V(2); PG8_BAR;
+        PG8_WAIT_V(2); if constexpr (Epi::ACC_INIT) Epi::init_apply(acc, ibw); PG8_BAR;
         PG8_STAGE(PG8_SB(1, 0), cB + kstep, voffB); PG8_STAGE(PG8_SA(1, 0), cA + kstep, voffA); PG8_STAGE(PG8_SB(1, 1), cB + hstep + kstep, voffB);
         PG8_WAIT_V(6); PG8_BAR;
     } else {
@@ -347,8 +388,10 @@
             }
         }
         if constexpr (ALIGN_EPI) { if (wr == 0) PG8_BAR; }
-        if constexpr (!Epi::AFTER_DRAIN) { E(acc, cur, wr, wc, fr, fq); S.done(cur); }
+        if constexpr (!Epi::AFTER_DRAIN) { if constexpr (Epi::HAS_PRE) E(acc, cur, wr, wc, fr, fq, pre, has_next, nxt); else E(acc, cur, wr, wc, fr, fq); S.done(cur); }
         if (!has_next) break;
+        if constexpr (Epi::ACC_INIT) { E.init_load(ibw, nxt, wr, wc, fr, fq); Epi::init_apply(acc, ibw); }
+        else {
 #pragma unroll
         for (int a = 0; a < 2; ++a)
 #pragma unroll
@@ -357,6 +400,7 @@
                 for (int m = 0; m < 4; ++m)
 #pragma unroll
                     for (int n = 0; n < 2; ++n) acc[a][b][m][n] = (f32x4){0.f, 0.f, 0.f, 0.f};
+        }
         cur = nxt; cA = nA; cB = nB; ++ui;
         if constexpr (ALIGN_EPI) { if (wr == 1) PG8_BAR; }
     }
@@ -395,8 +439,8 @@
 #define RLX_AGENT __ATOMIC_RELAXED, __HIP_MEMORY_SCOPE_AGENT
 #define LDS_WAIT() asm volatile("s_waitcnt lgkmcnt(0)" ::: "memory")
 #define VM_WAIT() asm volatile("s_waitcnt vmcnt(0)" ::: "memory")
-__device__ __forceinline__ unsigned f2bf(float f) { unsigned u = __builtin_bit_cast(unsigned, f); return (u + 0x7fffu + ((u >> 16) & 1u)) >> 16; }
-__device__ __forceinline__ unsigned pk2(float lo, float hi) { return f2bf(lo) | (f2bf(hi) << 16); }
+__device__ __forceinline__ unsigned f2bf(float f) { unsigned r; asm("v_cvt_pk_bf16_f32 %0, %1, %1" : "=v"(r) : "v"(f)); return r; }
+__device__ __forceinline__ unsigned pk2(float lo, float hi) { unsigned r; asm("v_cvt_pk_bf16_f32 %0, %1, %2" : "=v"(r) : "v"(lo), "v"(hi)); return r; }
 __device__ __forceinline__ float bf2f(unsigned u16) { return __builtin_bit_cast(float, u16 << 16); }
 __device__ __forceinline__ float bflo(unsigned w) { return __builtin_bit_cast(float, w << 16); }
 __device__ __forceinline__ float bfhi(unsigned w) { return __builtin_bit_cast(float, w & 0xffff0000u); }
@@ -406,40 +450,37 @@
     return v;
 }
 __device__ __forceinline__ float gelu_tanh(float x) {
-    const float u = 0.7978845608028654f * (x + 0.044715f * x * x * x);
-    const float t = 1.f - 2.f / (__expf(2.f * u) + 1.f);
-    return 0.5f * x * (1.f + t);
-}
-__device__ __forceinline__ float silu_f(float x) { return x / (1.f + __expf(-x)); }
+    const float t = fmaf(x * x, 0.10294324f, 2.3022082f);
+    return x * __builtin_amdgcn_rcpf(1.f + __builtin_amdgcn_exp2f(-x * t));
+}
+__device__ __forceinline__ float silu_f(float x) { return x * __builtin_amdgcn_rcpf(1.f + __builtin_amdgcn_exp2f(-1.4426950408889634f * x)); }
 
 constexpr size_t MiB = 1u << 20;
-constexpr size_t WS_CTL = 0, CTL_ZERO_BYTES = 1 * MiB;
-constexpr size_t WS_SS = 128 * 1024;
-constexpr size_t WS_LNS = 512 * 1024;
-constexpr size_t WS_CNT = 768 * 1024;
-constexpr size_t WS_SCAL = 1 * MiB;
-constexpr size_t WS_ROPE = 2 * MiB;
-constexpr size_t WS_W_ABIN = 4 * MiB;
-constexpr size_t WS_W_ABOUT = WS_W_ABIN + 24 * MiB;
-constexpr size_t WS_W_CDIN = WS_W_ABOUT + 8 * MiB;
+constexpr size_t WS_W_CDIN = 0;
 constexpr size_t WS_W_CDOUT = WS_W_CDIN + 20 * MiB;
-constexpr size_t WS_W_UP0 = WS_W_CDOUT + 8 * MiB;
-constexpr size_t WS_W_UP1 = WS_W_UP0 + 44 * MiB;
+constexpr size_t WS_W_UP1 = WS_W_CDOUT + 8 * MiB;
 constexpr size_t WS_W_DN0 = WS_W_UP1 + 44 * MiB;
 constexpr size_t WS_W_DN1 = WS_W_DN0 + 22 * MiB;
-constexpr size_t WS_XN = WS_W_DN1 + 22 * MiB;
-constexpr size_t WS_O = WS_XN + 32 * MiB;
-constexpr size_t WS_X = WS_O + 32 * MiB;
-constexpr size_t WS_ACT = WS_X + 64 * MiB;
-constexpr size_t WS_R1 = WS_ACT + 88 * MiB;
+constexpr size_t WS_ACT = WS_W_DN1 + 22 * MiB;
+constexpr size_t WS_OB = WS_ACT + 88 * MiB;
+constexpr size_t WS_KV = WS_OB;
+constexpr size_t WS_PREV = WS_KV + 64 * MiB;
+constexpr size_t WS_HALO = WS_PREV + 32 * MiB;
+constexpr size_t WS_O = WS_HALO + 4 * MiB;
+constexpr size_t WS_R1 = WS_O + 32 * MiB;
 constexpr size_t WS_P = WS_R1;
-constexpr size_t WS_OB = WS_R1 + 96 * MiB;
-constexpr size_t WS_KV = WS_R1 + 96 * MiB;
-constexpr size_t WS_PREV = WS_KV + 64 * MiB;
-constexpr size_t WS_UP = WS_R1;
-constexpr size_t WS_HALO = WS_R1 + 192 * MiB;
-constexpr size_t WS_SCR = WS_HALO + 4 * MiB;
-constexpr size_t WS_END = WS_SCR + 32 * MiB;
+constexpr size_t WS_XN = WS_P + 96 * MiB;
+constexpr size_t WS_W_UP0 = WS_XN + 32 * MiB;
+constexpr size_t WS_W_ABOUT = WS_W_UP0 + 44 * MiB;
+constexpr size_t WS_W_ABIN = WS_W_ABOUT + 8 * MiB;
+constexpr size_t WS_ROPE = WS_W_ABIN + 24 * MiB;
+constexpr size_t WS_CTL = WS_ROPE + 2 * MiB, CTL_ZERO_BYTES = 1 * MiB;
+constexpr size_t WS_SS = WS_CTL + 128 * 1024;
+constexpr size_t WS_LNS = WS_CTL + 512 * 1024;
+constexpr size_t WS_CNT = WS_CTL + 768 * 1024;
+constexpr size_t WS_SCAL = WS_CTL + 1 * MiB;
+constexpr size_t WS_X = WS_ACT, WS_UP = WS_ACT, WS_SCR = WS_ACT;
+constexpr size_t WS_END = WS_SCAL + 1 * MiB;
 
 constexpr int RING_BYTES = 131072;
 constexpr int LDSCTL_OFF = RING_BYTES, MISC_OFF = LDSCTL_OFF + 320;
@@ -580,6 +621,7 @@
 constexpr int OFF_WS = 2 * SHM_V + 2 * SHM_K;
 constexpr int OFF_TB = OFF_WS + 8 * 64 * 4;
 constexpr int OFF_FLG = OFF_TB + 448 * 4;
+__device__ __forceinline__ size_t pblk(size_t row, int col) { return ((size_t)(col >> 8) * MTOK + row) * 256 + (col & 255); }
 #define KSWZ(row, colB) ((row) * 256 + ((colB) ^ (((row) & 7) << 4)))
 #define SBAR() __builtin_amdgcn_sched_barrier(0)
 __device__ __forceinline__ int crow(int r, int hi) { return (r & 3) + 8 * (r >> 2) + 4 * hi; }
@@ -742,7 +784,7 @@
 constexpr int B2_K = 0, B2_V = 2 * SHM_K, B2_P = B2_V + 4 * SHM_V, B2_X = 131072 + 1024;
 constexpr int B2_AL = B2_X, B2_FL = B2_AL + 1024, B2_LI = B2_FL + 64, B2_TB = B2_LI + 512;
 template <int LDP, int LDO>
-__device__ __forceinline__ void attnB2_unit(const bf16* __restrict__ Qb, const bf16* Pbase, int koff, int voff, float* __restrict__ Ob, int q128, char* lds, int sel = 0) {
+__device__ __forceinline__ void attnB2_unit(const bf16* __restrict__ Qb, const bf16* Pbase, int koff, int voff, bf16* __restrict__ Ob, int q128, char* lds, int sel = 0) {
   int tid = threadIdx.x; asm volatile("" : "+v"(tid));
   const int wid = __builtin_amdgcn_readfirstlane(tid >> 6), lane = tid & 63, r32 = lane & 31, hi = lane >> 5, pw = wid & 3;
   const int NT = 2 * q128 + 2;
@@ -773,15 +815,17 @@
 #pragma unroll
       for (int d0 = 0; d0 < 8; ++d0) qr[d0] = *reinterpret_cast<const bf16x8*>(Qw + d0 * 16); }
     B2SYNC();
-#define B2PROD(t_) do { f32x16 p0, p1; qkt(p0, p1, lds + B2_K + ((t_) & 1) * SHM_K, qr, r32, hi); \
-      if ((t_) > chunk_w) { _Pragma("unroll") for (int r = 0; r < 16; ++r) { p0[r] = -1e30f; p1[r] = -1e30f; } } \
-      else if ((t_) >= NT - 4) { const float* tbj = tb + (ib0 + 64 * (t_)); \
-        _Pragma("unroll") for (int r = 0; r < 16; ++r) { p0[r] += tbj[(r & 3) + 8 * (r >> 2)]; p1[r] += tbj[32 + (r & 3) + 8 * (r >> 2)]; } } \
-      float mn_, al_; partialSM(p0, p1, m_reg, mn_, al_); bf16x8 pa0, pa1, pa2, pa3; finishSM(p0, p1, al_, l_reg, pa0, pa1, pa2, pa3); \
-      char* pb_ = lds + B2_P + ((((t_) & 1) * 4 + pw) * 4) * 1024 + lane * 16; \
-      *(bf16x8*)(pb_) = pa0; *(bf16x8*)(pb_ + 1024) = pa1; *(bf16x8*)(pb_ + 2048) = pa2; *(bf16x8*)(pb_ + 3072) = pa3; \
-      if (hi == 0) al_s[(((t_) & 1) * 4 + pw) * 32 + r32] = al_; \
-      const int any_ = __any(al_ < 1.f) ? 1 : 0; if (lane == 0) fl_s[((t_) & 1) * 4 + pw] = any_; } while (0)
+#define B2PROD(t_) do { char* pb_ = lds + B2_P + ((((t_) & 1) * 4 + pw) * 4) * 1024 + lane * 16; \
+      if ((t_) > chunk_w) {                                          \
+        const bf16x8 z_ = {0, 0, 0, 0, 0, 0, 0, 0}; *(bf16x8*)(pb_) = z_; *(bf16x8*)(pb_ + 1024) = z_; *(bf16x8*)(pb_ + 2048) = z_; *(bf16x8*)(pb_ + 3072) = z_; \
+        if (hi == 0) al_s[(((t_) & 1) * 4 + pw) * 32 + r32] = 1.f; if (lane == 0) fl_s[((t_) & 1) * 4 + pw] = 0; \
+      } else { f32x16 p0, p1; qkt(p0, p1, lds + B2_K + ((t_) & 1) * SHM_K, qr, r32, hi); \
+        if ((t_) >= NT - 4) { const float* tbj = tb + (ib0 + 64 * (t_)); \
+          _Pragma("unroll") for (int r = 0; r < 16; ++r) { p0[r] += tbj[(r & 3) + 8 * (r >> 2)]; p1[r] += tbj[32 + (r & 3) + 8 * (r >> 2)]; } } \
+        float mn_, al_; partialSM(p0, p1, m_reg, mn_, al_); bf16x8 pa0, pa1, pa2, pa3; finishSM(p0, p1, al_, l_reg, pa0, pa1, pa2, pa3); \
+        *(bf16x8*)(pb_) = pa0; *(bf16x8*)(pb_ + 1024) = pa1; *(bf16x8*)(pb_ + 2048) = pa2; *(bf16x8*)(pb_ + 3072) = pa3; \
+        if (hi == 0) al_s[(((t_) & 1) * 4 + pw) * 32 + r32] = al_; \
+        const int any_ = __any(al_ < 1.f) ? 1 : 0; if (lane == 0) fl_s[((t_) & 1) * 4 + pw] = any_; } } while (0)
     B2PROD(0);
     B2SYNC();
     for (int j = 0; j < NT; ++j) {
@@ -816,11 +860,11 @@
     float rli[16];
 #pragma unroll
     for (int r = 0; r < 16; ++r) rli[r] = li_s[pw * 32 + crow(r, hi)];
-    float* Ow = Ob + (long)(pw * QBLK) * LDO;
+    bf16* Ow = Ob + (long)(pw * QBLK) * LDO;
 #pragma unroll
     for (int r = 0; r < 16; ++r) { const int orow = crow(r, hi);
 #pragma unroll
-      for (int d = 0; d < 8; ++d) Ow[(long)orow * LDO + d * 32 + r32] = o[d][r] * rli[r]; }
+      for (int d = 0; d < 8; ++d) Ow[(long)orow * LDO + d * 32 + r32] = (bf16)f2bf(o[d][r] * rli[r]); }
   }
   __syncthreads();
 #undef B2DMA_K
@@ -838,7 +882,7 @@
   const bf16* Qw = Qb + (long)(wid * QBLK + r32) * LDP + hi * 8;
 #pragma unroll
   for (int d0 = 0; d0 < 8; ++d0) qr[d0] = *reinterpret_cast<const bf16x8*>(Qw + d0 * 16);
-  const int srow = lane >> 1, scol = (lane & 1) * 64;
+  const int srow = lane >> 4, scol = (lane & 15) * 8;
   const int vo = (srow * LDP + scol) * 2;
   const int vb0 = (int)(uintptr_t)V_lds + v_rd_base(lane);
   const int krow = lane >> 4, kch = lane & 15;
@@ -849,12 +893,12 @@
   bf16x8 tv[8];
 #define AKDMA(ht_) do { _Pragma("unroll") for (int j = 0; j < 8; ++j) { const int row_ = 4 * j + krow; \
       __builtin_amdgcn_global_load_lds((const unsigned*)(Ksrc + (size_t)((ht_) * 32 + row_) * LDP + ((kch ^ (row_ & 7)) << 3)), (__attribute__((address_space(3))) unsigned*)(uintptr_t)(klds + j * 1024), 16, 0, 0); } } while (0)
-#define AVLOAD(ht_) do { const int sV_ = __builtin_amdgcn_readfirstlane((voff + (ht_) * 32 * LDP) * 2); _Pragma("unroll") for (int j = 0; j < 8; ++j) tv[j] = bload16(rs, vo + 16 * j, sV_); } while (0)
+#define AVLOAD(ht_) do { const int sV_ = __builtin_amdgcn_readfirstlane((voff + (ht_) * 32 * LDP) * 2); _Pragma("unroll") for (int j = 0; j < 8; ++j) tv[j] = bload16(rs, vo + j * (4 * LDP * 2), sV_); } while (0)
   AKDMA(htd); AVLOAD(htd);
   for (int ht = htd; ht >= 0; --ht) {
     asm volatile("s_waitcnt vmcnt(0)" ::: "memory");
 #pragma unroll
-    for (int j = 0; j < 8; ++j) *(bf16x8*)(V_lds + v_st(srow, scol + 8 * j)) = tv[j];
+    for (int j = 0; j < 8; ++j) *(bf16x8*)(V_lds + v_st(4 * j + srow, scol)) = tv[j];
     if (ht > 0) AVLOAD(ht - 1);
     asm volatile("s_waitcnt lgkmcnt(0)" ::: "memory");
     f32x16 p0 = f32x16{};
@@ -869,8 +913,8 @@
 #pragma unroll
     for (int g = 0; g < 4; ++g) { float s_ = 0.f;
 #pragma unroll
-      for (int i = 0; i < 4; ++i) { const int r = 4 * g + i; const float x = p0[r] * SCALE; p0[r] = x;
-        const float sp = __logf(1.f + __expf(-fabsf(x))); const float ln = (crow(r, hi) < lim) ? -(fmaxf(x, 0.f) + sp) : 0.f;
+      for (int i = 0; i < 4; ++i) { const int r = 4 * g + i; const float x = p0[r] * (SCALE * 1.4426950408889634f); p0[r] = x;
+        const float sp = __builtin_amdgcn_logf(1.f + __builtin_amdgcn_exp2f(-fabsf(x))); const float ln = (crow(r, hi) < lim) ? -(fmaxf(x, 0.f) + sp) : 0.f;
         Ln[r] = ln; s_ += ln; }
       qs[g] = s_; }
 #pragma unroll
@@ -881,7 +925,7 @@
 #pragma unroll
       for (int i = 3; i >= 0; --i) { const int r = 4 * g + i;
         const bool valid = crow(r, hi) < lim;
-        const float w = valid ? __expf(Ln[r] + p0[r] + E) : 0.f; E += Ln[r]; p0[r] = w; }
+        const float w = valid ? __builtin_amdgcn_exp2f(Ln[r] + p0[r] + E) : 0.f; E += Ln[r]; p0[r] = w; }
       run += qs[g] + oq[g]; }
     R += run;
     bf16x8 pa0, pa1; PK4(p0, 0, pa0); PK4(p0, 8, pa1);
@@ -890,7 +934,7 @@
       o[D0] = __builtin_amdgcn_mfma_f32_32x32x16_bf16(pa0, mk8a(l0, h0), o[D0], 0, 0, 0); o[D0] = __builtin_amdgcn_mfma_f32_32x32x16_bf16(pa1, mk8a(l1, h1), o[D0], 0, 0, 0); } while (0)
     AV_ONE(0); AV_ONE(1); AV_ONE(2); AV_ONE(3);
 #undef AV_ONE
-    if (__all(R < -104.f)) break;
+    if (__all(R < -150.04f)) break;
   }
 #undef AKDMA
 #undef AVLOAD
@@ -922,8 +966,8 @@
     bf16x8 vv[4];
 #pragma unroll
     for (int it = 0; it < 4; ++it) { const int task = it * 512 + tid, vt = task >> 10, row = (task >> 4) & 63, sc = (task & 15) * 8;
-      vv[it] = *reinterpret_cast<const bf16x8*>(P + (t0 + row) * LDP + 1024 + h * 256 + vt * 128 + sc); }
-    const int m = tid >> 3, dc = (tid & 7) * 8; const bf16* kr = P + (t0 + m) * LDP + 512 + h * 128;
+      vv[it] = *reinterpret_cast<const bf16x8*>(P + pblk(t0 + row, 1024 + h * 256 + vt * 128 + sc)); }
+    const int m = tid >> 3, dc = (tid & 7) * 8; const bf16* kr = P + pblk(t0 + m, 512 + h * 128);
     const v4u lo4 = *(const v4u*)(kr + dc), hi4 = *(const v4u*)(kr + 64 + dc);
     float2 csv[8]; { const float2* cs = ROPE + (size_t)(64 * n + m) * 64 + dc;
 #pragma unroll
@@ -960,13 +1004,13 @@
   { v4u klo[2], khi[2]; float2 csv[2][8]; bf16x8 vv[2][4]; const int m = tid >> 3, dc = (tid & 7) * 8;
 #pragma unroll
     for (int cc = 0; cc < 2; ++cc) { const int n = 2 * np + cc; const size_t t0 = (size_t)b * SEQ + 64 * n;
-      const bf16* kr = P + (t0 + m) * LDP + 512 + h * 128; klo[cc] = *(const v4u*)(kr + dc); khi[cc] = *(const v4u*)(kr + 64 + dc);
+      const bf16* kr = P + pblk(t0 + m, 512 + h * 128); klo[cc] = *(const v4u*)(kr + dc); khi[cc] = *(const v4u*)(kr + 64 + dc);
       const float2* cs = ROPE + (size_t)(64 * n + m) * 64 + dc;
 #pragma unroll
       for (int q = 0; q < 8; ++q) csv[cc][q] = cs[q];
 #pragma unroll
       for (int it = 0; it < 4; ++it) { const int task = it * 512 + tid, vt = task >> 10, row = (task >> 4) & 63, sc = (task & 15) * 8;
-        vv[cc][it] = *reinterpret_cast<const bf16x8*>(P + (t0 + row) * LDP + 1024 + h * 256 + vt * 128 + sc); } }
+        vv[cc][it] = *reinterpret_cast<const bf16x8*>(P + pblk(t0 + row, 1024 + h * 256 + vt * 128 + sc)); } }
 #pragma unroll
     for (int cc = 0; cc < 2; ++cc) { float ol[8], oh[8]; rot8(klo[cc], khi[cc], csv[cc], 1.f, ol, oh);
       *(v4u*)(lds + cc * CH + KSWZ(m, dc * 2)) = pack8(ol); *(v4u*)(lds + cc * CH + KSWZ(m, (64 + dc) * 2)) = pack8(oh);
@@ -975,7 +1019,7 @@
         *(bf16x8*)(lds + cc * CH + SHM_V + vt * SHM_V + v_st(row, sc)) = vv[cc][it]; } } }
   const int n = 2 * np + cw; const size_t tq = (size_t)b * SEQ + 64 * n + 32 * qh + r32;
   bf16x8 qr[8];
-  { const bf16* qrow = P + tq * LDP + h * 128 + hi * 8; const float2* cs = ROPE + (size_t)(64 * n + 32 * qh + r32) * 64 + hi * 8;
+  { const bf16* qrow = P + pblk(tq, h * 128) + hi * 8; const float2* cs = ROPE + (size_t)(64 * n + 32 * qh + r32) * 64 + hi * 8;
 #pragma unroll
     for (int d0 = 0; d0 < 4; ++d0) { const v4u lo4 = *(const v4u*)(qrow + d0 * 16), hi4 = *(const v4u*)(qrow + 64 + d0 * 16);
       float ol[8], oh[8]; rot8(lo4, hi4, cs + d0 * 16, SCALE, ol, oh);
@@ -1022,7 +1066,7 @@
 #pragma unroll
     for (int r = 0; r < 16; ++r)
 #pragma unroll
-      for (int d0 = 0; d0 < 4; ++d0) gv[r][d0] = P[(trow0 + crow(r, hi)) * LDP + 2048 + h * 256 + 128 * eh + 32 * d0 + r32];
+      for (int d0 = 0; d0 < 4; ++d0) gv[r][d0] = P[pblk(trow0 + crow(r, hi), 2048 + h * 256 + 128 * eh + 32 * d0 + r32)];
 #pragma unroll
     for (int r = 0; r < 16; ++r) { const int rl = crow(r, hi); const float tot = red[wid * 32 + rl] + red[(wid ^ 1) * 32 + rl]; const float rstd = rsqrtf(tot * (1.f / 256.f) + 1e-6f);
       const size_t row = trow0 + rl;
@@ -1041,7 +1085,7 @@
     v4u vin[8]; unsigned long long s1v[8], s2v[8];
 #pragma unroll
     for (int it = 0; it < 8; ++it) { const int j = it * 16 + (tid >> 5);
-      vin[it] = *(const v4u*)(P + (t0 + j) * LDP + 4096 + g * 256 + cc); s1v[it] = lnsum[2 * (t0 + j)]; s2v[it] = lnsum[2 * (t0 + j) + 1]; }
+      vin[it] = *(const v4u*)(P + pblk(t0 + j, 4096 + g * 256 + cc)); s1v[it] = lnsum[2 * (t0 + j)]; s2v[it] = lnsum[2 * (t0 + j) + 1]; }
     const f32x4 g0 = *(const f32x4*)(lng + g * 256 + cc), g1 = *(const f32x4*)(lng + g * 256 + cc + 4), b0 = *(const f32x4*)(lnb + g * 256 + cc), b1 = *(const f32x4*)(lnb + g * 256 + cc + 4);
 #pragma unroll
     for (int it = 0; it < 8; ++it) { const int j = it * 16 + (tid >> 5); const v4u v4 = vin[it];
@@ -1067,7 +1111,7 @@
 #pragma unroll
     for (int r = 0; r < 16; ++r)
 #pragma unroll
-      for (int d0 = 0; d0 < 4; ++d0) uv[r][d0] = P[(t0 + 32 * ib + crow(r, hi)) * LDP + 3072 + g * 256 + 128 * ct + 32 * d0 + r32];
+      for (int d0 = 0; d0 < 4; ++d0) uv[r][d0] = P[pblk(t0 + 32 * ib + crow(r, hi), 3072 + g * 256 + 128 * ct + 32 * d0 + r32)];
 #pragma unroll
     for (int r = 0; r < 16; ++r) { const int i = 32 * ib + crow(r, hi); const float bi = bs[i]; const size_t row = t0 + i;
 #pragma unroll
@@ -1124,16 +1168,16 @@
 
 #define RAW_TO_XN(SRC, SSP) do { \
         for (int m = gw; m < MTOK; m += NGW) { const GAS f32x4* xr = (const GAS f32x4*)((SRC) + (size_t)m * DM) + lane; f32x4 v[8]; float s = 0.f; \
-            _Pragma("unroll") for (int j = 0; j < 8; ++j) { v[j] = xr[64 * j]; s += (v[j].x * v[j].x + v[j].y * v[j].y) + (v[j].z * v[j].z + v[j].w * v[j].w); } \
+            _Pragma("unroll") for (int j = 0; j < 8; ++j) { v[j] = __builtin_nontemporal_load(xr + 64 * j); s += (v[j].x * v[j].x + v[j].y * v[j].y) + (v[j].z * v[j].z + v[j].w * v[j].w); } \
             s = wave_sum(s); if (lane == 0) (SSP)[m] = (unsigned long long)(s * 16777216.f); \
             GAS v2u* o8 = (GAS v2u*)(XN + (size_t)m * DM) + lane; \
             _Pragma("unroll") for (int j = 0; j < 8; ++j) { v2u w; w.x = pk2(v[j].x, v[j].y); w.y = pk2(v[j].z, v[j].w); o8[64 * j] = w; } } } while (0)
 
 #ifndef CT_P5
-#define CT_P5 4300
+#define CT_P5 3200
 #endif
     constexpr int CT_ABIN = 32 * (AB_IN / 64), CT_SQ = 32 * (DM / 64), CT_CDIN = 32 * (CD_IN / 64), CT_UP = 32 * (DFF2 / 64), CT_DN = (DFF / 64) * (DM / 64);
-    constexpr int CT_L0 = CT_ABIN + CT_SQ + CT_UP + CT_DN, CT_ALL = CT_L0 + CT_CDIN + CT_SQ + CT_UP + CT_DN, CT_S1 = CT_L0 + CT_P5, CT_S2 = CT_ALL - CT_DN;
+    constexpr int CT_L0 = CT_ABIN + CT_SQ + CT_UP + CT_DN, CT_ALL = CT_L0 + CT_CDIN + CT_SQ + CT_UP + CT_DN, CT_S1 = CT_L0 + CT_P5, CT_S2 = CT_ALL - CT_DN, CT_PRO = CT_L0 - CT_DN;
 #define CONVERT_TILES(FIRST, LAST, W_ID, N_W) do { \
         LAS unsigned* T = (LAS unsigned*)(ldsl + wave * 9216); \
         const int rp = lane >> 4, cq = lane & 15; \
@@ -1149,38 +1193,44 @@
             if (r < CT_UP) { t = TileRef{AIN(16) + (size_t)DM * DFF2, W_UP1, AIN(2) + DM, DM, DFF2, 1}; return r; } r -= CT_UP; \
             t = TileRef{AIN(19) + (size_t)DFF * DM, W_DN1, nullptr, DFF, DM, 0}; return r; \
         }; \
-        f32x4 va[8], vb[8]; float ga[8], gb[8]; \
-        auto tile_load = [&](int it) { \
+        f32x4 va[2][8], vb[2][8]; float ga[2][8], gb[2][8];                                 \
+        auto tile_load = [&](int it, const int s_) __attribute__((always_inline)) { \
             TileRef t; const int r = tile_ref(it, t); const int nblk = t.N / 64, kb = r / nblk, nb = r % nblk; \
             const float* p = t.src + (size_t)(kb * 64 + 2 * rp) * t.N + nb * 64 + 4 * cq; \
             _Pragma("unroll") \
-            for (int i = 0; i < 8; ++i) { va[i] = __builtin_nontemporal_load((const f32x4*)(p + (size_t)(8 * i) * t.N)); vb[i] = __builtin_nontemporal_load((const f32x4*)(p + (size_t)(8 * i + 1) * t.N)); \
-                ga[i] = t.gk ? t.gk[kb * 64 + 8 * i + 2 * rp] : 1.f; gb[i] = t.gk ? t.gk[kb * 64 + 8 * i + 2 * rp + 1] : 1.f; } \
+            for (int i = 0; i < 8; ++i) { va[s_][i] = __builtin_nontemporal_load((const f32x4*)(p + (size_t)(8 * i) * t.N)); vb[s_][i] = __builtin_nontemporal_load((const f32x4*)(p + (size_t)(8 * i + 1) * t.N)); \
+                ga[s_][i] = t.gk ? t.gk[kb * 64 + 8 * i + 2 * rp] : 1.f; gb[s_][i] = t.gk ? t.gk[kb * 64 + 8 * i + 2 * rp + 1] : 1.f; } \
         }; \
         const int ct_last = (LAST), ct_step = (N_W); \
-        int it = (FIRST) + (W_ID); \
-        if (it < ct_last) tile_load(it); \
-        while (it < ct_last) { \
+        auto tile_emit = [&](int it, const int s_, int nxt) __attribute__((always_inline)) {     \
             _Pragma("unroll") \
             for (int i = 0; i < 8; ++i) { \
                 _Pragma("unroll") \
-                for (int j = 0; j < 4; ++j) T[(4 * cq + j) * 36 + 4 * i + rp] = pk2(va[i][j] * ga[i], vb[i][j] * gb[i]); } \
+                for (int j = 0; j < 4; ++j) T[(4 * cq + j) * 32 + ((4 * i + rp) ^ ((cq & 7) << 2))] = pk2(va[s_][i][j] * ga[s_][i], vb[s_][i][j] * gb[s_][i]); }     \
             TileRef t; const int r = tile_ref(it, t); const int nblk = t.N / 64, kb = r / nblk, nb = r % nblk; \
             const int n0_ = nb * 64; const int drow0 = !t.perm ? n0_ : (n0_ < DFF ? (n0_ >> 7) * 256 + (n0_ & 127) : ((n0_ - DFF) >> 7) * 256 + 128 + ((n0_ - DFF) & 127)); \
-            const int nxt = it + ct_step; \
-            if (nxt < ct_last) tile_load(nxt); \
+            if (nxt < ct_last) tile_load(nxt, s_); \
             LDS_WAIT(); asm volatile("" ::: "memory"); \
             _Pragma("unroll") \
             for (int o = 0; o < 8; ++o) { const int idx = o * 64 + lane, n = idx >> 3, c = idx & 7; \
-                const v4u w = *(const LAS v4u*)(T + n * 36 + 4 * c); \
+                const v4u w = *(const LAS v4u*)(T + n * 32 + 4 * (c ^ ((n >> 2) & 7))); \
                 *(GAS v4u*)(t.dst + (size_t)(drow0 + n) * t.K + kb * 64 + 8 * c) = w; } \
             LDS_WAIT(); asm volatile("" ::: "memory"); \
-            it = nxt; \
+        }; \
+        int it = (FIRST) + (W_ID); \
+        if (it < ct_last) tile_load(it, 0); \
+        if (it + ct_step < ct_last) tile_load(it + ct_step, 1); \
+        while (it < ct_last) { \
+            tile_emit(it, 0, it + 2 * ct_step); \
+            if (it + ct_step < ct_last) tile_emit(it + ct_step, 1, it + 3 * ct_step); \
+            it += 2 * ct_step; \
         } \
     } while (0)
 
     for (int rep_ = 0; rep_ < NREP(0); ++rep_) if (IN(0)) { if (rep_) GRID_BAR(); PHASE_ENV();
-        if (G == 256) { CONVERT_TILES(0, CT_L0, gw, NGW); } else { CONVERT_TILES(0, CT_ALL, gw, NGW); }
+        RAW_TO_XN(x_in, SS);
+        if (G == 256) { CONVERT_TILES(CT_ABIN + CT_SQ, CT_PRO, gw, NGW); CONVERT_TILES(0, CT_ABIN + CT_SQ, gw, NGW); }
+        else { CONVERT_TILES(0, CT_ALL, gw, NGW); }
         for (int e = gt; e < SEQ * 64; e += NGT) { const int pos = e >> 6, i = e & 63;
             double f = 1.0; for (int k = 0; k < i; ++k) f *= 0.8659643233600653;
             const float ang = (float)pos * (float)f;
@@ -1191,7 +1241,6 @@
             float a = lv[lane] * lv[128 + lane] + lv[64 + lane] * lv[192 + lane]; float b = lv[256 + lane] * lv[384 + lane] + lv[320 + lane] * lv[448 + lane];
             a = wave_sum(a); b = wave_sum(b);
             if (lane == 0) SCAL[0] = expf(a) - expf(b) + 0.2f; }
-        RAW_TO_XN(x_in, SS);
     }
     SEAM(0);
 
@@ -1209,7 +1258,7 @@
           const bf16* Pb = P + (size_t)b * SEQ * AB_IN;
           for (int i = 0; i < 2; ++i) { const int q128 = i ? 31 - s : s;
               att::attnB2_unit<AB_IN, 1024>(Pb + (size_t)(128 * q128) * AB_IN + 3072 + h * 256 + comp * 128, Pb, 4096 + h * 256 + comp * 128, 5120 + h * 256,
-                                            OBF + (size_t)comp * MTOK * 1024 + (size_t)(b * SEQ + 128 * q128) * 1024 + h * 256, q128, (char*)lds, ap_->sel); } }
+                                            (bf16*)OBF + (size_t)comp * MTOK * 1024 + (size_t)(b * SEQ + 128 * q128) * 1024 + h * 256, q128, (char*)lds, ap_->sel); } }
 #endif
 #ifndef NO_A
 #ifndef NREP_A
@@ -1228,11 +1277,19 @@
         f32x4 g4[4];
 #pragma unroll
         for (int q = 0; q < 4; ++q) g4[q] = *(const f32x4*)(sg + (lane & 15) * 16 + q * 4);
+        const bf16* OBH = (const bf16*)OBF;
         for (int row0 = gw * 2; row0 < MTOK; row0 += NGW * 2) { f32x4 a[2][4], c[2][4];
+            v4u ra[2][2], rc[2][2];
 #pragma unroll
             for (int rr = 0; rr < 2; ++rr)
 #pragma unroll
-                for (int q = 0; q < 4; ++q) { a[rr][q] = *(const f32x4*)(OBF + (size_t)(row0 + rr) * 1024 + lane * 16 + q * 4); c[rr][q] = *(const f32x4*)(OBF + (size_t)MTOK * 1024 + (size_t)(row0 + rr) * 1024 + lane * 16 + q * 4); }
+                for (int q = 0; q < 2; ++q) { ra[rr][q] = *(const v4u*)(OBH + (size_t)(row0 + rr) * 1024 + lane * 16 + q * 8); rc[rr][q] = *(const v4u*)(OBH + (size_t)MTOK * 1024 + (size_t)(row0 + rr) * 1024 + lane * 16 + q * 8); }
+#pragma unroll
+            for (int rr = 0; rr < 2; ++rr)
+#pragma unroll
+                for (int q = 0; q < 2; ++q) {
+                    a[rr][2 * q] = (f32x4){bflo(ra[rr][q].x), bfhi(ra[rr][q].x), bflo(ra[rr][q].y), bfhi(ra[rr][q].y)}; a[rr][2 * q + 1] = (f32x4){bflo(ra[rr][q].z), bfhi(ra[rr][q].z), bflo(ra[rr][q].w), bfhi(ra[rr][q].w)};
+                    c[rr][2 * q] = (f32x4){bflo(rc[rr][q].x), bfhi(rc[rr][q].x), bflo(rc[rr][q].y), bfhi(rc[rr][q].y)}; c[rr][2 * q + 1] = (f32x4){bflo(rc[rr][q].z), bfhi(rc[rr][q].z), bflo(rc[rr][q].w), bfhi(rc[rr][q].w)}; }
 #pragma unroll
             for (int rr = 0; rr < 2; ++rr) { float ss = 0.f;
 #pragma unroll
@@ -1257,25 +1314,25 @@
 #endif
 #if FIX_IN_DOWN
 #define FIX_PHASE(PB, L) if (IN(PB) && !IN(PB + 1) && IN(PB + 2)) GRID_BAR();
-#define FIX_LOCAL(L) { pg8::Unit fu; for (int fi = 0; S.next(fi, fu); ++fi) conv_fix_panel(HALO, ACT, AIN(17) + (size_t)(L) * 3 * DFF2, AIN(18) + (size_t)(L) * DFF2, fu.pm, tid); \
-          asm volatile("s_waitcnt vmcnt(0)" ::: "memory"); __syncthreads(); }
+#define FIX_LOCAL(L) auto fix_hook = [&]() __attribute__((always_inline)) { pg8::Unit fu; for (int fi = 0; S.next(fi, fu); ++fi) conv_fix_panel(HALO, ACT, AIN(17) + (size_t)(L) * 3 * DFF2, AIN(18) + (size_t)(L) * DFF2, fu.pm, tid); \
+          asm volatile("s_waitcnt vmcnt(0)" ::: "memory"); __syncthreads(); };
 #else
 #define FIX_PHASE(PB, L) \
     for (int rep_ = 0; rep_ < NREP(PB + 1); ++rep_) if (IN(PB + 1)) { if (rep_) GRID_BAR(); PHASE_ENV(); conv_fix(HALO, ACT, AIN(17) + (size_t)(L) * 3 * DFF2, AIN(18) + (size_t)(L) * DFF2, gt, NGT); } \
     SEAM(PB + 1);
-#define FIX_LOCAL(L)
+#define FIX_LOCAL(L) pg8::NoHook fix_hook;
 #endif
 #define FFN_PHASES(PB, WUP, WDN, L, SSIN, SSOUT) \
     for (int rep_ = 0; rep_ < NREP(PB); ++rep_) if (IN(PB)) { if (rep_) GRID_BAR(); PHASE_ENV(); pg8::Gemm g{XN, WUP, MTOK, DFF2, DM}; pg8::StaticOrder S; S.init(MTOK, DFF2, G, bx); \
         pg8::EpiConv E{ACT, SS + (SSIN) * MTOK, AIN(17) + (size_t)(L) * 3 * DFF2, AIN(18) + (size_t)(L) * DFF2, HALO, ldsl}; \
         pg8::gemm_phase<pg8::EpiConv, pg8::StaticOrder, true, true>(ldsl, g, S, E, tid); \
-        if (G == 256 && bx >= 128) { if ((PB) == 5) { CONVERT_TILES(CT_L0, CT_S1, (bx - 128) * NWAVES + wave, 128 * NWAVES); } else { CONVERT_TILES(CT_S2, CT_ALL, (bx - 128) * NWAVES + wave, 128 * NWAVES); } } } \
+        if (G == 256 && bx >= 128) { if ((PB) == 5) { CONVERT_TILES(CT_PRO, CT_S1, (bx - 128) * NWAVES + wave, 128 * NWAVES); } else { CONVERT_TILES(CT_S2, CT_ALL, (bx - 128) * NWAVES + wave, 128 * NWAVES); } } } \
     SEAM(PB); \
     FIX_PHASE(PB, L) \
     for (int rep_ = 0; rep_ < NREP(PB + 2); ++rep_) if (IN(PB + 2)) { if (rep_) GRID_BAR(); PHASE_ENV(); pg8::Gemm g{ACT, WDN, MTOK, DM, DFF}; pg8::StaticOrder S; S.init(MTOK, DM, G, bx); \
         FIX_LOCAL(L) \
-        if ((L) == 1 && G == 256) { pg8::EpiFinal E{XN, DM, SS + (SSOUT) * MTOK, (unsigned*)(ws + WS_CNT), AIN(3), ap_->out}; pg8::gemm_phase<pg8::EpiFinal, pg8::StaticOrder, false, true>(ldsl, g, S, E, tid); } \
-        else { pg8::EpiRes E{nullptr, XN, DM, SS + (SSOUT) * MTOK}; pg8::gemm_phase<pg8::EpiRes, pg8::StaticOrder, false, true>(ldsl, g, S, E, tid); } } \
+        if ((L) == 1 && G == 256) { pg8::EpiFinal E{XN, DM, SS + (SSOUT) * MTOK, (unsigned*)(ws + WS_CNT), AIN(3), ap_->out}; pg8::gemm_phase<pg8::EpiFinal, pg8::StaticOrder, false, true>(ldsl, g, S, E, tid, fix_hook); } \
+        else { pg8::EpiRes E{nullptr, XN, DM, SS + (SSOUT) * MTOK}; pg8::gemm_phase<pg8::EpiRes, pg8::StaticOrder, false, true>(ldsl, g, S, E, tid, fix_hook); } } \
     SEAM(PB + 2);
 
     auto conv_fix = [&](const bf16* halo, bf16* act, const float* cw, const float* cb, int gt_, int ngt_) {
@@ -1331,7 +1388,7 @@
     FFN_PHASES(5, W_UP0, W_DN0, 0, 1, 2)
 
     for (int rep_ = 0; rep_ < NREP(8); ++rep_) if (IN(8)) { if (rep_) GRID_BAR(); PHASE_ENV(); pg8::Gemm g{XN, W_CDIN, MTOK, CD_IN, DM}; pg8::StaticOrder S; S.init(MTOK, CD_IN, G, bx);
-        pg8::EpiBf16 E{P, CD_IN, SS + 2 * MTOK, LNS, 16, 20}; pg8::gemm_phase<pg8::EpiBf16, pg8::StaticOrder, true, true>(ldsl, g, S, E, tid);
+        pg8::EpiBf16 E{P, CD_IN, SS + 2 * MTOK, LNS, 16, 20, MTOK}; pg8::gemm_phase<pg8::EpiBf16, pg8::StaticOrder, true, true>(ldsl, g, S, E, tid);
         if (G == 256 && bx >= 128) { CONVERT_TILES(CT_S1, CT_S2, (bx - 128) * NWAVES + wave, 128 * NWAVES); } }
     SEAM(8);
 
@@ -1399,6 +1456,7 @@
         grid = cus;
     }
     if (grid < 0) return;
+    const size_t ws_shift = ((ws_size - WS_END) >> 21) << 21; d_ws = (char*)d_ws + ws_shift;
     hipMemsetAsync((char*)d_ws + WS_CTL, 0, CTL_ZERO_BYTES, stream);
     Args a{};
     for (int i = 0; i < 20; ++i) a.in[i] = (const float*)d_in[i];
```

New measurement: 1.716 ms. 1.03x faster.
